# Optimization experiments

Hardware: AMD Instinct MI355X
Metric: run time of the kernel (lower is better)

## Reference

```python
import math
import jax
import jax.numpy as jnp
from jax import lax


D_MODEL = 1024
BATCH = 8
SEQ = 4096
DEPTH = 2

GRID_W = 64
CTX_LEN = 256
N_BRANCH = 3
MIX_W = 512
SHORT_CONV = 4
DN_H = 4
DN_DK = 128
DN_DV = MIX_W // DN_H
DN_W = DN_H * DN_DK
DN_CHUNK = 64
LRU_W = MIX_W
LRU_G = 8
LRU_BS = LRU_W // LRU_G
LRU_C = 8.0
DA_H = 4
DA_D = 64
DA_DV = MIX_W // DA_H
DA_QW = DA_H * 2 * DA_D
ATTN_BLOCK = 128
ROPE_BASE = 10000.0
ROPE_NF = DA_D // 4
D_FF = -(-8 * D_MODEL // (3 * 256)) * 256
SPLIT = (DN_W, DN_W, DN_H * DN_DV, DN_H * DN_DV, 2 * DN_H, 2 * DN_H, LRU_W, LRU_W, DA_QW, DA_QW, DA_H * DA_DV, N_BRANCH * D_MODEL)
IN_COLS = sum(SPLIT)


def rmsnorm(x, w, eps=1e-6):
    xf = x.astype(jnp.float32)
    y = xf * lax.rsqrt(jnp.mean(xf * xf, axis=-1, keepdims=True) + eps) * w.astype(jnp.float32)
    return y.astype(x.dtype)


def l2norm(x, eps=1e-6):
    xf = x.astype(jnp.float32)
    return xf * lax.rsqrt(jnp.sum(xf * xf, axis=-1, keepdims=True) + eps)


def modulate(h, shift, scale):
    return h * (1.0 + scale[:, None]) + shift[:, None]


def split_cols(p):
    out, start = [], 0
    for size in SPLIT:
        out.append(p[..., start:start + size])
        start += size
    return out


def flip_t(t):
    return jnp.flip(t, axis=1)


def ident_t(t):
    return t


def centred_dwconv(x, w):
    K = w.shape[0]
    left = (K - 1) // 2
    T = x.shape[1]
    xp = jnp.pad(x, ((0, 0), (left, K - 1 - left), (0, 0)))
    y = xp[:, 0:T] * w[0]
    for j in range(1, K):
        y = y + xp[:, j:j + T] * w[j]
    return y


def axial_angles(n_tokens):
    rows = n_tokens // GRID_W
    row = jnp.repeat(jnp.arange(rows, dtype=jnp.float32), GRID_W)
    col = jnp.tile(jnp.arange(GRID_W, dtype=jnp.float32), rows)
    inv = ROPE_BASE ** (-jnp.arange(ROPE_NF, dtype=jnp.float32) / ROPE_NF)
    return jnp.stack([row[:, None] * inv, col[:, None] * inv], axis=1)


def rope_2d(x, rope_cs):
    cos, sin = rope_cs
    B, T, H, Dh = x.shape
    xr = x.astype(jnp.float32).reshape(B, T, H, 2, 2, Dh // 4)
    x1, x2 = xr[..., 0, :], xr[..., 1, :]
    cos = cos[None, :, None]
    sin = sin[None, :, None]
    out = jnp.stack([x1 * cos - x2 * sin, x2 * cos + x1 * sin], axis=-2)
    return out.reshape(B, T, H, Dh).astype(x.dtype)


def gated_delta_chunked(q, k, v, g, beta, s0):
    B, T, H, DK = q.shape
    DV = v.shape[-1]
    C = DN_CHUNK
    N = T // C

    def to_chunks(t):
        t = t.astype(jnp.float32).reshape((B, N, C, H) + t.shape[3:])
        return jnp.moveaxis(t, (1, 3), (0, 2))

    q = to_chunks(q) * (DK ** -0.5)
    k = to_chunks(k)
    v = to_chunks(v)
    beta = to_chunks(beta)
    g = jnp.cumsum(to_chunks(g), axis=-1)
    incl = jnp.tril(jnp.ones((C, C), dtype=bool))
    strict = jnp.tril(jnp.ones((C, C), dtype=bool), -1)
    diff = g[..., :, None] - g[..., None, :]
    decay = jnp.where(incl, jnp.exp(jnp.where(incl, diff, 0.0)), 0.0)
    kb = k * beta[..., None]
    lower = jnp.where(strict, jnp.einsum('nbhid,nbhjd->nbhij', kb, k) * decay, 0.0)
    a_mat = lower + jnp.eye(C, dtype=jnp.float32)
    w = lax.linalg.triangular_solve(a_mat, kb * jnp.exp(g)[..., None], left_side=True, lower=True, unit_diagonal=True)
    u = lax.linalg.triangular_solve(a_mat, v * beta[..., None], left_side=True, lower=True, unit_diagonal=True)
    qk = jnp.where(incl, jnp.einsum('nbhid,nbhjd->nbhij', q, k) * decay, 0.0)
    q_in = q * jnp.exp(g)[..., None]
    k_out = k * jnp.exp(g[..., -1:] - g)[..., None]
    g_end = jnp.exp(g[..., -1])

    def step(s, inp):
        q_n, w_n, u_n, qk_n, ko_n, ge_n = inp
        v_new = u_n - jnp.einsum('bhck,bhkv->bhcv', w_n, s)
        o = jnp.einsum('bhck,bhkv->bhcv', q_n, s) + jnp.einsum('bhij,bhjv->bhiv', qk_n, v_new)
        s = s * ge_n[..., None, None] + jnp.einsum('bhck,bhcv->bhkv', ko_n, v_new)
        return s, o

    s_fin, o = lax.scan(step, s0.astype(jnp.float32), (q_in, w, u, qk, k_out, g_end))
    o = jnp.moveaxis(o, (0, 2), (1, 3)).reshape(B, T, H, DV)
    return o, s_fin


def deltanet_branch(pc, pl, conv_w, a_log, dt_bias, out_norm, need_ctx):
    def prep(q, k, v, a, b):
        B, T, _ = q.shape
        qkv = jax.nn.silu(centred_dwconv(jnp.concatenate([q, k, v], axis=-1), conv_w))
        q, k, v = jnp.split(qkv, [DN_W, 2 * DN_W], axis=-1)
        q = l2norm(q.reshape(B, T, DN_H, DN_DK))
        k = l2norm(k.reshape(B, T, DN_H, DN_DK))
        v = v.reshape(B, T, DN_H, DN_DV)
        g = -jnp.exp(a_log.astype(jnp.float32)) * jax.nn.softplus(a.reshape(B, T, 2, DN_H).astype(jnp.float32) + dt_bias.astype(jnp.float32))
        bt = jax.nn.sigmoid(b.reshape(B, T, 2, DN_H).astype(jnp.float32))
        return q, k, v, g, bt

    qc, kc, vc, gc, bc = prep(pc[0], pc[1], pc[2], pc[4], pc[5])
    ql, kl, vl, gl, bl = prep(pl[0], pl[1], pl[2], pl[4], pl[5])
    B = ql.shape[0]
    outs_c, outs_l = [], []
    for d in range(2):
        f = flip_t if d else ident_t
        s0 = jnp.zeros((B, DN_H, DN_DK, DN_DV), jnp.float32)
        oc, s_ctx = gated_delta_chunked(f(qc), f(kc), f(vc), f(gc[:, :, d]), f(bc[:, :, d]), s0)
        ol, _ = gated_delta_chunked(f(ql), f(kl), f(vl), f(gl[:, :, d]), f(bl[:, :, d]), s_ctx)
        outs_c.append(f(oc))
        outs_l.append(f(ol))

    def finish(o, z):
        B, T = z.shape[:2]
        o = rmsnorm(o, out_norm) * jax.nn.silu(z.reshape(B, T, DN_H, DN_DV).astype(jnp.float32))
        return o.reshape(B, T, DN_H * DN_DV).astype(z.dtype)

    y_l = finish(outs_l[0] + outs_l[1], pl[3])
    y_c = finish(outs_c[0] + outs_c[1], pc[3]) if need_ctx else None
    return y_c, y_l


def rglru_coeffs(xb, wa, ba, wi, bi, lam):
    B, T, W = xb.shape
    xg = xb.reshape(B, T, LRU_G, LRU_BS)
    r = jax.nn.sigmoid((jnp.einsum('btgi,gij->btgj', xg, wa).reshape(B, T, W) + ba).astype(jnp.float32))
    i = jax.nn.sigmoid((jnp.einsum('btgi,gij->btgj', xg, wi).reshape(B, T, W) + bi).astype(jnp.float32))
    log_a = -LRU_C * r * jax.nn.softplus(-lam.astype(jnp.float32))
    a = jnp.exp(log_a)
    b = jnp.sqrt(1.0 - jnp.exp(2.0 * log_a)) * (i * xb.astype(jnp.float32))
    return a, b


def linear_scan(a, b, h0):
    def combine(e1, e2):
        a1, b1 = e1
        a2, b2 = e2
        return a1 * a2, a2 * b1 + b2
    a_cum, b_cum = lax.associative_scan(combine, (a, b), axis=1)
    return b_cum + a_cum * h0[:, None, :]


def rglru_branch(pc, pl, conv_w, conv_b, wa, ba, wi, bi, lam, need_ctx):
    xc = centred_dwconv(pc[0], conv_w) + conv_b
    xl = centred_dwconv(pl[0], conv_w) + conv_b
    B = xl.shape[0]
    hs_c, hs_l = [], []
    for d in range(2):
        f = flip_t if d else ident_t
        a, b = rglru_coeffs(f(xc), wa[d], ba[d], wi[d], bi[d], lam[d])
        h_c = linear_scan(a, b, jnp.zeros((B, LRU_W), jnp.float32))
        a, b = rglru_coeffs(f(xl), wa[d], ba[d], wi[d], bi[d], lam[d])
        h_l = linear_scan(a, b, h_c[:, -1])
        hs_c.append(f(h_c))
        hs_l.append(f(h_l))

    def finish(h, y):
        return (h * jax.nn.gelu(y.astype(jnp.float32))).astype(y.dtype)

    y_l = finish(hs_l[0] + hs_l[1], pl[1])
    y_c = finish(hs_c[0] + hs_c[1], pc[1]) if need_ctx else None
    return y_c, y_l


def diff_attend(q1, q2, k1, k2, v, lam):
    scale = DA_D ** -0.5
    s1 = jnp.einsum('bqhd,bkhd->bhqk', q1.astype(jnp.float32), k1) * scale
    s2 = jnp.einsum('bqhd,bkhd->bhqk', q2.astype(jnp.float32), k2) * scale
    p = jax.nn.softmax(s1, axis=-1) - lam * jax.nn.softmax(s2, axis=-1)
    return jnp.einsum('bhqk,bkhv->bqhv', p, v)


def diffattn_branch(pc, pl, rope_cs, lam_vecs, sub_norm, lam_init, need_ctx):
    def heads(q, k, v):
        B, T, _ = q.shape
        q = q.reshape(B, T, DA_H, 2, DA_D)
        k = k.reshape(B, T, DA_H, 2, DA_D)
        return q[..., 0, :], q[..., 1, :], k[..., 0, :], k[..., 1, :], v.reshape(B, T, DA_H, DA_DV)

    q1c, q2c, k1c, k2c, vc = heads(pc[0], pc[1], pc[2])
    q1l, q2l, k1l, k2l, vl = heads(pl[0], pl[1], pl[2])
    q1l = rope_2d(q1l, rope_cs)
    q2l = rope_2d(q2l, rope_cs)
    k1l = rope_2d(k1l, rope_cs)
    k2l = rope_2d(k2l, rope_cs)
    lv = lam_vecs.astype(jnp.float32)
    lam = jnp.exp(jnp.sum(lv[0] * lv[1])) - jnp.exp(jnp.sum(lv[2] * lv[3])) + lam_init
    k1c32, k2c32, vc32 = k1c.astype(jnp.float32), k2c.astype(jnp.float32), vc.astype(jnp.float32)
    k1 = jnp.concatenate([k1c32, k1l.astype(jnp.float32)], axis=1)
    k2 = jnp.concatenate([k2c32, k2l.astype(jnp.float32)], axis=1)
    v = jnp.concatenate([vc32, vl.astype(jnp.float32)], axis=1)
    B, T = q1l.shape[:2]
    nb = T // ATTN_BLOCK

    def blocks(t):
        return jnp.moveaxis(t.reshape(B, nb, ATTN_BLOCK, DA_H, DA_D), 1, 0)

    o_l = lax.map(lambda qq: diff_attend(qq[0], qq[1], k1, k2, v, lam), (blocks(q1l), blocks(q2l)))
    o_l = jnp.moveaxis(o_l, 0, 1).reshape(B, T, DA_H, DA_DV)

    def finish(o, like):
        o = rmsnorm(o, sub_norm, 1e-5) * (1.0 - lam_init)
        return o.reshape(o.shape[0], o.shape[1], DA_H * DA_DV).astype(like.dtype)

    y_l = finish(o_l, pl[2])
    if need_ctx:
        y_c = finish(diff_attend(q1c, q2c, k1c32, k2c32, vc32, lam), pc[2])
    else:
        y_c = None
    return y_c, y_l


def merge_branches(ya, yb, yc, gate_logits, w_branch, w_out):
    B, T, _ = ya.shape
    up = jnp.einsum('btnm,nmd->btnd', jnp.stack([ya, yb, yc], axis=2), w_branch)
    gates = jax.nn.sigmoid(gate_logits.reshape(B, T, N_BRANCH, D_MODEL))
    return jnp.einsum('btnd,btnd->btd', gates, up) @ w_out


def mixer_sublayer(u_c, u_l, rope_cs, lam_init, need_ctx, w_in, dn_conv, dn_a_log, dn_dt_bias, dn_norm, lru_conv_w, lru_conv_b, lru_wa, lru_ba, lru_wi, lru_bi, lru_lambda, da_lambda, da_norm, w_branch, w_out):
    pc = split_cols(u_c @ w_in)
    pl = split_cols(u_l @ w_in)
    ya_c, ya_l = deltanet_branch(pc[0:6], pl[0:6], dn_conv, dn_a_log, dn_dt_bias, dn_norm, need_ctx)
    yb_c, yb_l = rglru_branch(pc[6:8], pl[6:8], lru_conv_w, lru_conv_b, lru_wa, lru_ba, lru_wi, lru_bi, lru_lambda, need_ctx)
    yc_c, yc_l = diffattn_branch(pc[8:11], pl[8:11], rope_cs, da_lambda, da_norm, lam_init, need_ctx)
    y_l = merge_branches(ya_l, yb_l, yc_l, pl[11], w_branch, w_out)
    y_c = merge_branches(ya_c, yb_c, yc_c, pc[11], w_branch, w_out) if need_ctx else None
    return y_c, y_l


def swiglu(h, wg, wu, wd):
    return (jax.nn.silu(h @ wg) * (h @ wu)) @ wd


def setup_inputs(seed: int = 0) -> dict:
    key = jax.random.key(seed)
    ks = jax.random.split(key, 28)
    L, D = DEPTH, D_MODEL
    f32 = jnp.float32

    def nrm(k, shape, scale):
        return jax.random.normal(k, shape, f32) * scale

    dt = jnp.exp(jax.random.uniform(ks[11], (L, 2, DN_H), f32, minval=math.log(1e-3), maxval=math.log(1e-1)))
    a_pow = jax.random.uniform(ks[19], (L, 2, LRU_W), f32, minval=0.9, maxval=0.999)
    a_base = a_pow ** (1.0 / LRU_C)
    return {
        'x': nrm(ks[0], (BATCH, SEQ, D), 1.0),
        'c': nrm(ks[1], (BATCH, D), 1.0),
        'ctx': nrm(ks[2], (BATCH, CTX_LEN, D), 1.0),
        'c_ctx': nrm(ks[3], (D,), 1.0),
        'w_mod': nrm(ks[4], (L, D, 6 * D), D ** -0.5),
        'b_mod': nrm(ks[5], (L, 6 * D), 0.02),
        'norm_mix': 1.0 + nrm(ks[6], (L, D), 0.02),
        'norm_ffn': 1.0 + nrm(ks[7], (L, D), 0.02),
        'w_in': nrm(ks[8], (L, D, IN_COLS), D ** -0.5),
        'dn_conv': nrm(ks[9], (L, SHORT_CONV, 3 * DN_W), SHORT_CONV ** -0.5),
        'dn_a_log': jnp.log(jax.random.uniform(ks[10], (L, 2, DN_H), f32, minval=1.0, maxval=16.0)),
        'dn_dt_bias': dt + jnp.log(-jnp.expm1(-dt)),
        'dn_norm': 1.0 + nrm(ks[12], (L, DN_DV), 0.02),
        'lru_conv_w': nrm(ks[13], (L, SHORT_CONV, LRU_W), SHORT_CONV ** -0.5),
        'lru_conv_b': nrm(ks[14], (L, LRU_W), 0.01),
        'lru_wa': nrm(ks[15], (L, 2, LRU_G, LRU_BS, LRU_BS), LRU_BS ** -0.5),
        'lru_ba': nrm(ks[16], (L, 2, LRU_W), 0.01),
        'lru_wi': nrm(ks[17], (L, 2, LRU_G, LRU_BS, LRU_BS), LRU_BS ** -0.5),
        'lru_bi': nrm(ks[18], (L, 2, LRU_W), 0.01),
        'lru_lambda': jnp.log(a_base) - jnp.log1p(-a_base),
        'da_lambda': nrm(ks[20], (L, 4, DA_D), 0.1),
        'da_norm': 1.0 + nrm(ks[21], (L, DA_DV), 0.02),
        'w_branch': nrm(ks[22], (L, N_BRANCH, MIX_W, D), MIX_W ** -0.5),
        'w_out': nrm(ks[23], (L, D, D), D ** -0.5),
        'w_ffn_gate': nrm(ks[24], (L, D, D_FF), D ** -0.5),
        'w_ffn_up': nrm(ks[25], (L, D, D_FF), D ** -0.5),
        'w_ffn_down': nrm(ks[26], (L, D_FF, D), D_FF ** -0.5),
        'norm_final': 1.0 + nrm(ks[27], (D,), 0.02),
    }


def reference(x, c, ctx, c_ctx, w_mod, b_mod, norm_mix, norm_ffn, w_in, dn_conv, dn_a_log, dn_dt_bias, dn_norm, lru_conv_w, lru_conv_b, lru_wa, lru_ba, lru_wi, lru_bi, lru_lambda, da_lambda, da_norm, w_branch, w_out, w_ffn_gate, w_ffn_up, w_ffn_down, norm_final):
    ang = axial_angles(x.shape[1])
    rope_cs = (jnp.cos(ang), jnp.sin(ang))
    s_lat = jax.nn.silu(c)
    s_ctx = jax.nn.silu(c_ctx)[None]
    h_lat, h_ctx = x, ctx
    for l in range(DEPTH):
        need_ctx = l < DEPTH - 1
        lam_init = 0.8 - 0.6 * math.exp(-0.3 * l)
        mod_l = jnp.split(s_lat @ w_mod[l] + b_mod[l], 6, axis=-1)
        mod_c = jnp.split(s_ctx @ w_mod[l] + b_mod[l], 6, axis=-1)
        u_l = modulate(rmsnorm(h_lat, norm_mix[l]), mod_l[0], mod_l[1])
        u_c = modulate(rmsnorm(h_ctx, norm_mix[l]), mod_c[0], mod_c[1])
        y_c, y_l = mixer_sublayer(u_c, u_l, rope_cs, lam_init, need_ctx, w_in[l], dn_conv[l], dn_a_log[l], dn_dt_bias[l], dn_norm[l], lru_conv_w[l], lru_conv_b[l], lru_wa[l], lru_ba[l], lru_wi[l], lru_bi[l], lru_lambda[l], da_lambda[l], da_norm[l], w_branch[l], w_out[l])
        h_lat = h_lat + mod_l[2][:, None] * y_l
        h_lat = h_lat + mod_l[5][:, None] * swiglu(modulate(rmsnorm(h_lat, norm_ffn[l]), mod_l[3], mod_l[4]), w_ffn_gate[l], w_ffn_up[l], w_ffn_down[l])
        if need_ctx:
            h_ctx = h_ctx + mod_c[2][:, None] * y_c
            h_ctx = h_ctx + mod_c[5][:, None] * swiglu(modulate(rmsnorm(h_ctx, norm_ffn[l]), mod_c[3], mod_c[4]), w_ffn_gate[l], w_ffn_up[l], w_ffn_down[l])
    return rmsnorm(h_lat, norm_final)
```

## Files before the change

kernel.hip:

```cpp
#include <hip/hip_runtime.h>
#include <hip/hip_cooperative_groups.h>
#include <cstdio>
#include <cstdint>
namespace cg = cooperative_groups;

#ifndef MEGA
#define MEGA 1
#endif

typedef unsigned short bf16_t;
typedef short bf16x8 __attribute__((ext_vector_type(8)));
typedef float f32x4 __attribute__((ext_vector_type(4)));
typedef unsigned u32x4 __attribute__((ext_vector_type(4)));
typedef unsigned u32x2 __attribute__((ext_vector_type(2)));
#define DEV __device__ __forceinline__

constexpr int D = 1024, NB = 8, SEQ = 4096, CTXL = 256, SB = 4352, MR = NB * SB, PW = 4096, DFF = 2816;
constexpr int C_DNQ = 0, C_DNK = 512, C_DNV = 1024, C_DNZ = 1536, C_LX = 2048, C_LG = 2560, C_DAQ = 3072, C_DAK = 3584;
constexpr int NIN = 4736;
constexpr int GLD = 80;

enum { I_X = 0, I_C, I_CTX, I_CCTX, I_WMOD, I_BMOD, I_NMIX, I_NFFN, I_WIN, I_DNCONV, I_DNALOG, I_DNDT, I_DNNORM, I_LCW, I_LCB,
       I_LWA, I_LBA, I_LWI, I_LBI, I_LLAM, I_DALAM, I_DANORM, I_WBR, I_WOUT, I_WFG, I_WFU, I_WFD, I_NFIN };

// ... 452 lines not shown
        for (int n = 0; n < 3; ++n) {
            f32x4 au[8][4]; zero_acc(au);
            const bf16_t* Y; int ldy;
            if (n == 0) { Y = wsb(p, O_TA) + (size_t)row0 * 512; ldy = 512; }
            else if (n == 1) { Y = P + (size_t)row0 * PW + C_LG; ldy = PW; }
            else { Y = P + (size_t)row0 * PW + C_DAQ; ldy = PW; }
            const int sc0 = sgcol(n, col0);
            gemm_core<8, 4>(Y, ldy, W + W_BR + ((size_t)n * 1024 + col0) * 512, 512, 512, au, sA);
            u32x4 sg[16];
            const bf16_t* ip = P + (size_t)(row0 + tid) * PW + sc0;
#pragma unroll
            for (int q = 0; q < 16; ++q) sg[q] = *(const u32x4*)(ip + q * 8);
#pragma unroll
            for (int mt = 0; mt < 8; ++mt)
#pragma unroll
                for (int nt = 0; nt < 4; ++nt) {
                    const unsigned g01 = sg[mt * 2 + (nt >> 1)][(nt & 1) * 2], g23 = sg[mt * 2 + (nt >> 1)][(nt & 1) * 2 + 1];
                    m[mt][nt][0] += lo16(g01) * au[mt][nt][0]; m[mt][nt][1] += hi16(g01) * au[mt][nt][1];
                    m[mt][nt][2] += lo16(g23) * au[mt][nt][2]; m[mt][nt][3] += hi16(g23) * au[mt][nt][3];
                }
        }
#pragma unroll
        for (int mt = 0; mt < 8; ++mt) {
            __builtin_amdgcn_sched_barrier(0);
            bf16_t* up = U + (size_t)(row0 + wr * 128 + mt * 16 + l15) * D + col0 + wc * 64 + quad * 4;
#pragma unroll
            for (int nt = 0; nt < 4; ++nt) { u32x2 o; o.x = pack2(m[mt][nt][0], m[mt][nt][1]); o.y = pack2(m[mt][nt][2], m[mt][nt][3]); *(u32x2*)(up + nt * 16) = o; }
        }
    }
}

DEV void phase_resid(const Params& p, int l, const bf16_t* A, int lda, const bf16_t* Wt, int K, int chunk, bool first, bool latent_only, unsigned char* smem) {
    bf16_t* sA = (bf16_t*)smem;
    const int tid = get_tid(), lane = tid & 63, wv = tid >> 6, wr = wv >> 1, wc = wv & 1, l15 = lane & 15, quad = lane >> 4;
    const int nrt = latent_only ? 128 : 136;
    for (TileIter ti(nrt, 8); ti.valid(); ti.next()) {
        int tm, tn; ti.get(tm, tn);
        const int row0 = rowtile0(tm, latent_only), col0 = tn * 128;
        f32x4 acc[8][4]; zero_acc(acc);
        gemm_core<8, 4>(A + (size_t)row0 * lda, lda, Wt + (size_t)col0 * K, K, K, acc, sA);
        const float* md = wsf(p, O_MOD) + ((size_t)l * 9 + modrow(row0)) * 6144 + chunk * D + col0 + wc * 64 + quad * 4;
        const float* hs0 = first ? xrow(p, row0) : hrow(p, row0);
        float* hd0 = hrow(p, row0);
        f32x4 mg[4];
#pragma unroll
        for (int nt = 0; nt < 4; ++nt) mg[nt] = *(const f32x4*)(md + nt * 16);
#pragma unroll
        for (int mt = 0; mt < 8; ++mt) {
            __builtin_amdgcn_sched_barrier(0);
            const size_t ro = (size_t)(wr * 128 + mt * 16 + l15) * D + col0 + wc * 64 + quad * 4;
#pragma unroll
            for (int nt = 0; nt < 4; ++nt) { const f32x4 h = *(const f32x4*)(hs0 + ro + nt * 16); *(f32x4*)(hd0 + ro + nt * 16) = h + mg[nt] * acc[mt][nt]; }
        }
    }
}
DEV void phase_gu(const Params& p, bool latent_only, unsigned char* smem) {
    bf16_t* sA = (bf16_t*)smem;
    const int tid = get_tid(), lane = tid & 63, wv = tid >> 6, wr = wv >> 1, wc = wv & 1, l15 = lane & 15, quad = lane >> 4;
    const bf16_t* U = wsb(p, O_U); const bf16_t* W = wsb(p, O_WT) + W_GU;
    bf16_t* P = wsb(p, O_P);
    const int nrt = latent_only ? 128 : 136;
    for (TileIter ti(nrt, 44); ti.valid(); ti.next()) {
        int tm, tn; ti.get(tm, tn);
        const int row0 = rowtile0(tm, latent_only);
        f32x4 acc[8][4]; zero_acc(acc);
        gemm_core<8, 4>(U + (size_t)row0 * D, D, W + (size_t)tn * 128 * D, D, D, acc, sA);
#pragma unroll
        for (int mt = 0; mt < 8; ++mt) {
            __builtin_amdgcn_sched_barrier(0);
            bf16_t* pp = P + (size_t)(row0 + wr * 128 + mt * 16 + l15) * PW + (tn * 4 + wc * 2) * 16 + quad * 4;
#pragma unroll
            for (int pr = 0; pr < 2; ++pr) {
                const f32x4 g = acc[mt][2 * pr], u = acc[mt][2 * pr + 1];
                u32x2 o; o.x = pack2(silu(g[0]) * u[0], silu(g[1]) * u[1]); o.y = pack2(silu(g[2]) * u[2], silu(g[3]) * u[3]);
                *(u32x2*)(pp + pr * 16) = o;
            }
        }
    }
}

DEV int chunk_of(int dir, int n) { return dir ? (n < 4 ? 3 - n : 71 - n) : n; }

typedef float f32x2 __attribute__((ext_vector_type(2)));
DEV void dn_solve(const float* __restrict__ Lt_s0, const bf16_t* __restrict__ colp, const float* __restrict__ mulp0, const float sg, bf16_t* __restrict__ outp) {
    int vz = 0; asm volatile("" : "+v"(vz));
    const float* __restrict__ Lt_s = Lt_s0 + vz; const float* __restrict__ mulp = mulp0 + vz;
    f32x2 X0, X1, X2, X3, X4, X5, X6, X7, X8, X9, X10, X11, X12, X13, X14, X15, X16, X17, X18, X19, X20, X21, X22, X23, X24, X25, X26, X27, X28, X29, X30, X31;
    f32x4 La0, La1, La2, La3, La4, La5, La6, La7, La8, La9, La10, La11, La12, La13, La14, La15, Lb0, Lb1, Lb2, Lb3, Lb4, Lb5, Lb6, Lb7, Lb8, Lb9, Lb10, Lb11, Lb12, Lb13, Lb14, Lb15;
    X0 = (f32x2){bf2f(colp[0]) * mulp[0], bf2f(colp[136]) * mulp[1]};
    X1 = (f32x2){bf2f(colp[272]) * mulp[2], bf2f(colp[408]) * mulp[3]};
    X2 = (f32x2){bf2f(colp[544]) * mulp[4], bf2f(colp[680]) * mulp[5]};
    X3 = (f32x2){bf2f(colp[816]) * mulp[6], bf2f(colp[952]) * mulp[7]};
    X4 = (f32x2){bf2f(colp[1088]) * mulp[8], bf2f(colp[1224]) * mulp[9]};
    X5 = (f32x2){bf2f(colp[1360]) * mulp[10], bf2f(colp[1496]) * mulp[11]};
    X6 = (f32x2){bf2f(colp[1632]) * mulp[12], bf2f(colp[1768]) * mulp[13]};
    X7 = (f32x2){bf2f(colp[1904]) * mulp[14], bf2f(colp[2040]) * mulp[15]};
    X8 = (f32x2){bf2f(colp[2176]) * mulp[16], bf2f(colp[2312]) * mulp[17]};
    X9 = (f32x2){bf2f(colp[2448]) * mulp[18], bf2f(colp[2584]) * mulp[19]};
    X10 = (f32x2){bf2f(colp[2720]) * mulp[20], bf2f(colp[2856]) * mulp[21]};
    X11 = (f32x2){bf2f(colp[2992]) * mulp[22], bf2f(colp[3128]) * mulp[23]};
    X12 = (f32x2){bf2f(colp[3264]) * mulp[24], bf2f(colp[3400]) * mulp[25]};
    X13 = (f32x2){bf2f(colp[3536]) * mulp[26], bf2f(colp[3672]) * mulp[27]};
    X14 = (f32x2){bf2f(colp[3808]) * mulp[28], bf2f(colp[3944]) * mulp[29]};
    X15 = (f32x2){bf2f(colp[4080]) * mulp[30], bf2f(colp[4216]) * mulp[31]};
    X16 = (f32x2){bf2f(colp[4352]) * mulp[32], bf2f(colp[4488]) * mulp[33]};
    X17 = (f32x2){bf2f(colp[4624]) * mulp[34], bf2f(colp[4760]) * mulp[35]};
    X18 = (f32x2){bf2f(colp[4896]) * mulp[36], bf2f(colp[5032]) * mulp[37]};
    X19 = (f32x2){bf2f(colp[5168]) * mulp[38], bf2f(colp[5304]) * mulp[39]};
    X20 = (f32x2){bf2f(colp[5440]) * mulp[40], bf2f(colp[5576]) * mulp[41]};
    X21 = (f32x2){bf2f(colp[5712]) * mulp[42], bf2f(colp[5848]) * mulp[43]};
    X22 = (f32x2){bf2f(colp[5984]) * mulp[44], bf2f(colp[6120]) * mulp[45]};
    X23 = (f32x2){bf2f(colp[6256]) * mulp[46], bf2f(colp[6392]) * mulp[47]};
    X24 = (f32x2){bf2f(colp[6528]) * mulp[48], bf2f(colp[6664]) * mulp[49]};
    X25 = (f32x2){bf2f(colp[6800]) * mulp[50], bf2f(colp[6936]) * mulp[51]};
    X26 = (f32x2){bf2f(colp[7072]) * mulp[52], bf2f(colp[7208]) * mulp[53]};
    X27 = (f32x2){bf2f(colp[7344]) * mulp[54], bf2f(colp[7480]) * mulp[55]};
    X28 = (f32x2){bf2f(colp[7616]) * mulp[56], bf2f(colp[7752]) * mulp[57]};
    X29 = (f32x2){bf2f(colp[7888]) * mulp[58], bf2f(colp[8024]) * mulp[59]};
    X30 = (f32x2){bf2f(colp[8160]) * mulp[60], bf2f(colp[8296]) * mulp[61]};
    X31 = (f32x2){bf2f(colp[8432]) * mulp[62], bf2f(colp[8568]) * mulp[63]};
    La0 = *(const f32x4*)(Lt_s + 0);
    La1 = *(const f32x4*)(Lt_s + 4);
    La2 = *(const f32x4*)(Lt_s + 8);
    La3 = *(const f32x4*)(Lt_s + 12);
    La4 = *(const f32x4*)(Lt_s + 16);
    La5 = *(const f32x4*)(Lt_s + 20);
    La6 = *(const f32x4*)(Lt_s + 24);
    La7 = *(const f32x4*)(Lt_s + 28);
    La8 = *(const f32x4*)(Lt_s + 32);
    La9 = *(const f32x4*)(Lt_s + 36);
    La10 = *(const f32x4*)(Lt_s + 40);
    La11 = *(const f32x4*)(Lt_s + 44);
    La12 = *(const f32x4*)(Lt_s + 48);
    La13 = *(const f32x4*)(Lt_s + 52);
    La14 = *(const f32x4*)(Lt_s + 56);
    La15 = *(const f32x4*)(Lt_s + 60);
    Lb0 = *(const f32x4*)(Lt_s + 68);
    Lb1 = *(const f32x4*)(Lt_s + 72);
    Lb2 = *(const f32x4*)(Lt_s + 76);
    Lb3 = *(const f32x4*)(Lt_s + 80);
    Lb4 = *(const f32x4*)(Lt_s + 84);
    Lb5 = *(const f32x4*)(Lt_s + 88);
    Lb6 = *(const f32x4*)(Lt_s + 92);
    Lb7 = *(const f32x4*)(Lt_s + 96);
    Lb8 = *(const f32x4*)(Lt_s + 100);
    Lb9 = *(const f32x4*)(Lt_s + 104);
    Lb10 = *(const f32x4*)(Lt_s + 108);
    Lb11 = *(const f32x4*)(Lt_s + 112);
    Lb12 = *(const f32x4*)(Lt_s + 116);
    Lb13 = *(const f32x4*)(Lt_s + 120);
    Lb14 = *(const f32x4*)(Lt_s + 124);
    Lb15 = *(const f32x4*)(Lt_s + 128);
    __builtin_amdgcn_sched_barrier(0);
    { const float xj = X0[0]; const f32x2 xj2 = (f32x2){xj, xj};
      X0 -= (f32x2){La0[0], La0[1]} * xj2;
      X1 -= (f32x2){La0[2], La0[3]} * xj2;
      X2 -= (f32x2){La1[0], La1[1]} * xj2;
      X3 -= (f32x2){La1[2], La1[3]} * xj2;
      X4 -= (f32x2){La2[0], La2[1]} * xj2;
      X5 -= (f32x2){La2[2], La2[3]} * xj2;
      X6 -= (f32x2){La3[0], La3[1]} * xj2;
      X7 -= (f32x2){La3[2], La3[3]} * xj2;
      X8 -= (f32x2){La4[0], La4[1]} * xj2;
      X9 -= (f32x2){La4[2], La4[3]} * xj2;
      X10 -= (f32x2){La5[0], La5[1]} * xj2;
      X11 -= (f32x2){La5[2], La5[3]} * xj2;
      X12 -= (f32x2){La6[0], La6[1]} * xj2;
      X13 -= (f32x2){La6[2], La6[3]} * xj2;
      X14 -= (f32x2){La7[0], La7[1]} * xj2;
      X15 -= (f32x2){La7[2], La7[3]} * xj2;
      X16 -= (f32x2){La8[0], La8[1]} * xj2;
      X17 -= (f32x2){La8[2], La8[3]} * xj2;
      X18 -= (f32x2){La9[0], La9[1]} * xj2;
      X19 -= (f32x2){La9[2], La9[3]} * xj2;
      X20 -= (f32x2){La10[0], La10[1]} * xj2;
      X21 -= (f32x2){La10[2], La10[3]} * xj2;
      X22 -= (f32x2){La11[0], La11[1]} * xj2;
      X23 -= (f32x2){La11[2], La11[3]} * xj2;
      X24 -= (f32x2){La12[0], La12[1]} * xj2;
      X25 -= (f32x2){La12[2], La12[3]} * xj2;
      X26 -= (f32x2){La13[0], La13[1]} * xj2;
      X27 -= (f32x2){La13[2], La13[3]} * xj2;
      X28 -= (f32x2){La14[0], La14[1]} * xj2;
      X29 -= (f32x2){La14[2], La14[3]} * xj2;
      X30 -= (f32x2){La15[0], La15[1]} * xj2;
      X31 -= (f32x2){La15[2], La15[3]} * xj2;
    }
    __builtin_amdgcn_sched_barrier(0);
    La0 = *(const f32x4*)(Lt_s + 136);
    La1 = *(const f32x4*)(Lt_s + 140);
    La2 = *(const f32x4*)(Lt_s + 144);
    La3 = *(const f32x4*)(Lt_s + 148);
    La4 = *(const f32x4*)(Lt_s + 152);
    La5 = *(const f32x4*)(Lt_s + 156);
    La6 = *(const f32x4*)(Lt_s + 160);
    La7 = *(const f32x4*)(Lt_s + 164);
    La8 = *(const f32x4*)(Lt_s + 168);
    La9 = *(const f32x4*)(Lt_s + 172);
    La10 = *(const f32x4*)(Lt_s + 176);
    La11 = *(const f32x4*)(Lt_s + 180);
    La12 = *(const f32x4*)(Lt_s + 184);
    La13 = *(const f32x4*)(Lt_s + 188);
    La14 = *(const f32x4*)(Lt_s + 192);
    La15 = *(const f32x4*)(Lt_s + 196);
    __builtin_amdgcn_sched_barrier(0);
    { const float xj = X0[1]; const f32x2 xj2 = (f32x2){xj, xj};
      X1 -= (f32x2){Lb0[2], Lb0[3]} * xj2;
      X2 -= (f32x2){Lb1[0], Lb1[1]} * xj2;
      X3 -= (f32x2){Lb1[2], Lb1[3]} * xj2;
      X4 -= (f32x2){Lb2[0], Lb2[1]} * xj2;
      X5 -= (f32x2){Lb2[2], Lb2[3]} * xj2;
      X6 -= (f32x2){Lb3[0], Lb3[1]} * xj2;
      X7 -= (f32x2){Lb3[2], Lb3[3]} * xj2;
      X8 -= (f32x2){Lb4[0], Lb4[1]} * xj2;
      X9 -= (f32x2){Lb4[2], Lb4[3]} * xj2;
      X10 -= (f32x2){Lb5[0], Lb5[1]} * xj2;
      X11 -= (f32x2){Lb5[2], Lb5[3]} * xj2;
      X12 -= (f32x2){Lb6[0], Lb6[1]} * xj2;
      X13 -= (f32x2){Lb6[2], Lb6[3]} * xj2;
      X14 -= (f32x2){Lb7[0], Lb7[1]} * xj2;
      X15 -= (f32x2){Lb7[2], Lb7[3]} * xj2;
      X16 -= (f32x2){Lb8[0], Lb8[1]} * xj2;
      X17 -= (f32x2){Lb8[2], Lb8[3]} * xj2;
      X18 -= (f32x2){Lb9[0], Lb9[1]} * xj2;
      X19 -= (f32x2){Lb9[2], Lb9[3]} * xj2;
      X20 -= (f32x2){Lb10[0], Lb10[1]} * xj2;
      X21 -= (f32x2){Lb10[2], Lb10[3]} * xj2;
      X22 -= (f32x2){Lb11[0], Lb11[1]} * xj2;
      X23 -= (f32x2){Lb11[2], Lb11[3]} * xj2;
      X24 -= (f32x2){Lb12[0], Lb12[1]} * xj2;
      X25 -= (f32x2){Lb12[2], Lb12[3]} * xj2;
      X26 -= (f32x2){Lb13[0], Lb13[1]} * xj2;
      X27 -= (f32x2){Lb13[2], Lb13[3]} * xj2;
      X28 -= (f32x2){Lb14[0], Lb14[1]} * xj2;
      X29 -= (f32x2){Lb14[2], Lb14[3]} * xj2;
      X30 -= (f32x2){Lb15[0], Lb15[1]} * xj2;
      X31 -= (f32x2){Lb15[2], Lb15[3]} * xj2;
    }
    __builtin_amdgcn_sched_barrier(0);
    Lb1 = *(const f32x4*)(Lt_s + 208);
    Lb2 = *(const f32x4*)(Lt_s + 212);
    Lb3 = *(const f32x4*)(Lt_s + 216);
    Lb4 = *(const f32x4*)(Lt_s + 220);
    Lb5 = *(const f32x4*)(Lt_s + 224);
    Lb6 = *(const f32x4*)(Lt_s + 228);
    Lb7 = *(const f32x4*)(Lt_s + 232);
    Lb8 = *(const f32x4*)(Lt_s + 236);
    Lb9 = *(const f32x4*)(Lt_s + 240);
    Lb10 = *(const f32x4*)(Lt_s + 244);
    Lb11 = *(const f32x4*)(Lt_s + 248);
    Lb12 = *(const f32x4*)(Lt_s + 252);
    Lb13 = *(const f32x4*)(Lt_s + 256);
    Lb14 = *(const f32x4*)(Lt_s + 260);
    Lb15 = *(const f32x4*)(Lt_s + 264);
    __builtin_amdgcn_sched_barrier(0);
    { const float xj = X1[0]; const f32x2 xj2 = (f32x2){xj, xj};
      X1 -= (f32x2){La0[2], La0[3]} * xj2;
      X2 -= (f32x2){La1[0], La1[1]} * xj2;
      X3 -= (f32x2){La1[2], La1[3]} * xj2;
      X4 -= (f32x2){La2[0], La2[1]} * xj2;
      X5 -= (f32x2){La2[2], La2[3]} * xj2;
      X6 -= (f32x2){La3[0], La3[1]} * xj2;
      X7 -= (f32x2){La3[2], La3[3]} * xj2;
      X8 -= (f32x2){La4[0], La4[1]} * xj2;
      X9 -= (f32x2){La4[2], La4[3]} * xj2;
      X10 -= (f32x2){La5[0], La5[1]} * xj2;
      X11 -= (f32x2){La5[2], La5[3]} * xj2;
      X12 -= (f32x2){La6[0], La6[1]} * xj2;
      X13 -= (f32x2){La6[2], La6[3]} * xj2;
      X14 -= (f32x2){La7[0], La7[1]} * xj2;
      X15 -= (f32x2){La7[2], La7[3]} * xj2;
      X16 -= (f32x2){La8[0], La8[1]} * xj2;
      X17 -= (f32x2){La8[2], La8[3]} * xj2;
      X18 -= (f32x2){La9[0], La9[1]} * xj2;
      X19 -= (f32x2){La9[2], La9[3]} * xj2;
      X20 -= (f32x2){La10[0], La10[1]} * xj2;
      X21 -= (f32x2){La10[2], La10[3]} * xj2;
      X22 -= (f32x2){La11[0], La11[1]} * xj2;
      X23 -= (f32x2){La11[2], La11[3]} * xj2;
      X24 -= (f32x2){La12[0], La12[1]} * xj2;
      X25 -= (f32x2){La12[2], La12[3]} * xj2;
      X26 -= (f32x2){La13[0], La13[1]} * xj2;
      X27 -= (f32x2){La13[2], La13[3]} * xj2;
      X28 -= (f32x2){La14[0], La14[1]} * xj2;
      X29 -= (f32x2){La14[2], La14[3]} * xj2;
      X30 -= (f32x2){La15[0], La15[1]} * xj2;
      X31 -= (f32x2){La15[2], La15[3]} * xj2;
    }
    __builtin_amdgcn_sched_barrier(0);
    La1 = *(const f32x4*)(Lt_s + 276);
    La2 = *(const f32x4*)(Lt_s + 280);
    La3 = *(const f32x4*)(Lt_s + 284);
    La4 = *(const f32x4*)(Lt_s + 288);
    La5 = *(const f32x4*)(Lt_s + 292);
    La6 = *(const f32x4*)(Lt_s + 296);
    La7 = *(const f32x4*)(Lt_s + 300);
    La8 = *(const f32x4*)(Lt_s + 304);
    La9 = *(const f32x4*)(Lt_s + 308);
    La10 = *(const f32x4*)(Lt_s + 312);
    La11 = *(const f32x4*)(Lt_s + 316);
    La12 = *(const f32x4*)(Lt_s + 320);
    La13 = *(const f32x4*)(Lt_s + 324);
    La14 = *(const f32x4*)(Lt_s + 328);
    La15 = *(const f32x4*)(Lt_s + 332);
    __builtin_amdgcn_sched_barrier(0);
    { const float xj = X1[1]; const f32x2 xj2 = (f32x2){xj, xj};
      X2 -= (f32x2){Lb1[0], Lb1[1]} * xj2;
      X3 -= (f32x2){Lb1[2], Lb1[3]} * xj2;
      X4 -= (f32x2){Lb2[0], Lb2[1]} * xj2;
      X5 -= (f32x2){Lb2[2], Lb2[3]} * xj2;
      X6 -= (f32x2){Lb3[0], Lb3[1]} * xj2;
      X7 -= (f32x2){Lb3[2], Lb3[3]} * xj2;
      X8 -= (f32x2){Lb4[0], Lb4[1]} * xj2;
      X9 -= (f32x2){Lb4[2], Lb4[3]} * xj2;
      X10 -= (f32x2){Lb5[0], Lb5[1]} * xj2;
      X11 -= (f32x2){Lb5[2], Lb5[3]} * xj2;
      X12 -= (f32x2){Lb6[0], Lb6[1]} * xj2;
      X13 -= (f32x2){Lb6[2], Lb6[3]} * xj2;
      X14 -= (f32x2){Lb7[0], Lb7[1]} * xj2;
      X15 -= (f32x2){Lb7[2], Lb7[3]} * xj2;
      X16 -= (f32x2){Lb8[0], Lb8[1]} * xj2;
      X17 -= (f32x2){Lb8[2], Lb8[3]} * xj2;
      X18 -= (f32x2){Lb9[0], Lb9[1]} * xj2;
      X19 -= (f32x2){Lb9[2], Lb9[3]} * xj2;
      X20 -= (f32x2){Lb10[0], Lb10[1]} * xj2;
      X21 -= (f32x2){Lb10[2], Lb10[3]} * xj2;
      X22 -= (f32x2){Lb11[0], Lb11[1]} * xj2;
      X23 -= (f32x2){Lb11[2], Lb11[3]} * xj2;
      X24 -= (f32x2){Lb12[0], Lb12[1]} * xj2;
      X25 -= (f32x2){Lb12[2], Lb12[3]} * xj2;
      X26 -= (f32x2){Lb13[0], Lb13[1]} * xj2;
      X27 -= (f32x2){Lb13[2], Lb13[3]} * xj2;
      X28 -= (f32x2){Lb14[0], Lb14[1]} * xj2;
      X29 -= (f32x2){Lb14[2], Lb14[3]} * xj2;
      X30 -= (f32x2){Lb15[0], Lb15[1]} * xj2;
      X31 -= (f32x2){Lb15[2], Lb15[3]} * xj2;
    }
    __builtin_amdgcn_sched_barrier(0);
    Lb1 = *(const f32x4*)(Lt_s + 344);
    Lb2 = *(const f32x4*)(Lt_s + 348);
    Lb3 = *(const f32x4*)(Lt_s + 352);
    Lb4 = *(const f32x4*)(Lt_s + 356);
    Lb5 = *(const f32x4*)(Lt_s + 360);
    Lb6 = *(const f32x4*)(Lt_s + 364);
    Lb7 = *(const f32x4*)(Lt_s + 368);
    Lb8 = *(const f32x4*)(Lt_s + 372);
    Lb9 = *(const f32x4*)(Lt_s + 376);
    Lb10 = *(const f32x4*)(Lt_s + 380);
    Lb11 = *(const f32x4*)(Lt_s + 384);
    Lb12 = *(const f32x4*)(Lt_s + 388);
    Lb13 = *(const f32x4*)(Lt_s + 392);
    Lb14 = *(const f32x4*)(Lt_s + 396);
    Lb15 = *(const f32x4*)(Lt_s + 400);
    __builtin_amdgcn_sched_barrier(0);
    { const float xj = X2[0]; const f32x2 xj2 = (f32x2){xj, xj};
      X2 -= (f32x2){La1[0], La1[1]} * xj2;
      X3 -= (f32x2){La1[2], La1[3]} * xj2;
      X4 -= (f32x2){La2[0], La2[1]} * xj2;
      X5 -= (f32x2){La2[2], La2[3]} * xj2;
      X6 -= (f32x2){La3[0], La3[1]} * xj2;
      X7 -= (f32x2){La3[2], La3[3]} * xj2;
      X8 -= (f32x2){La4[0], La4[1]} * xj2;
      X9 -= (f32x2){La4[2], La4[3]} * xj2;
      X10 -= (f32x2){La5[0], La5[1]} * xj2;
      X11 -= (f32x2){La5[2], La5[3]} * xj2;
      X12 -= (f32x2){La6[0], La6[1]} * xj2;
      X13 -= (f32x2){La6[2], La6[3]} * xj2;
      X14 -= (f32x2){La7[0], La7[1]} * xj2;
      X15 -= (f32x2){La7[2], La7[3]} * xj2;
      X16 -= (f32x2){La8[0], La8[1]} * xj2;
      X17 -= (f32x2){La8[2], La8[3]} * xj2;
      X18 -= (f32x2){La9[0], La9[1]} * xj2;
      X19 -= (f32x2){La9[2], La9[3]} * xj2;
      X20 -= (f32x2){La10[0], La10[1]} * xj2;
      X21 -= (f32x2){La10[2], La10[3]} * xj2;
      X22 -= (f32x2){La11[0], La11[1]} * xj2;
      X23 -= (f32x2){La11[2], La11[3]} * xj2;
      X24 -= (f32x2){La12[0], La12[1]} * xj2;
      X25 -= (f32x2){La12[2], La12[3]} * xj2;
      X26 -= (f32x2){La13[0], La13[1]} * xj2;
      X27 -= (f32x2){La13[2], La13[3]} * xj2;
      X28 -= (f32x2){La14[0], La14[1]} * xj2;
      X29 -= (f32x2){La14[2], La14[3]} * xj2;
      X30 -= (f32x2){La15[0], La15[1]} * xj2;
      X31 -= (f32x2){La15[2], La15[3]} * xj2;
    }
    __builtin_amdgcn_sched_barrier(0);
    La1 = *(const f32x4*)(Lt_s + 412);
    La2 = *(const f32x4*)(Lt_s + 416);
    La3 = *(const f32x4*)(Lt_s + 420);
    La4 = *(const f32x4*)(Lt_s + 424);
    La5 = *(const f32x4*)(Lt_s + 428);
    La6 = *(const f32x4*)(Lt_s + 432);
    La7 = *(const f32x4*)(Lt_s + 436);
    La8 = *(const f32x4*)(Lt_s + 440);
    La9 = *(const f32x4*)(Lt_s + 444);
    La10 = *(const f32x4*)(Lt_s + 448);
    La11 = *(const f32x4*)(Lt_s + 452);
    La12 = *(const f32x4*)(Lt_s + 456);
    La13 = *(const f32x4*)(Lt_s + 460);
    La14 = *(const f32x4*)(Lt_s + 464);
    La15 = *(const f32x4*)(Lt_s + 468);
    __builtin_amdgcn_sched_barrier(0);
    { const float xj = X2[1]; const f32x2 xj2 = (f32x2){xj, xj};
      X3 -= (f32x2){Lb1[2], Lb1[3]} * xj2;
      X4 -= (f32x2){Lb2[0], Lb2[1]} * xj2;
      X5 -= (f32x2){Lb2[2], Lb2[3]} * xj2;
      X6 -= (f32x2){Lb3[0], Lb3[1]} * xj2;
      X7 -= (f32x2){Lb3[2], Lb3[3]} * xj2;
      X8 -= (f32x2){Lb4[0], Lb4[1]} * xj2;
      X9 -= (f32x2){Lb4[2], Lb4[3]} * xj2;
      X10 -= (f32x2){Lb5[0], Lb5[1]} * xj2;
      X11 -= (f32x2){Lb5[2], Lb5[3]} * xj2;
      X12 -= (f32x2){Lb6[0], Lb6[1]} * xj2;
      X13 -= (f32x2){Lb6[2], Lb6[3]} * xj2;
      X14 -= (f32x2){Lb7[0], Lb7[1]} * xj2;
      X15 -= (f32x2){Lb7[2], Lb7[3]} * xj2;
      X16 -= (f32x2){Lb8[0], Lb8[1]} * xj2;
      X17 -= (f32x2){Lb8[2], Lb8[3]} * xj2;
      X18 -= (f32x2){Lb9[0], Lb9[1]} * xj2;
      X19 -= (f32x2){Lb9[2], Lb9[3]} * xj2;
      X20 -= (f32x2){Lb10[0], Lb10[1]} * xj2;
      X21 -= (f32x2){Lb10[2], Lb10[3]} * xj2;
      X22 -= (f32x2){Lb11[0], Lb11[1]} * xj2;
      X23 -= (f32x2){Lb11[2], Lb11[3]} * xj2;
      X24 -= (f32x2){Lb12[0], Lb12[1]} * xj2;
      X25 -= (f32x2){Lb12[2], Lb12[3]} * xj2;
      X26 -= (f32x2){Lb13[0], Lb13[1]} * xj2;
      X27 -= (f32x2){Lb13[2], Lb13[3]} * xj2;
      X28 -= (f32x2){Lb14[0], Lb14[1]} * xj2;
      X29 -= (f32x2){Lb14[2], Lb14[3]} * xj2;
      X30 -= (f32x2){Lb15[0], Lb15[1]} * xj2;
      X31 -= (f32x2){Lb15[2], Lb15[3]} * xj2;
    }
    __builtin_amdgcn_sched_barrier(0);
    Lb2 = *(const f32x4*)(Lt_s + 484);
    Lb3 = *(const f32x4*)(Lt_s + 488);
    Lb4 = *(const f32x4*)(Lt_s + 492);
    Lb5 = *(const f32x4*)(Lt_s + 496);
    Lb6 = *(const f32x4*)(Lt_s + 500);
    Lb7 = *(const f32x4*)(Lt_s + 504);
    Lb8 = *(const f32x4*)(Lt_s + 508);
    Lb9 = *(const f32x4*)(Lt_s + 512);
    Lb10 = *(const f32x4*)(Lt_s + 516);
    Lb11 = *(const f32x4*)(Lt_s + 520);
    Lb12 = *(const f32x4*)(Lt_s + 524);
    Lb13 = *(const f32x4*)(Lt_s + 528);
    Lb14 = *(const f32x4*)(Lt_s + 532);
    Lb15 = *(const f32x4*)(Lt_s + 536);
    __builtin_amdgcn_sched_barrier(0);
    { const float xj = X3[0]; const f32x2 xj2 = (f32x2){xj, xj};
      X3 -= (f32x2){La1[2], La1[3]} * xj2;
      X4 -= (f32x2){La2[0], La2[1]} * xj2;
      X5 -= (f32x2){La2[2], La2[3]} * xj2;
      X6 -= (f32x2){La3[0], La3[1]} * xj2;
      X7 -= (f32x2){La3[2], La3[3]} * xj2;
      X8 -= (f32x2){La4[0], La4[1]} * xj2;
      X9 -= (f32x2){La4[2], La4[3]} * xj2;
      X10 -= (f32x2){La5[0], La5[1]} * xj2;
      X11 -= (f32x2){La5[2], La5[3]} * xj2;
      X12 -= (f32x2){La6[0], La6[1]} * xj2;
      X13 -= (f32x2){La6[2], La6[3]} * xj2;
      X14 -= (f32x2){La7[0], La7[1]} * xj2;
      X15 -= (f32x2){La7[2], La7[3]} * xj2;
      X16 -= (f32x2){La8[0], La8[1]} * xj2;
      X17 -= (f32x2){La8[2], La8[3]} * xj2;
      X18 -= (f32x2){La9[0], La9[1]} * xj2;
      X19 -= (f32x2){La9[2], La9[3]} * xj2;
      X20 -= (f32x2){La10[0], La10[1]} * xj2;
      X21 -= (f32x2){La10[2], La10[3]} * xj2;
      X22 -= (f32x2){La11[0], La11[1]} * xj2;
      X23 -= (f32x2){La11[2], La11[3]} * xj2;
      X24 -= (f32x2){La12[0], La12[1]} * xj2;
      X25 -= (f32x2){La12[2], La12[3]} * xj2;
      X26 -= (f32x2){La13[0], La13[1]} * xj2;
      X27 -= (f32x2){La13[2], La13[3]} * xj2;
      X28 -= (f32x2){La14[0], La14[1]} * xj2;
      X29 -= (f32x2){La14[2], La14[3]} * xj2;
      X30 -= (f32x2){La15[0], La15[1]} * xj2;
      X31 -= (f32x2){La15[2], La15[3]} * xj2;
    }
    __builtin_amdgcn_sched_barrier(0);
    La2 = *(const f32x4*)(Lt_s + 552);
    La3 = *(const f32x4*)(Lt_s + 556);
    La4 = *(const f32x4*)(Lt_s + 560);
    La5 = *(const f32x4*)(Lt_s + 564);
    La6 = *(const f32x4*)(Lt_s + 568);
    La7 = *(const f32x4*)(Lt_s + 572);
    La8 = *(const f32x4*)(Lt_s + 576);
    La9 = *(const f32x4*)(Lt_s + 580);
    La10 = *(const f32x4*)(Lt_s + 584);
    La11 = *(const f32x4*)(Lt_s + 588);
    La12 = *(const f32x4*)(Lt_s + 592);
    La13 = *(const f32x4*)(Lt_s + 596);
    La14 = *(const f32x4*)(Lt_s + 600);
    La15 = *(const f32x4*)(Lt_s + 604);
    __builtin_amdgcn_sched_barrier(0);
    { const float xj = X3[1]; const f32x2 xj2 = (f32x2){xj, xj};
      X4 -= (f32x2){Lb2[0], Lb2[1]} * xj2;
      X5 -= (f32x2){Lb2[2], Lb2[3]} * xj2;
      X6 -= (f32x2){Lb3[0], Lb3[1]} * xj2;
      X7 -= (f32x2){Lb3[2], Lb3[3]} * xj2;
      X8 -= (f32x2){Lb4[0], Lb4[1]} * xj2;
      X9 -= (f32x2){Lb4[2], Lb4[3]} * xj2;
      X10 -= (f32x2){Lb5[0], Lb5[1]} * xj2;
      X11 -= (f32x2){Lb5[2], Lb5[3]} * xj2;
      X12 -= (f32x2){Lb6[0], Lb6[1]} * xj2;
      X13 -= (f32x2){Lb6[2], Lb6[3]} * xj2;
      X14 -= (f32x2){Lb7[0], Lb7[1]} * xj2;
      X15 -= (f32x2){Lb7[2], Lb7[3]} * xj2;
      X16 -= (f32x2){Lb8[0], Lb8[1]} * xj2;
      X17 -= (f32x2){Lb8[2], Lb8[3]} * xj2;
      X18 -= (f32x2){Lb9[0], Lb9[1]} * xj2;
      X19 -= (f32x2){Lb9[2], Lb9[3]} * xj2;
      X20 -= (f32x2){Lb10[0], Lb10[1]} * xj2;
      X21 -= (f32x2){Lb10[2], Lb10[3]} * xj2;
      X22 -= (f32x2){Lb11[0], Lb11[1]} * xj2;
      X23 -= (f32x2){Lb11[2], Lb11[3]} * xj2;
      X24 -= (f32x2){Lb12[0], Lb12[1]} * xj2;
      X25 -= (f32x2){Lb12[2], Lb12[3]} * xj2;
      X26 -= (f32x2){Lb13[0], Lb13[1]} * xj2;
      X27 -= (f32x2){Lb13[2], Lb13[3]} * xj2;
      X28 -= (f32x2){Lb14[0], Lb14[1]} * xj2;
      X29 -= (f32x2){Lb14[2], Lb14[3]} * xj2;
      X30 -= (f32x2){Lb15[0], Lb15[1]} * xj2;
      X31 -= (f32x2){Lb15[2], Lb15[3]} * xj2;
    }
    __builtin_amdgcn_sched_barrier(0);
    Lb2 = *(const f32x4*)(Lt_s + 620);
    Lb3 = *(const f32x4*)(Lt_s + 624);
    Lb4 = *(const f32x4*)(Lt_s + 628);
    Lb5 = *(const f32x4*)(Lt_s + 632);
    Lb6 = *(const f32x4*)(Lt_s + 636);
    Lb7 = *(const f32x4*)(Lt_s + 640);
    Lb8 = *(const f32x4*)(Lt_s + 644);
    Lb9 = *(const f32x4*)(Lt_s + 648);
    Lb10 = *(const f32x4*)(Lt_s + 652);
    Lb11 = *(const f32x4*)(Lt_s + 656);
    Lb12 = *(const f32x4*)(Lt_s + 660);
    Lb13 = *(const f32x4*)(Lt_s + 664);
    Lb14 = *(const f32x4*)(Lt_s + 668);
    Lb15 = *(const f32x4*)(Lt_s + 672);
    __builtin_amdgcn_sched_barrier(0);
    { const float xj = X4[0]; const f32x2 xj2 = (f32x2){xj, xj};
      X4 -= (f32x2){La2[0], La2[1]} * xj2;
      X5 -= (f32x2){La2[2], La2[3]} * xj2;
      X6 -= (f32x2){La3[0], La3[1]} * xj2;
      X7 -= (f32x2){La3[2], La3[3]} * xj2;
      X8 -= (f32x2){La4[0], La4[1]} * xj2;
      X9 -= (f32x2){La4[2], La4[3]} * xj2;
      X10 -= (f32x2){La5[0], La5[1]} * xj2;
      X11 -= (f32x2){La5[2], La5[3]} * xj2;
      X12 -= (f32x2){La6[0], La6[1]} * xj2;
      X13 -= (f32x2){La6[2], La6[3]} * xj2;
      X14 -= (f32x2){La7[0], La7[1]} * xj2;
      X15 -= (f32x2){La7[2], La7[3]} * xj2;
      X16 -= (f32x2){La8[0], La8[1]} * xj2;
      X17 -= (f32x2){La8[2], La8[3]} * xj2;
      X18 -= (f32x2){La9[0], La9[1]} * xj2;
      X19 -= (f32x2){La9[2], La9[3]} * xj2;
      X20 -= (f32x2){La10[0], La10[1]} * xj2;
      X21 -= (f32x2){La10[2], La10[3]} * xj2;
      X22 -= (f32x2){La11[0], La11[1]} * xj2;
      X23 -= (f32x2){La11[2], La11[3]} * xj2;
      X24 -= (f32x2){La12[0], La12[1]} * xj2;
      X25 -= (f32x2){La12[2], La12[3]} * xj2;
      X26 -= (f32x2){La13[0], La13[1]} * xj2;
      X27 -= (f32x2){La13[2], La13[3]} * xj2;
      X28 -= (f32x2){La14[0], La14[1]} * xj2;
      X29 -= (f32x2){La14[2], La14[3]} * xj2;
      X30 -= (f32x2){La15[0], La15[1]} * xj2;
      X31 -= (f32x2){La15[2], La15[3]} * xj2;
    }
    __builtin_amdgcn_sched_barrier(0);
    La2 = *(const f32x4*)(Lt_s + 688);
    La3 = *(const f32x4*)(Lt_s + 692);
    La4 = *(const f32x4*)(Lt_s + 696);
    La5 = *(const f32x4*)(Lt_s + 700);
    La6 = *(const f32x4*)(Lt_s + 704);
    La7 = *(const f32x4*)(Lt_s + 708);
    La8 = *(const f32x4*)(Lt_s + 712);
    La9 = *(const f32x4*)(Lt_s + 716);
    La10 = *(const f32x4*)(Lt_s + 720);
    La11 = *(const f32x4*)(Lt_s + 724);
    La12 = *(const f32x4*)(Lt_s + 728);
    La13 = *(const f32x4*)(Lt_s + 732);
    La14 = *(const f32x4*)(Lt_s + 736);
    La15 = *(const f32x4*)(Lt_s + 740);
    __builtin_amdgcn_sched_barrier(0);
    { const float xj = X4[1]; const f32x2 xj2 = (f32x2){xj, xj};
      X5 -= (f32x2){Lb2[2], Lb2[3]} * xj2;
      X6 -= (f32x2){Lb3[0], Lb3[1]} * xj2;
      X7 -= (f32x2){Lb3[2], Lb3[3]} * xj2;
      X8 -= (f32x2){Lb4[0], Lb4[1]} * xj2;
      X9 -= (f32x2){Lb4[2], Lb4[3]} * xj2;
      X10 -= (f32x2){Lb5[0], Lb5[1]} * xj2;
      X11 -= (f32x2){Lb5[2], Lb5[3]} * xj2;
      X12 -= (f32x2){Lb6[0], Lb6[1]} * xj2;
      X13 -= (f32x2){Lb6[2], Lb6[3]} * xj2;
      X14 -= (f32x2){Lb7[0], Lb7[1]} * xj2;
      X15 -= (f32x2){Lb7[2], Lb7[3]} * xj2;
      X16 -= (f32x2){Lb8[0], Lb8[1]} * xj2;
      X17 -= (f32x2){Lb8[2], Lb8[3]} * xj2;
      X18 -= (f32x2){Lb9[0], Lb9[1]} * xj2;
      X19 -= (f32x2){Lb9[2], Lb9[3]} * xj2;
      X20 -= (f32x2){Lb10[0], Lb10[1]} * xj2;
      X21 -= (f32x2){Lb10[2], Lb10[3]} * xj2;
      X22 -= (f32x2){Lb11[0], Lb11[1]} * xj2;
      X23 -= (f32x2){Lb11[2], Lb11[3]} * xj2;
      X24 -= (f32x2){Lb12[0], Lb12[1]} * xj2;
      X25 -= (f32x2){Lb12[2], Lb12[3]} * xj2;
      X26 -= (f32x2){Lb13[0], Lb13[1]} * xj2;
      X27 -= (f32x2){Lb13[2], Lb13[3]} * xj2;
      X28 -= (f32x2){Lb14[0], Lb14[1]} * xj2;
      X29 -= (f32x2){Lb14[2], Lb14[3]} * xj2;
      X30 -= (f32x2){Lb15[0], Lb15[1]} * xj2;
      X31 -= (f32x2){Lb15[2], Lb15[3]} * xj2;
    }
    __builtin_amdgcn_sched_barrier(0);
    Lb3 = *(const f32x4*)(Lt_s + 760);
    Lb4 = *(const f32x4*)(Lt_s + 764);
    Lb5 = *(const f32x4*)(Lt_s + 768);
    Lb6 = *(const f32x4*)(Lt_s + 772);
    Lb7 = *(const f32x4*)(Lt_s + 776);
    Lb8 = *(const f32x4*)(Lt_s + 780);
    Lb9 = *(const f32x4*)(Lt_s + 784);
    Lb10 = *(const f32x4*)(Lt_s + 788);
    Lb11 = *(const f32x4*)(Lt_s + 792);
    Lb12 = *(const f32x4*)(Lt_s + 796);
    Lb13 = *(const f32x4*)(Lt_s + 800);
    Lb14 = *(const f32x4*)(Lt_s + 804);
    Lb15 = *(const f32x4*)(Lt_s + 808);
    __builtin_amdgcn_sched_barrier(0);
    { const float xj = X5[0]; const f32x2 xj2 = (f32x2){xj, xj};
      X5 -= (f32x2){La2[2], La2[3]} * xj2;
      X6 -= (f32x2){La3[0], La3[1]} * xj2;
      X7 -= (f32x2){La3[2], La3[3]} * xj2;
      X8 -= (f32x2){La4[0], La4[1]} * xj2;
      X9 -= (f32x2){La4[2], La4[3]} * xj2;
      X10 -= (f32x2){La5[0], La5[1]} * xj2;
      X11 -= (f32x2){La5[2], La5[3]} * xj2;
      X12 -= (f32x2){La6[0], La6[1]} * xj2;
      X13 -= (f32x2){La6[2], La6[3]} * xj2;
      X14 -= (f32x2){La7[0], La7[1]} * xj2;
      X15 -= (f32x2){La7[2], La7[3]} * xj2;
      X16 -= (f32x2){La8[0], La8[1]} * xj2;
      X17 -= (f32x2){La8[2], La8[3]} * xj2;
      X18 -= (f32x2){La9[0], La9[1]} * xj2;
      X19 -= (f32x2){La9[2], La9[3]} * xj2;
      X20 -= (f32x2){La10[0], La10[1]} * xj2;
      X21 -= (f32x2){La10[2], La10[3]} * xj2;
      X22 -= (f32x2){La11[0], La11[1]} * xj2;
      X23 -= (f32x2){La11[2], La11[3]} * xj2;
      X24 -= (f32x2){La12[0], La12[1]} * xj2;
      X25 -= (f32x2){La12[2], La12[3]} * xj2;
      X26 -= (f32x2){La13[0], La13[1]} * xj2;
      X27 -= (f32x2){La13[2], La13[3]} * xj2;
      X28 -= (f32x2){La14[0], La14[1]} * xj2;
      X29 -= (f32x2){La14[2], La14[3]} * xj2;
      X30 -= (f32x2){La15[0], La15[1]} * xj2;
      X31 -= (f32x2){La15[2], La15[3]} * xj2;
    }
    __builtin_amdgcn_sched_barrier(0);
    La3 = *(const f32x4*)(Lt_s + 828);
    La4 = *(const f32x4*)(Lt_s + 832);
    La5 = *(const f32x4*)(Lt_s + 836);
    La6 = *(const f32x4*)(Lt_s + 840);
    La7 = *(const f32x4*)(Lt_s + 844);
    La8 = *(const f32x4*)(Lt_s + 848);
    La9 = *(const f32x4*)(Lt_s + 852);
    La10 = *(const f32x4*)(Lt_s + 856);
    La11 = *(const f32x4*)(Lt_s + 860);
    La12 = *(const f32x4*)(Lt_s + 864);
    La13 = *(const f32x4*)(Lt_s + 868);
    La14 = *(const f32x4*)(Lt_s + 872);
    La15 = *(const f32x4*)(Lt_s + 876);
    __builtin_amdgcn_sched_barrier(0);
    { const float xj = X5[1]; const f32x2 xj2 = (f32x2){xj, xj};
      X6 -= (f32x2){Lb3[0], Lb3[1]} * xj2;
      X7 -= (f32x2){Lb3[2], Lb3[3]} * xj2;
      X8 -= (f32x2){Lb4[0], Lb4[1]} * xj2;
      X9 -= (f32x2){Lb4[2], Lb4[3]} * xj2;
      X10 -= (f32x2){Lb5[0], Lb5[1]} * xj2;
      X11 -= (f32x2){Lb5[2], Lb5[3]} * xj2;
      X12 -= (f32x2){Lb6[0], Lb6[1]} * xj2;
      X13 -= (f32x2){Lb6[2], Lb6[3]} * xj2;
      X14 -= (f32x2){Lb7[0], Lb7[1]} * xj2;
      X15 -= (f32x2){Lb7[2], Lb7[3]} * xj2;
      X16 -= (f32x2){Lb8[0], Lb8[1]} * xj2;
      X17 -= (f32x2){Lb8[2], Lb8[3]} * xj2;
      X18 -= (f32x2){Lb9[0], Lb9[1]} * xj2;
      X19 -= (f32x2){Lb9[2], Lb9[3]} * xj2;
      X20 -= (f32x2){Lb10[0], Lb10[1]} * xj2;
      X21 -= (f32x2){Lb10[2], Lb10[3]} * xj2;
      X22 -= (f32x2){Lb11[0], Lb11[1]} * xj2;
      X23 -= (f32x2){Lb11[2], Lb11[3]} * xj2;
      X24 -= (f32x2){Lb12[0], Lb12[1]} * xj2;
      X25 -= (f32x2){Lb12[2], Lb12[3]} * xj2;
      X26 -= (f32x2){Lb13[0], Lb13[1]} * xj2;
      X27 -= (f32x2){Lb13[2], Lb13[3]} * xj2;
      X28 -= (f32x2){Lb14[0], Lb14[1]} * xj2;
      X29 -= (f32x2){Lb14[2], Lb14[3]} * xj2;
      X30 -= (f32x2){Lb15[0], Lb15[1]} * xj2;
      X31 -= (f32x2){Lb15[2], Lb15[3]} * xj2;
    }
    __builtin_amdgcn_sched_barrier(0);
    Lb3 = *(const f32x4*)(Lt_s + 896);
    Lb4 = *(const f32x4*)(Lt_s + 900);
    Lb5 = *(const f32x4*)(Lt_s + 904);
    Lb6 = *(const f32x4*)(Lt_s + 908);
    Lb7 = *(const f32x4*)(Lt_s + 912);
    Lb8 = *(const f32x4*)(Lt_s + 916);
    Lb9 = *(const f32x4*)(Lt_s + 920);
    Lb10 = *(const f32x4*)(Lt_s + 924);
    Lb11 = *(const f32x4*)(Lt_s + 928);
    Lb12 = *(const f32x4*)(Lt_s + 932);
    Lb13 = *(const f32x4*)(Lt_s + 936);
    Lb14 = *(const f32x4*)(Lt_s + 940);
    Lb15 = *(const f32x4*)(Lt_s + 944);
    __builtin_amdgcn_sched_barrier(0);
    { const float xj = X6[0]; const f32x2 xj2 = (f32x2){xj, xj};
      X6 -= (f32x2){La3[0], La3[1]} * xj2;
      X7 -= (f32x2){La3[2], La3[3]} * xj2;
      X8 -= (f32x2){La4[0], La4[1]} * xj2;
      X9 -= (f32x2){La4[2], La4[3]} * xj2;
      X10 -= (f32x2){La5[0], La5[1]} * xj2;
      X11 -= (f32x2){La5[2], La5[3]} * xj2;
      X12 -= (f32x2){La6[0], La6[1]} * xj2;
      X13 -= (f32x2){La6[2], La6[3]} * xj2;
      X14 -= (f32x2){La7[0], La7[1]} * xj2;
      X15 -= (f32x2){La7[2], La7[3]} * xj2;
      X16 -= (f32x2){La8[0], La8[1]} * xj2;
      X17 -= (f32x2){La8[2], La8[3]} * xj2;
      X18 -= (f32x2){La9[0], La9[1]} * xj2;
      X19 -= (f32x2){La9[2], La9[3]} * xj2;
      X20 -= (f32x2){La10[0], La10[1]} * xj2;
      X21 -= (f32x2){La10[2], La10[3]} * xj2;
      X22 -= (f32x2){La11[0], La11[1]} * xj2;
      X23 -= (f32x2){La11[2], La11[3]} * xj2;
      X24 -= (f32x2){La12[0], La12[1]} * xj2;
      X25 -= (f32x2){La12[2], La12[3]} * xj2;
      X26 -= (f32x2){La13[0], La13[1]} * xj2;
      X27 -= (f32x2){La13[2], La13[3]} * xj2;
      X28 -= (f32x2){La14[0], La14[1]} * xj2;
      X29 -= (f32x2){La14[2], La14[3]} * xj2;
      X30 -= (f32x2){La15[0], La15[1]} * xj2;
      X31 -= (f32x2){La15[2], La15[3]} * xj2;
    }
    __builtin_amdgcn_sched_barrier(0);
    La3 = *(const f32x4*)(Lt_s + 964);
    La4 = *(const f32x4*)(Lt_s + 968);
    La5 = *(const f32x4*)(Lt_s + 972);
    La6 = *(const f32x4*)(Lt_s + 976);
    La7 = *(const f32x4*)(Lt_s + 980);
    La8 = *(const f32x4*)(Lt_s + 984);
    La9 = *(const f32x4*)(Lt_s + 988);
    La10 = *(const f32x4*)(Lt_s + 992);
    La11 = *(const f32x4*)(Lt_s + 996);
    La12 = *(const f32x4*)(Lt_s + 1000);
    La13 = *(const f32x4*)(Lt_s + 1004);
    La14 = *(const f32x4*)(Lt_s + 1008);
    La15 = *(const f32x4*)(Lt_s + 1012);
    __builtin_amdgcn_sched_barrier(0);
    { const float xj = X6[1]; const f32x2 xj2 = (f32x2){xj, xj};
      X7 -= (f32x2){Lb3[2], Lb3[3]} * xj2;
      X8 -= (f32x2){Lb4[0], Lb4[1]} * xj2;
      X9 -= (f32x2){Lb4[2], Lb4[3]} * xj2;
      X10 -= (f32x2){Lb5[0], Lb5[1]} * xj2;
      X11 -= (f32x2){Lb5[2], Lb5[3]} * xj2;
      X12 -= (f32x2){Lb6[0], Lb6[1]} * xj2;
      X13 -= (f32x2){Lb6[2], Lb6[3]} * xj2;
      X14 -= (f32x2){Lb7[0], Lb7[1]} * xj2;
      X15 -= (f32x2){Lb7[2], Lb7[3]} * xj2;
      X16 -= (f32x2){Lb8[0], Lb8[1]} * xj2;
      X17 -= (f32x2){Lb8[2], Lb8[3]} * xj2;
      X18 -= (f32x2){Lb9[0], Lb9[1]} * xj2;
      X19 -= (f32x2){Lb9[2], Lb9[3]} * xj2;
      X20 -= (f32x2){Lb10[0], Lb10[1]} * xj2;
      X21 -= (f32x2){Lb10[2], Lb10[3]} * xj2;
      X22 -= (f32x2){Lb11[0], Lb11[1]} * xj2;
      X23 -= (f32x2){Lb11[2], Lb11[3]} * xj2;
      X24 -= (f32x2){Lb12[0], Lb12[1]} * xj2;
      X25 -= (f32x2){Lb12[2], Lb12[3]} * xj2;
      X26 -= (f32x2){Lb13[0], Lb13[1]} * xj2;
      X27 -= (f32x2){Lb13[2], Lb13[3]} * xj2;
      X28 -= (f32x2){Lb14[0], Lb14[1]} * xj2;
      X29 -= (f32x2){Lb14[2], Lb14[3]} * xj2;
      X30 -= (f32x2){Lb15[0], Lb15[1]} * xj2;
      X31 -= (f32x2){Lb15[2], Lb15[3]} * xj2;
    }
    __builtin_amdgcn_sched_barrier(0);
    Lb4 = *(const f32x4*)(Lt_s + 1036);
    Lb5 = *(const f32x4*)(Lt_s + 1040);
    Lb6 = *(const f32x4*)(Lt_s + 1044);
    Lb7 = *(const f32x4*)(Lt_s + 1048);
    Lb8 = *(const f32x4*)(Lt_s + 1052);
    Lb9 = *(const f32x4*)(Lt_s + 1056);
    Lb10 = *(const f32x4*)(Lt_s + 1060);
    Lb11 = *(const f32x4*)(Lt_s + 1064);
    Lb12 = *(const f32x4*)(Lt_s + 1068);
    Lb13 = *(const f32x4*)(Lt_s + 1072);
    Lb14 = *(const f32x4*)(Lt_s + 1076);
    Lb15 = *(const f32x4*)(Lt_s + 1080);
    __builtin_amdgcn_sched_barrier(0);
    { const float xj = X7[0]; const f32x2 xj2 = (f32x2){xj, xj};
      X7 -= (f32x2){La3[2], La3[3]} * xj2;
      X8 -= (f32x2){La4[0], La4[1]} * xj2;
      X9 -= (f32x2){La4[2], La4[3]} * xj2;
      X10 -= (f32x2){La5[0], La5[1]} * xj2;
      X11 -= (f32x2){La5[2], La5[3]} * xj2;
      X12 -= (f32x2){La6[0], La6[1]} * xj2;
      X13 -= (f32x2){La6[2], La6[3]} * xj2;
      X14 -= (f32x2){La7[0], La7[1]} * xj2;
      X15 -= (f32x2){La7[2], La7[3]} * xj2;
      X16 -= (f32x2){La8[0], La8[1]} * xj2;
      X17 -= (f32x2){La8[2], La8[3]} * xj2;
      X18 -= (f32x2){La9[0], La9[1]} * xj2;
      X19 -= (f32x2){La9[2], La9[3]} * xj2;
      X20 -= (f32x2){La10[0], La10[1]} * xj2;
      X21 -= (f32x2){La10[2], La10[3]} * xj2;
      X22 -= (f32x2){La11[0], La11[1]} * xj2;
      X23 -= (f32x2){La11[2], La11[3]} * xj2;
      X24 -= (f32x2){La12[0], La12[1]} * xj2;
      X25 -= (f32x2){La12[2], La12[3]} * xj2;
      X26 -= (f32x2){La13[0], La13[1]} * xj2;
      X27 -= (f32x2){La13[2], La13[3]} * xj2;
      X28 -= (f32x2){La14[0], La14[1]} * xj2;
      X29 -= (f32x2){La14[2], La14[3]} * xj2;
      X30 -= (f32x2){La15[0], La15[1]} * xj2;
      X31 -= (f32x2){La15[2], La15[3]} * xj2;
    }
    __builtin_amdgcn_sched_barrier(0);
    La4 = *(const f32x4*)(Lt_s + 1104);
    La5 = *(const f32x4*)(Lt_s + 1108);
    La6 = *(const f32x4*)(Lt_s + 1112);
    La7 = *(const f32x4*)(Lt_s + 1116);
    La8 = *(const f32x4*)(Lt_s + 1120);
    La9 = *(const f32x4*)(Lt_s + 1124);
    La10 = *(const f32x4*)(Lt_s + 1128);
    La11 = *(const f32x4*)(Lt_s + 1132);
    La12 = *(const f32x4*)(Lt_s + 1136);
    La13 = *(const f32x4*)(Lt_s + 1140);
    La14 = *(const f32x4*)(Lt_s + 1144);
    La15 = *(const f32x4*)(Lt_s + 1148);
    __builtin_amdgcn_sched_barrier(0);
    { const float xj = X7[1]; const f32x2 xj2 = (f32x2){xj, xj};
      X8 -= (f32x2){Lb4[0], Lb4[1]} * xj2;
      X9 -= (f32x2){Lb4[2], Lb4[3]} * xj2;
      X10 -= (f32x2){Lb5[0], Lb5[1]} * xj2;
      X11 -= (f32x2){Lb5[2], Lb5[3]} * xj2;
      X12 -= (f32x2){Lb6[0], Lb6[1]} * xj2;
      X13 -= (f32x2){Lb6[2], Lb6[3]} * xj2;
      X14 -= (f32x2){Lb7[0], Lb7[1]} * xj2;
      X15 -= (f32x2){Lb7[2], Lb7[3]} * xj2;
      X16 -= (f32x2){Lb8[0], Lb8[1]} * xj2;
      X17 -= (f32x2){Lb8[2], Lb8[3]} * xj2;
      X18 -= (f32x2){Lb9[0], Lb9[1]} * xj2;
      X19 -= (f32x2){Lb9[2], Lb9[3]} * xj2;
      X20 -= (f32x2){Lb10[0], Lb10[1]} * xj2;
      X21 -= (f32x2){Lb10[2], Lb10[3]} * xj2;
      X22 -= (f32x2){Lb11[0], Lb11[1]} * xj2;
      X23 -= (f32x2){Lb11[2], Lb11[3]} * xj2;
      X24 -= (f32x2){Lb12[0], Lb12[1]} * xj2;
      X25 -= (f32x2){Lb12[2], Lb12[3]} * xj2;
      X26 -= (f32x2){Lb13[0], Lb13[1]} * xj2;
      X27 -= (f32x2){Lb13[2], Lb13[3]} * xj2;
      X28 -= (f32x2){Lb14[0], Lb14[1]} * xj2;
      X29 -= (f32x2){Lb14[2], Lb14[3]} * xj2;
      X30 -= (f32x2){Lb15[0], Lb15[1]} * xj2;
      X31 -= (f32x2){Lb15[2], Lb15[3]} * xj2;
    }
    __builtin_amdgcn_sched_barrier(0);
    Lb4 = *(const f32x4*)(Lt_s + 1172);
    Lb5 = *(const f32x4*)(Lt_s + 1176);
    Lb6 = *(const f32x4*)(Lt_s + 1180);
    Lb7 = *(const f32x4*)(Lt_s + 1184);
    Lb8 = *(const f32x4*)(Lt_s + 1188);
    Lb9 = *(const f32x4*)(Lt_s + 1192);
    Lb10 = *(const f32x4*)(Lt_s + 1196);
    Lb11 = *(const f32x4*)(Lt_s + 1200);
    Lb12 = *(const f32x4*)(Lt_s + 1204);
    Lb13 = *(const f32x4*)(Lt_s + 1208);
    Lb14 = *(const f32x4*)(Lt_s + 1212);
    Lb15 = *(const f32x4*)(Lt_s + 1216);
    __builtin_amdgcn_sched_barrier(0);
    { const float xj = X8[0]; const f32x2 xj2 = (f32x2){xj, xj};
      X8 -= (f32x2){La4[0], La4[1]} * xj2;
      X9 -= (f32x2){La4[2], La4[3]} * xj2;
      X10 -= (f32x2){La5[0], La5[1]} * xj2;
      X11 -= (f32x2){La5[2], La5[3]} * xj2;
      X12 -= (f32x2){La6[0], La6[1]} * xj2;
      X13 -= (f32x2){La6[2], La6[3]} * xj2;
      X14 -= (f32x2){La7[0], La7[1]} * xj2;
      X15 -= (f32x2){La7[2], La7[3]} * xj2;
      X16 -= (f32x2){La8[0], La8[1]} * xj2;
      X17 -= (f32x2){La8[2], La8[3]} * xj2;
      X18 -= (f32x2){La9[0], La9[1]} * xj2;
      X19 -= (f32x2){La9[2], La9[3]} * xj2;
      X20 -= (f32x2){La10[0], La10[1]} * xj2;
      X21 -= (f32x2){La10[2], La10[3]} * xj2;
      X22 -= (f32x2){La11[0], La11[1]} * xj2;
      X23 -= (f32x2){La11[2], La11[3]} * xj2;
      X24 -= (f32x2){La12[0], La12[1]} * xj2;
      X25 -= (f32x2){La12[2], La12[3]} * xj2;
      X26 -= (f32x2){La13[0], La13[1]} * xj2;
      X27 -= (f32x2){La13[2], La13[3]} * xj2;
      X28 -= (f32x2){La14[0], La14[1]} * xj2;
      X29 -= (f32x2){La14[2], La14[3]} * xj2;
      X30 -= (f32x2){La15[0], La15[1]} * xj2;
      X31 -= (f32x2){La15[2], La15[3]} * xj2;
    }
    __builtin_amdgcn_sched_barrier(0);
    La4 = *(const f32x4*)(Lt_s + 1240);
    La5 = *(const f32x4*)(Lt_s + 1244);
    La6 = *(const f32x4*)(Lt_s + 1248);
    La7 = *(const f32x4*)(Lt_s + 1252);
    La8 = *(const f32x4*)(Lt_s + 1256);
    La9 = *(const f32x4*)(Lt_s + 1260);
    La10 = *(const f32x4*)(Lt_s + 1264);
    La11 = *(const f32x4*)(Lt_s + 1268);
    La12 = *(const f32x4*)(Lt_s + 1272);
    La13 = *(const f32x4*)(Lt_s + 1276);
    La14 = *(const f32x4*)(Lt_s + 1280);
    La15 = *(const f32x4*)(Lt_s + 1284);
    __builtin_amdgcn_sched_barrier(0);
    { const float xj = X8[1]; const f32x2 xj2 = (f32x2){xj, xj};
      X9 -= (f32x2){Lb4[2], Lb4[3]} * xj2;
      X10 -= (f32x2){Lb5[0], Lb5[1]} * xj2;
      X11 -= (f32x2){Lb5[2], Lb5[3]} * xj2;
      X12 -= (f32x2){Lb6[0], Lb6[1]} * xj2;
      X13 -= (f32x2){Lb6[2], Lb6[3]} * xj2;
      X14 -= (f32x2){Lb7[0], Lb7[1]} * xj2;
      X15 -= (f32x2){Lb7[2], Lb7[3]} * xj2;
      X16 -= (f32x2){Lb8[0], Lb8[1]} * xj2;
      X17 -= (f32x2){Lb8[2], Lb8[3]} * xj2;
      X18 -= (f32x2){Lb9[0], Lb9[1]} * xj2;
      X19 -= (f32x2){Lb9[2], Lb9[3]} * xj2;
      X20 -= (f32x2){Lb10[0], Lb10[1]} * xj2;
      X21 -= (f32x2){Lb10[2], Lb10[3]} * xj2;
      X22 -= (f32x2){Lb11[0], Lb11[1]} * xj2;
      X23 -= (f32x2){Lb11[2], Lb11[3]} * xj2;
      X24 -= (f32x2){Lb12[0], Lb12[1]} * xj2;
      X25 -= (f32x2){Lb12[2], Lb12[3]} * xj2;
      X26 -= (f32x2){Lb13[0], Lb13[1]} * xj2;
      X27 -= (f32x2){Lb13[2], Lb13[3]} * xj2;
      X28 -= (f32x2){Lb14[0], Lb14[1]} * xj2;
      X29 -= (f32x2){Lb14[2], Lb14[3]} * xj2;
      X30 -= (f32x2){Lb15[0], Lb15[1]} * xj2;
      X31 -= (f32x2){Lb15[2], Lb15[3]} * xj2;
    }
    __builtin_amdgcn_sched_barrier(0);
    Lb5 = *(const f32x4*)(Lt_s + 1312);
    Lb6 = *(const f32x4*)(Lt_s + 1316);
    Lb7 = *(const f32x4*)(Lt_s + 1320);
    Lb8 = *(const f32x4*)(Lt_s + 1324);
    Lb9 = *(const f32x4*)(Lt_s + 1328);
    Lb10 = *(const f32x4*)(Lt_s + 1332);
    Lb11 = *(const f32x4*)(Lt_s + 1336);
    Lb12 = *(const f32x4*)(Lt_s + 1340);
    Lb13 = *(const f32x4*)(Lt_s + 1344);
    Lb14 = *(const f32x4*)(Lt_s + 1348);
    Lb15 = *(const f32x4*)(Lt_s + 1352);
    __builtin_amdgcn_sched_barrier(0);
    { const float xj = X9[0]; const f32x2 xj2 = (f32x2){xj, xj};
      X9 -= (f32x2){La4[2], La4[3]} * xj2;
      X10 -= (f32x2){La5[0], La5[1]} * xj2;
      X11 -= (f32x2){La5[2], La5[3]} * xj2;
      X12 -= (f32x2){La6[0], La6[1]} * xj2;
      X13 -= (f32x2){La6[2], La6[3]} * xj2;
      X14 -= (f32x2){La7[0], La7[1]} * xj2;
      X15 -= (f32x2){La7[2], La7[3]} * xj2;
      X16 -= (f32x2){La8[0], La8[1]} * xj2;
      X17 -= (f32x2){La8[2], La8[3]} * xj2;
      X18 -= (f32x2){La9[0], La9[1]} * xj2;
      X19 -= (f32x2){La9[2], La9[3]} * xj2;
      X20 -= (f32x2){La10[0], La10[1]} * xj2;
      X21 -= (f32x2){La10[2], La10[3]} * xj2;
      X22 -= (f32x2){La11[0], La11[1]} * xj2;
      X23 -= (f32x2){La11[2], La11[3]} * xj2;
      X24 -= (f32x2){La12[0], La12[1]} * xj2;
      X25 -= (f32x2){La12[2], La12[3]} * xj2;
      X26 -= (f32x2){La13[0], La13[1]} * xj2;
      X27 -= (f32x2){La13[2], La13[3]} * xj2;
      X28 -= (f32x2){La14[0], La14[1]} * xj2;
      X29 -= (f32x2){La14[2], La14[3]} * xj2;
      X30 -= (f32x2){La15[0], La15[1]} * xj2;
      X31 -= (f32x2){La15[2], La15[3]} * xj2;
    }
    __builtin_amdgcn_sched_barrier(0);
    La5 = *(const f32x4*)(Lt_s + 1380);
    La6 = *(const f32x4*)(Lt_s + 1384);
    La7 = *(const f32x4*)(Lt_s + 1388);
    La8 = *(const f32x4*)(Lt_s + 1392);
    La9 = *(const f32x4*)(Lt_s + 1396);
    La10 = *(const f32x4*)(Lt_s + 1400);
    La11 = *(const f32x4*)(Lt_s + 1404);
    La12 = *(const f32x4*)(Lt_s + 1408);
    La13 = *(const f32x4*)(Lt_s + 1412);
    La14 = *(const f32x4*)(Lt_s + 1416);
    La15 = *(const f32x4*)(Lt_s + 1420);
    __builtin_amdgcn_sched_barrier(0);
    { const float xj = X9[1]; const f32x2 xj2 = (f32x2){xj, xj};
      X10 -= (f32x2){Lb5[0], Lb5[1]} * xj2;
      X11 -= (f32x2){Lb5[2], Lb5[3]} * xj2;
      X12 -= (f32x2){Lb6[0], Lb6[1]} * xj2;
      X13 -= (f32x2){Lb6[2], Lb6[3]} * xj2;
      X14 -= (f32x2){Lb7[0], Lb7[1]} * xj2;
      X15 -= (f32x2){Lb7[2], Lb7[3]} * xj2;
      X16 -= (f32x2){Lb8[0], Lb8[1]} * xj2;
      X17 -= (f32x2){Lb8[2], Lb8[3]} * xj2;
      X18 -= (f32x2){Lb9[0], Lb9[1]} * xj2;
      X19 -= (f32x2){Lb9[2], Lb9[3]} * xj2;
      X20 -= (f32x2){Lb10[0], Lb10[1]} * xj2;
      X21 -= (f32x2){Lb10[2], Lb10[3]} * xj2;
      X22 -= (f32x2){Lb11[0], Lb11[1]} * xj2;
      X23 -= (f32x2){Lb11[2], Lb11[3]} * xj2;
      X24 -= (f32x2){Lb12[0], Lb12[1]} * xj2;
      X25 -= (f32x2){Lb12[2], Lb12[3]} * xj2;
      X26 -= (f32x2){Lb13[0], Lb13[1]} * xj2;
      X27 -= (f32x2){Lb13[2], Lb13[3]} * xj2;
      X28 -= (f32x2){Lb14[0], Lb14[1]} * xj2;
      X29 -= (f32x2){Lb14[2], Lb14[3]} * xj2;
      X30 -= (f32x2){Lb15[0], Lb15[1]} * xj2;
      X31 -= (f32x2){Lb15[2], Lb15[3]} * xj2;
    }
    __builtin_amdgcn_sched_barrier(0);
    Lb5 = *(const f32x4*)(Lt_s + 1448);
    Lb6 = *(const f32x4*)(Lt_s + 1452);
    Lb7 = *(const f32x4*)(Lt_s + 1456);
    Lb8 = *(const f32x4*)(Lt_s + 1460);
    Lb9 = *(const f32x4*)(Lt_s + 1464);
    Lb10 = *(const f32x4*)(Lt_s + 1468);
    Lb11 = *(const f32x4*)(Lt_s + 1472);
    Lb12 = *(const f32x4*)(Lt_s + 1476);
    Lb13 = *(const f32x4*)(Lt_s + 1480);
    Lb14 = *(const f32x4*)(Lt_s + 1484);
    Lb15 = *(const f32x4*)(Lt_s + 1488);
    __builtin_amdgcn_sched_barrier(0);
    { const float xj = X10[0]; const f32x2 xj2 = (f32x2){xj, xj};
      X10 -= (f32x2){La5[0], La5[1]} * xj2;
      X11 -= (f32x2){La5[2], La5[3]} * xj2;
      X12 -= (f32x2){La6[0], La6[1]} * xj2;
      X13 -= (f32x2){La6[2], La6[3]} * xj2;
      X14 -= (f32x2){La7[0], La7[1]} * xj2;
      X15 -= (f32x2){La7[2], La7[3]} * xj2;
      X16 -= (f32x2){La8[0], La8[1]} * xj2;
      X17 -= (f32x2){La8[2], La8[3]} * xj2;
      X18 -= (f32x2){La9[0], La9[1]} * xj2;
      X19 -= (f32x2){La9[2], La9[3]} * xj2;
      X20 -= (f32x2){La10[0], La10[1]} * xj2;
      X21 -= (f32x2){La10[2], La10[3]} * xj2;
      X22 -= (f32x2){La11[0], La11[1]} * xj2;
      X23 -= (f32x2){La11[2], La11[3]} * xj2;
      X24 -= (f32x2){La12[0], La12[1]} * xj2;
      X25 -= (f32x2){La12[2], La12[3]} * xj2;
      X26 -= (f32x2){La13[0], La13[1]} * xj2;
      X27 -= (f32x2){La13[2], La13[3]} * xj2;
      X28 -= (f32x2){La14[0], La14[1]} * xj2;
      X29 -= (f32x2){La14[2], La14[3]} * xj2;
      X30 -= (f32x2){La15[0], La15[1]} * xj2;
      X31 -= (f32x2){La15[2], La15[3]} * xj2;
    }
    __builtin_amdgcn_sched_barrier(0);
    La5 = *(const f32x4*)(Lt_s + 1516);
    La6 = *(const f32x4*)(Lt_s + 1520);
    La7 = *(const f32x4*)(Lt_s + 1524);
    La8 = *(const f32x4*)(Lt_s + 1528);
    La9 = *(const f32x4*)(Lt_s + 1532);
    La10 = *(const f32x4*)(Lt_s + 1536);
    La11 = *(const f32x4*)(Lt_s + 1540);
    La12 = *(const f32x4*)(Lt_s + 1544);
    La13 = *(const f32x4*)(Lt_s + 1548);
    La14 = *(const f32x4*)(Lt_s + 1552);
    La15 = *(const f32x4*)(Lt_s + 1556);
    __builtin_amdgcn_sched_barrier(0);
    { const float xj = X10[1]; const f32x2 xj2 = (f32x2){xj, xj};
      X11 -= (f32x2){Lb5[2], Lb5[3]} * xj2;
      X12 -= (f32x2){Lb6[0], Lb6[1]} * xj2;
      X13 -= (f32x2){Lb6[2], Lb6[3]} * xj2;
      X14 -= (f32x2){Lb7[0], Lb7[1]} * xj2;
      X15 -= (f32x2){Lb7[2], Lb7[3]} * xj2;
      X16 -= (f32x2){Lb8[0], Lb8[1]} * xj2;
      X17 -= (f32x2){Lb8[2], Lb8[3]} * xj2;
      X18 -= (f32x2){Lb9[0], Lb9[1]} * xj2;
      X19 -= (f32x2){Lb9[2], Lb9[3]} * xj2;
      X20 -= (f32x2){Lb10[0], Lb10[1]} * xj2;
      X21 -= (f32x2){Lb10[2], Lb10[3]} * xj2;
      X22 -= (f32x2){Lb11[0], Lb11[1]} * xj2;
      X23 -= (f32x2){Lb11[2], Lb11[3]} * xj2;
      X24 -= (f32x2){Lb12[0], Lb12[1]} * xj2;
      X25 -= (f32x2){Lb12[2], Lb12[3]} * xj2;
      X26 -= (f32x2){Lb13[0], Lb13[1]} * xj2;
      X27 -= (f32x2){Lb13[2], Lb13[3]} * xj2;
      X28 -= (f32x2){Lb14[0], Lb14[1]} * xj2;
      X29 -= (f32x2){Lb14[2], Lb14[3]} * xj2;
      X30 -= (f32x2){Lb15[0], Lb15[1]} * xj2;
      X31 -= (f32x2){Lb15[2], Lb15[3]} * xj2;
    }
    __builtin_amdgcn_sched_barrier(0);
    Lb6 = *(const f32x4*)(Lt_s + 1588);
    Lb7 = *(const f32x4*)(Lt_s + 1592);
    Lb8 = *(const f32x4*)(Lt_s + 1596);
    Lb9 = *(const f32x4*)(Lt_s + 1600);
    Lb10 = *(const f32x4*)(Lt_s + 1604);
    Lb11 = *(const f32x4*)(Lt_s + 1608);
    Lb12 = *(const f32x4*)(Lt_s + 1612);
    Lb13 = *(const f32x4*)(Lt_s + 1616);
    Lb14 = *(const f32x4*)(Lt_s + 1620);
    Lb15 = *(const f32x4*)(Lt_s + 1624);
    __builtin_amdgcn_sched_barrier(0);
    { const float xj = X11[0]; const f32x2 xj2 = (f32x2){xj, xj};
      X11 -= (f32x2){La5[2], La5[3]} * xj2;
      X12 -= (f32x2){La6[0], La6[1]} * xj2;
      X13 -= (f32x2){La6[2], La6[3]} * xj2;
      X14 -= (f32x2){La7[0], La7[1]} * xj2;
      X15 -= (f32x2){La7[2], La7[3]} * xj2;
      X16 -= (f32x2){La8[0], La8[1]} * xj2;
      X17 -= (f32x2){La8[2], La8[3]} * xj2;
      X18 -= (f32x2){La9[0], La9[1]} * xj2;
      X19 -= (f32x2){La9[2], La9[3]} * xj2;
      X20 -= (f32x2){La10[0], La10[1]} * xj2;
      X21 -= (f32x2){La10[2], La10[3]} * xj2;
      X22 -= (f32x2){La11[0], La11[1]} * xj2;
      X23 -= (f32x2){La11[2], La11[3]} * xj2;
      X24 -= (f32x2){La12[0], La12[1]} * xj2;
      X25 -= (f32x2){La12[2], La12[3]} * xj2;
      X26 -= (f32x2){La13[0], La13[1]} * xj2;
      X27 -= (f32x2){La13[2], La13[3]} * xj2;
      X28 -= (f32x2){La14[0], La14[1]} * xj2;
      X29 -= (f32x2){La14[2], La14[3]} * xj2;
      X30 -= (f32x2){La15[0], La15[1]} * xj2;
      X31 -= (f32x2){La15[2], La15[3]} * xj2;
    }
    __builtin_amdgcn_sched_barrier(0);
    La6 = *(const f32x4*)(Lt_s + 1656);
    La7 = *(const f32x4*)(Lt_s + 1660);
    La8 = *(const f32x4*)(Lt_s + 1664);
    La9 = *(const f32x4*)(Lt_s + 1668);
    La10 = *(const f32x4*)(Lt_s + 1672);
    La11 = *(const f32x4*)(Lt_s + 1676);
    La12 = *(const f32x4*)(Lt_s + 1680);
    La13 = *(const f32x4*)(Lt_s + 1684);
    La14 = *(const f32x4*)(Lt_s + 1688);
    La15 = *(const f32x4*)(Lt_s + 1692);
    __builtin_amdgcn_sched_barrier(0);
    { const float xj = X11[1]; const f32x2 xj2 = (f32x2){xj, xj};
      X12 -= (f32x2){Lb6[0], Lb6[1]} * xj2;
      X13 -= (f32x2){Lb6[2], Lb6[3]} * xj2;
      X14 -= (f32x2){Lb7[0], Lb7[1]} * xj2;
      X15 -= (f32x2){Lb7[2], Lb7[3]} * xj2;
      X16 -= (f32x2){Lb8[0], Lb8[1]} * xj2;
      X17 -= (f32x2){Lb8[2], Lb8[3]} * xj2;
      X18 -= (f32x2){Lb9[0], Lb9[1]} * xj2;
      X19 -= (f32x2){Lb9[2], Lb9[3]} * xj2;
      X20 -= (f32x2){Lb10[0], Lb10[1]} * xj2;
      X21 -= (f32x2){Lb10[2], Lb10[3]} * xj2;
      X22 -= (f32x2){Lb11[0], Lb11[1]} * xj2;
      X23 -= (f32x2){Lb11[2], Lb11[3]} * xj2;
      X24 -= (f32x2){Lb12[0], Lb12[1]} * xj2;
      X25 -= (f32x2){Lb12[2], Lb12[3]} * xj2;
      X26 -= (f32x2){Lb13[0], Lb13[1]} * xj2;
      X27 -= (f32x2){Lb13[2], Lb13[3]} * xj2;
      X28 -= (f32x2){Lb14[0], Lb14[1]} * xj2;
      X29 -= (f32x2){Lb14[2], Lb14[3]} * xj2;
      X30 -= (f32x2){Lb15[0], Lb15[1]} * xj2;
      X31 -= (f32x2){Lb15[2], Lb15[3]} * xj2;
    }
    __builtin_amdgcn_sched_barrier(0);
    Lb6 = *(const f32x4*)(Lt_s + 1724);
    Lb7 = *(const f32x4*)(Lt_s + 1728);
    Lb8 = *(const f32x4*)(Lt_s + 1732);
    Lb9 = *(const f32x4*)(Lt_s + 1736);
    Lb10 = *(const f32x4*)(Lt_s + 1740);
    Lb11 = *(const f32x4*)(Lt_s + 1744);
    Lb12 = *(const f32x4*)(Lt_s + 1748);
    Lb13 = *(const f32x4*)(Lt_s + 1752);
    Lb14 = *(const f32x4*)(Lt_s + 1756);
    Lb15 = *(const f32x4*)(Lt_s + 1760);
    __builtin_amdgcn_sched_barrier(0);
    { const float xj = X12[0]; const f32x2 xj2 = (f32x2){xj, xj};
      X12 -= (f32x2){La6[0], La6[1]} * xj2;
      X13 -= (f32x2){La6[2], La6[3]} * xj2;
      X14 -= (f32x2){La7[0], La7[1]} * xj2;
      X15 -= (f32x2){La7[2], La7[3]} * xj2;
      X16 -= (f32x2){La8[0], La8[1]} * xj2;
      X17 -= (f32x2){La8[2], La8[3]} * xj2;
      X18 -= (f32x2){La9[0], La9[1]} * xj2;
      X19 -= (f32x2){La9[2], La9[3]} * xj2;
      X20 -= (f32x2){La10[0], La10[1]} * xj2;
      X21 -= (f32x2){La10[2], La10[3]} * xj2;
      X22 -= (f32x2){La11[0], La11[1]} * xj2;
      X23 -= (f32x2){La11[2], La11[3]} * xj2;
      X24 -= (f32x2){La12[0], La12[1]} * xj2;
      X25 -= (f32x2){La12[2], La12[3]} * xj2;
      X26 -= (f32x2){La13[0], La13[1]} * xj2;
      X27 -= (f32x2){La13[2], La13[3]} * xj2;
      X28 -= (f32x2){La14[0], La14[1]} * xj2;
      X29 -= (f32x2){La14[2], La14[3]} * xj2;
      X30 -= (f32x2){La15[0], La15[1]} * xj2;
      X31 -= (f32x2){La15[2], La15[3]} * xj2;
    }
    __builtin_amdgcn_sched_barrier(0);
    La6 = *(const f32x4*)(Lt_s + 1792);
    La7 = *(const f32x4*)(Lt_s + 1796);
    La8 = *(const f32x4*)(Lt_s + 1800);
    La9 = *(const f32x4*)(Lt_s + 1804);
    La10 = *(const f32x4*)(Lt_s + 1808);
    La11 = *(const f32x4*)(Lt_s + 1812);
    La12 = *(const f32x4*)(Lt_s + 1816);
    La13 = *(const f32x4*)(Lt_s + 1820);
    La14 = *(const f32x4*)(Lt_s + 1824);
    La15 = *(const f32x4*)(Lt_s + 1828);
    __builtin_amdgcn_sched_barrier(0);
    { const float xj = X12[1]; const f32x2 xj2 = (f32x2){xj, xj};
      X13 -= (f32x2){Lb6[2], Lb6[3]} * xj2;
      X14 -= (f32x2){Lb7[0], Lb7[1]} * xj2;
      X15 -= (f32x2){Lb7[2], Lb7[3]} * xj2;
      X16 -= (f32x2){Lb8[0], Lb8[1]} * xj2;
      X17 -= (f32x2){Lb8[2], Lb8[3]} * xj2;
      X18 -= (f32x2){Lb9[0], Lb9[1]} * xj2;
      X19 -= (f32x2){Lb9[2], Lb9[3]} * xj2;
      X20 -= (f32x2){Lb10[0], Lb10[1]} * xj2;
      X21 -= (f32x2){Lb10[2], Lb10[3]} * xj2;
      X22 -= (f32x2){Lb11[0], Lb11[1]} * xj2;
      X23 -= (f32x2){Lb11[2], Lb11[3]} * xj2;
      X24 -= (f32x2){Lb12[0], Lb12[1]} * xj2;
      X25 -= (f32x2){Lb12[2], Lb12[3]} * xj2;
      X26 -= (f32x2){Lb13[0], Lb13[1]} * xj2;
      X27 -= (f32x2){Lb13[2], Lb13[3]} * xj2;
      X28 -= (f32x2){Lb14[0], Lb14[1]} * xj2;
      X29 -= (f32x2){Lb14[2], Lb14[3]} * xj2;
      X30 -= (f32x2){Lb15[0], Lb15[1]} * xj2;
      X31 -= (f32x2){Lb15[2], Lb15[3]} * xj2;
    }
    __builtin_amdgcn_sched_barrier(0);
    Lb7 = *(const f32x4*)(Lt_s + 1864);
    Lb8 = *(const f32x4*)(Lt_s + 1868);
    Lb9 = *(const f32x4*)(Lt_s + 1872);
    Lb10 = *(const f32x4*)(Lt_s + 1876);
    Lb11 = *(const f32x4*)(Lt_s + 1880);
    Lb12 = *(const f32x4*)(Lt_s + 1884);
    Lb13 = *(const f32x4*)(Lt_s + 1888);
    Lb14 = *(const f32x4*)(Lt_s + 1892);
    Lb15 = *(const f32x4*)(Lt_s + 1896);
    __builtin_amdgcn_sched_barrier(0);
    { const float xj = X13[0]; const f32x2 xj2 = (f32x2){xj, xj};
      X13 -= (f32x2){La6[2], La6[3]} * xj2;
      X14 -= (f32x2){La7[0], La7[1]} * xj2;
      X15 -= (f32x2){La7[2], La7[3]} * xj2;
      X16 -= (f32x2){La8[0], La8[1]} * xj2;
      X17 -= (f32x2){La8[2], La8[3]} * xj2;
      X18 -= (f32x2){La9[0], La9[1]} * xj2;
      X19 -= (f32x2){La9[2], La9[3]} * xj2;
      X20 -= (f32x2){La10[0], La10[1]} * xj2;
      X21 -= (f32x2){La10[2], La10[3]} * xj2;
      X22 -= (f32x2){La11[0], La11[1]} * xj2;
      X23 -= (f32x2){La11[2], La11[3]} * xj2;
      X24 -= (f32x2){La12[0], La12[1]} * xj2;
      X25 -= (f32x2){La12[2], La12[3]} * xj2;
      X26 -= (f32x2){La13[0], La13[1]} * xj2;
      X27 -= (f32x2){La13[2], La13[3]} * xj2;
      X28 -= (f32x2){La14[0], La14[1]} * xj2;
      X29 -= (f32x2){La14[2], La14[3]} * xj2;
      X30 -= (f32x2){La15[0], La15[1]} * xj2;
      X31 -= (f32x2){La15[2], La15[3]} * xj2;
    }
    __builtin_amdgcn_sched_barrier(0);
    La7 = *(const f32x4*)(Lt_s + 1932);
    La8 = *(const f32x4*)(Lt_s + 1936);
    La9 = *(const f32x4*)(Lt_s + 1940);
    La10 = *(const f32x4*)(Lt_s + 1944);
    La11 = *(const f32x4*)(Lt_s + 1948);
    La12 = *(const f32x4*)(Lt_s + 1952);
    La13 = *(const f32x4*)(Lt_s + 1956);
    La14 = *(const f32x4*)(Lt_s + 1960);
    La15 = *(const f32x4*)(Lt_s + 1964);
    __builtin_amdgcn_sched_barrier(0);
    { const float xj = X13[1]; const f32x2 xj2 = (f32x2){xj, xj};
      X14 -= (f32x2){Lb7[0], Lb7[1]} * xj2;
      X15 -= (f32x2){Lb7[2], Lb7[3]} * xj2;
      X16 -= (f32x2){Lb8[0], Lb8[1]} * xj2;
      X17 -= (f32x2){Lb8[2], Lb8[3]} * xj2;
      X18 -= (f32x2){Lb9[0], Lb9[1]} * xj2;
      X19 -= (f32x2){Lb9[2], Lb9[3]} * xj2;
      X20 -= (f32x2){Lb10[0], Lb10[1]} * xj2;
      X21 -= (f32x2){Lb10[2], Lb10[3]} * xj2;
      X22 -= (f32x2){Lb11[0], Lb11[1]} * xj2;
      X23 -= (f32x2){Lb11[2], Lb11[3]} * xj2;
      X24 -= (f32x2){Lb12[0], Lb12[1]} * xj2;
      X25 -= (f32x2){Lb12[2], Lb12[3]} * xj2;
      X26 -= (f32x2){Lb13[0], Lb13[1]} * xj2;
      X27 -= (f32x2){Lb13[2], Lb13[3]} * xj2;
      X28 -= (f32x2){Lb14[0], Lb14[1]} * xj2;
      X29 -= (f32x2){Lb14[2], Lb14[3]} * xj2;
      X30 -= (f32x2){Lb15[0], Lb15[1]} * xj2;
      X31 -= (f32x2){Lb15[2], Lb15[3]} * xj2;
    }
    __builtin_amdgcn_sched_barrier(0);
    Lb7 = *(const f32x4*)(Lt_s + 2000);
    Lb8 = *(const f32x4*)(Lt_s + 2004);
    Lb9 = *(const f32x4*)(Lt_s + 2008);
    Lb10 = *(const f32x4*)(Lt_s + 2012);
    Lb11 = *(const f32x4*)(Lt_s + 2016);
    Lb12 = *(const f32x4*)(Lt_s + 2020);
    Lb13 = *(const f32x4*)(Lt_s + 2024);
    Lb14 = *(const f32x4*)(Lt_s + 2028);
    Lb15 = *(const f32x4*)(Lt_s + 2032);
    __builtin_amdgcn_sched_barrier(0);
    { const float xj = X14[0]; const f32x2 xj2 = (f32x2){xj, xj};
      X14 -= (f32x2){La7[0], La7[1]} * xj2;
      X15 -= (f32x2){La7[2], La7[3]} * xj2;
      X16 -= (f32x2){La8[0], La8[1]} * xj2;
      X17 -= (f32x2){La8[2], La8[3]} * xj2;
      X18 -= (f32x2){La9[0], La9[1]} * xj2;
      X19 -= (f32x2){La9[2], La9[3]} * xj2;
      X20 -= (f32x2){La10[0], La10[1]} * xj2;
      X21 -= (f32x2){La10[2], La10[3]} * xj2;
      X22 -= (f32x2){La11[0], La11[1]} * xj2;
      X23 -= (f32x2){La11[2], La11[3]} * xj2;
      X24 -= (f32x2){La12[0], La12[1]} * xj2;
      X25 -= (f32x2){La12[2], La12[3]} * xj2;
      X26 -= (f32x2){La13[0], La13[1]} * xj2;
      X27 -= (f32x2){La13[2], La13[3]} * xj2;
      X28 -= (f32x2){La14[0], La14[1]} * xj2;
      X29 -= (f32x2){La14[2], La14[3]} * xj2;
      X30 -= (f32x2){La15[0], La15[1]} * xj2;
      X31 -= (f32x2){La15[2], La15[3]} * xj2;
    }
    __builtin_amdgcn_sched_barrier(0);
    La7 = *(const f32x4*)(Lt_s + 2068);
    La8 = *(const f32x4*)(Lt_s + 2072);
    La9 = *(const f32x4*)(Lt_s + 2076);
    La10 = *(const f32x4*)(Lt_s + 2080);
    La11 = *(const f32x4*)(Lt_s + 2084);
    La12 = *(const f32x4*)(Lt_s + 2088);
    La13 = *(const f32x4*)(Lt_s + 2092);
    La14 = *(const f32x4*)(Lt_s + 2096);
    La15 = *(const f32x4*)(Lt_s + 2100);
    __builtin_amdgcn_sched_barrier(0);
    { const float xj = X14[1]; const f32x2 xj2 = (f32x2){xj, xj};
      X15 -= (f32x2){Lb7[2], Lb7[3]} * xj2;
      X16 -= (f32x2){Lb8[0], Lb8[1]} * xj2;
      X17 -= (f32x2){Lb8[2], Lb8[3]} * xj2;
      X18 -= (f32x2){Lb9[0], Lb9[1]} * xj2;
      X19 -= (f32x2){Lb9[2], Lb9[3]} * xj2;
      X20 -= (f32x2){Lb10[0], Lb10[1]} * xj2;
      X21 -= (f32x2){Lb10[2], Lb10[3]} * xj2;
      X22 -= (f32x2){Lb11[0], Lb11[1]} * xj2;
      X23 -= (f32x2){Lb11[2], Lb11[3]} * xj2;
      X24 -= (f32x2){Lb12[0], Lb12[1]} * xj2;
      X25 -= (f32x2){Lb12[2], Lb12[3]} * xj2;
      X26 -= (f32x2){Lb13[0], Lb13[1]} * xj2;
      X27 -= (f32x2){Lb13[2], Lb13[3]} * xj2;
      X28 -= (f32x2){Lb14[0], Lb14[1]} * xj2;
      X29 -= (f32x2){Lb14[2], Lb14[3]} * xj2;
      X30 -= (f32x2){Lb15[0], Lb15[1]} * xj2;
      X31 -= (f32x2){Lb15[2], Lb15[3]} * xj2;
    }
    __builtin_amdgcn_sched_barrier(0);
    Lb8 = *(const f32x4*)(Lt_s + 2140);
    Lb9 = *(const f32x4*)(Lt_s + 2144);
    Lb10 = *(const f32x4*)(Lt_s + 2148);
    Lb11 = *(const f32x4*)(Lt_s + 2152);
    Lb12 = *(const f32x4*)(Lt_s + 2156);
    Lb13 = *(const f32x4*)(Lt_s + 2160);
    Lb14 = *(const f32x4*)(Lt_s + 2164);
    Lb15 = *(const f32x4*)(Lt_s + 2168);
    __builtin_amdgcn_sched_barrier(0);
    { const float xj = X15[0]; const f32x2 xj2 = (f32x2){xj, xj};
      X15 -= (f32x2){La7[2], La7[3]} * xj2;
      X16 -= (f32x2){La8[0], La8[1]} * xj2;
      X17 -= (f32x2){La8[2], La8[3]} * xj2;
      X18 -= (f32x2){La9[0], La9[1]} * xj2;
      X19 -= (f32x2){La9[2], La9[3]} * xj2;
      X20 -= (f32x2){La10[0], La10[1]} * xj2;
      X21 -= (f32x2){La10[2], La10[3]} * xj2;
      X22 -= (f32x2){La11[0], La11[1]} * xj2;
      X23 -= (f32x2){La11[2], La11[3]} * xj2;
      X24 -= (f32x2){La12[0], La12[1]} * xj2;
      X25 -= (f32x2){La12[2], La12[3]} * xj2;
      X26 -= (f32x2){La13[0], La13[1]} * xj2;
      X27 -= (f32x2){La13[2], La13[3]} * xj2;
      X28 -= (f32x2){La14[0], La14[1]} * xj2;
      X29 -= (f32x2){La14[2], La14[3]} * xj2;
      X30 -= (f32x2){La15[0], La15[1]} * xj2;
      X31 -= (f32x2){La15[2], La15[3]} * xj2;
    }
    __builtin_amdgcn_sched_barrier(0);
    La8 = *(const f32x4*)(Lt_s + 2208);
    La9 = *(const f32x4*)(Lt_s + 2212);
    La10 = *(const f32x4*)(Lt_s + 2216);
    La11 = *(const f32x4*)(Lt_s + 2220);
    La12 = *(const f32x4*)(Lt_s + 2224);
    La13 = *(const f32x4*)(Lt_s + 2228);
    La14 = *(const f32x4*)(Lt_s + 2232);
    La15 = *(const f32x4*)(Lt_s + 2236);
    __builtin_amdgcn_sched_barrier(0);
    { const float xj = X15[1]; const f32x2 xj2 = (f32x2){xj, xj};
      X16 -= (f32x2){Lb8[0], Lb8[1]} * xj2;
      X17 -= (f32x2){Lb8[2], Lb8[3]} * xj2;
      X18 -= (f32x2){Lb9[0], Lb9[1]} * xj2;
      X19 -= (f32x2){Lb9[2], Lb9[3]} * xj2;
      X20 -= (f32x2){Lb10[0], Lb10[1]} * xj2;
      X21 -= (f32x2){Lb10[2], Lb10[3]} * xj2;
      X22 -= (f32x2){Lb11[0], Lb11[1]} * xj2;
      X23 -= (f32x2){Lb11[2], Lb11[3]} * xj2;
      X24 -= (f32x2){Lb12[0], Lb12[1]} * xj2;
      X25 -= (f32x2){Lb12[2], Lb12[3]} * xj2;
      X26 -= (f32x2){Lb13[0], Lb13[1]} * xj2;
      X27 -= (f32x2){Lb13[2], Lb13[3]} * xj2;
      X28 -= (f32x2){Lb14[0], Lb14[1]} * xj2;
      X29 -= (f32x2){Lb14[2], Lb14[3]} * xj2;
      X30 -= (f32x2){Lb15[0], Lb15[1]} * xj2;
      X31 -= (f32x2){Lb15[2], Lb15[3]} * xj2;
    }
    __builtin_amdgcn_sched_barrier(0);
    Lb8 = *(const f32x4*)(Lt_s + 2276);
    Lb9 = *(const f32x4*)(Lt_s + 2280);
    Lb10 = *(const f32x4*)(Lt_s + 2284);
    Lb11 = *(const f32x4*)(Lt_s + 2288);
    Lb12 = *(const f32x4*)(Lt_s + 2292);
    Lb13 = *(const f32x4*)(Lt_s + 2296);
    Lb14 = *(const f32x4*)(Lt_s + 2300);
    Lb15 = *(const f32x4*)(Lt_s + 2304);
    __builtin_amdgcn_sched_barrier(0);
    { const float xj = X16[0]; const f32x2 xj2 = (f32x2){xj, xj};
      X16 -= (f32x2){La8[0], La8[1]} * xj2;
      X17 -= (f32x2){La8[2], La8[3]} * xj2;
      X18 -= (f32x2){La9[0], La9[1]} * xj2;
      X19 -= (f32x2){La9[2], La9[3]} * xj2;
      X20 -= (f32x2){La10[0], La10[1]} * xj2;
      X21 -= (f32x2){La10[2], La10[3]} * xj2;
      X22 -= (f32x2){La11[0], La11[1]} * xj2;
      X23 -= (f32x2){La11[2], La11[3]} * xj2;
      X24 -= (f32x2){La12[0], La12[1]} * xj2;
      X25 -= (f32x2){La12[2], La12[3]} * xj2;
      X26 -= (f32x2){La13[0], La13[1]} * xj2;
      X27 -= (f32x2){La13[2], La13[3]} * xj2;
      X28 -= (f32x2){La14[0], La14[1]} * xj2;
      X29 -= (f32x2){La14[2], La14[3]} * xj2;
      X30 -= (f32x2){La15[0], La15[1]} * xj2;
      X31 -= (f32x2){La15[2], La15[3]} * xj2;
    }
    __builtin_amdgcn_sched_barrier(0);
    La8 = *(const f32x4*)(Lt_s + 2344);
    La9 = *(const f32x4*)(Lt_s + 2348);
    La10 = *(const f32x4*)(Lt_s + 2352);
    La11 = *(const f32x4*)(Lt_s + 2356);
    La12 = *(const f32x4*)(Lt_s + 2360);
    La13 = *(const f32x4*)(Lt_s + 2364);
    La14 = *(const f32x4*)(Lt_s + 2368);
    La15 = *(const f32x4*)(Lt_s + 2372);
    __builtin_amdgcn_sched_barrier(0);
    { const float xj = X16[1]; const f32x2 xj2 = (f32x2){xj, xj};
      X17 -= (f32x2){Lb8[2], Lb8[3]} * xj2;
      X18 -= (f32x2){Lb9[0], Lb9[1]} * xj2;
      X19 -= (f32x2){Lb9[2], Lb9[3]} * xj2;
      X20 -= (f32x2){Lb10[0], Lb10[1]} * xj2;
      X21 -= (f32x2){Lb10[2], Lb10[3]} * xj2;
      X22 -= (f32x2){Lb11[0], Lb11[1]} * xj2;
      X23 -= (f32x2){Lb11[2], Lb11[3]} * xj2;
      X24 -= (f32x2){Lb12[0], Lb12[1]} * xj2;
      X25 -= (f32x2){Lb12[2], Lb12[3]} * xj2;
      X26 -= (f32x2){Lb13[0], Lb13[1]} * xj2;
      X27 -= (f32x2){Lb13[2], Lb13[3]} * xj2;
      X28 -= (f32x2){Lb14[0], Lb14[1]} * xj2;
      X29 -= (f32x2){Lb14[2], Lb14[3]} * xj2;
      X30 -= (f32x2){Lb15[0], Lb15[1]} * xj2;
      X31 -= (f32x2){Lb15[2], Lb15[3]} * xj2;
    }
    __builtin_amdgcn_sched_barrier(0);
    Lb9 = *(const f32x4*)(Lt_s + 2416);
    Lb10 = *(const f32x4*)(Lt_s + 2420);
    Lb11 = *(const f32x4*)(Lt_s + 2424);
    Lb12 = *(const f32x4*)(Lt_s + 2428);
    Lb13 = *(const f32x4*)(Lt_s + 2432);
    Lb14 = *(const f32x4*)(Lt_s + 2436);
    Lb15 = *(const f32x4*)(Lt_s + 2440);
    __builtin_amdgcn_sched_barrier(0);
    { const float xj = X17[0]; const f32x2 xj2 = (f32x2){xj, xj};
      X17 -= (f32x2){La8[2], La8[3]} * xj2;
      X18 -= (f32x2){La9[0], La9[1]} * xj2;
      X19 -= (f32x2){La9[2], La9[3]} * xj2;
      X20 -= (f32x2){La10[0], La10[1]} * xj2;
      X21 -= (f32x2){La10[2], La10[3]} * xj2;
      X22 -= (f32x2){La11[0], La11[1]} * xj2;
      X23 -= (f32x2){La11[2], La11[3]} * xj2;
      X24 -= (f32x2){La12[0], La12[1]} * xj2;
      X25 -= (f32x2){La12[2], La12[3]} * xj2;
      X26 -= (f32x2){La13[0], La13[1]} * xj2;
      X27 -= (f32x2){La13[2], La13[3]} * xj2;
      X28 -= (f32x2){La14[0], La14[1]} * xj2;
      X29 -= (f32x2){La14[2], La14[3]} * xj2;
      X30 -= (f32x2){La15[0], La15[1]} * xj2;
      X31 -= (f32x2){La15[2], La15[3]} * xj2;
    }
    __builtin_amdgcn_sched_barrier(0);
    La9 = *(const f32x4*)(Lt_s + 2484);
    La10 = *(const f32x4*)(Lt_s + 2488);
// ... 426 lines not shown
    outp[0] = f2bf(sg * X0[0]);
    outp[136] = f2bf(sg * X0[1]);
    outp[272] = f2bf(sg * X1[0]);
    outp[408] = f2bf(sg * X1[1]);
    outp[544] = f2bf(sg * X2[0]);
    outp[680] = f2bf(sg * X2[1]);
    outp[816] = f2bf(sg * X3[0]);
    outp[952] = f2bf(sg * X3[1]);
    outp[1088] = f2bf(sg * X4[0]);
    outp[1224] = f2bf(sg * X4[1]);
    outp[1360] = f2bf(sg * X5[0]);
    outp[1496] = f2bf(sg * X5[1]);
    outp[1632] = f2bf(sg * X6[0]);
    outp[1768] = f2bf(sg * X6[1]);
    outp[1904] = f2bf(sg * X7[0]);
    outp[2040] = f2bf(sg * X7[1]);
    outp[2176] = f2bf(sg * X8[0]);
    outp[2312] = f2bf(sg * X8[1]);
    outp[2448] = f2bf(sg * X9[0]);
    outp[2584] = f2bf(sg * X9[1]);
    outp[2720] = f2bf(sg * X10[0]);
    outp[2856] = f2bf(sg * X10[1]);
    outp[2992] = f2bf(sg * X11[0]);
    outp[3128] = f2bf(sg * X11[1]);
    outp[3264] = f2bf(sg * X12[0]);
    outp[3400] = f2bf(sg * X12[1]);
    outp[3536] = f2bf(sg * X13[0]);
    outp[3672] = f2bf(sg * X13[1]);
    outp[3808] = f2bf(sg * X14[0]);
    outp[3944] = f2bf(sg * X14[1]);
    outp[4080] = f2bf(sg * X15[0]);
    outp[4216] = f2bf(sg * X15[1]);
    outp[4352] = f2bf(sg * X16[0]);
    outp[4488] = f2bf(sg * X16[1]);
    outp[4624] = f2bf(sg * X17[0]);
    outp[4760] = f2bf(sg * X17[1]);
    outp[4896] = f2bf(sg * X18[0]);
    outp[5032] = f2bf(sg * X18[1]);
    outp[5168] = f2bf(sg * X19[0]);
    outp[5304] = f2bf(sg * X19[1]);
    outp[5440] = f2bf(sg * X20[0]);
    outp[5576] = f2bf(sg * X20[1]);
    outp[5712] = f2bf(sg * X21[0]);
    outp[5848] = f2bf(sg * X21[1]);
    outp[5984] = f2bf(sg * X22[0]);
    outp[6120] = f2bf(sg * X22[1]);
    outp[6256] = f2bf(sg * X23[0]);
    outp[6392] = f2bf(sg * X23[1]);
    outp[6528] = f2bf(sg * X24[0]);
    outp[6664] = f2bf(sg * X24[1]);
    outp[6800] = f2bf(sg * X25[0]);
    outp[6936] = f2bf(sg * X25[1]);
    outp[7072] = f2bf(sg * X26[0]);
    outp[7208] = f2bf(sg * X26[1]);
    outp[7344] = f2bf(sg * X27[0]);
    outp[7480] = f2bf(sg * X27[1]);
    outp[7616] = f2bf(sg * X28[0]);
    outp[7752] = f2bf(sg * X28[1]);
    outp[7888] = f2bf(sg * X29[0]);
    outp[8024] = f2bf(sg * X29[1]);
    outp[8160] = f2bf(sg * X30[0]);
    outp[8296] = f2bf(sg * X30[1]);
    outp[8432] = f2bf(sg * X31[0]);
    outp[8568] = f2bf(sg * X31[1]);
}

DEV void dn_item(const Params& p, int l, int item, unsigned char* smem) {
    const int dir = item & 1, hh = (item >> 1) & 3, b = item >> 3;
    bf16_t* q_s = (bf16_t*)(smem);
    bf16_t* k_s = (bf16_t*)(smem + 17408);
    bf16_t* vnT_s = k_s;
    bf16_t* kT_s = (bf16_t*)(smem + 35840);
    bf16_t* v_s = (bf16_t*)(smem + 54272);
    bf16_t* u_s = v_s;
    float* L_s = (float*)(smem + 71680);
    bf16_t* w_s = (bf16_t*)(smem + 71680);
    bf16_t* qk_s = (bf16_t*)(smem + 89088);
    bf16_t* St_s = (bf16_t*)(smem + 98304);
    float* G_s = (float*)(smem + 133120);
    float* beta_s = G_s + 64;
    float* eG_s = G_s + 128;
    float* bw_s = G_s + 192;
    float* cw_s = G_s + 256;
    const int tid = get_tid(), lane = tid & 63, wv = tid >> 6, l15 = lane & 15, quad = lane >> 4;
    const float Aneg = -expf(p.in[I_DNALOG][(l * 2 + dir) * 4 + hh]);
    const float dtb = p.in[I_DNDT][(l * 2 + dir) * 4 + hh];
    const bf16_t* P = wsb(p, O_P);
    const float* AB = wsf(p, O_AB);
    bf16_t* TO = wsb(p, dir ? O_TA2 : O_TA);
    __syncthreads();
    for (int e = tid; e < 4 * 384; e += 256) { int j = e / 384, c = e % 384, mat = c >> 7, cc = c & 127; cw_s[e] = p.in[I_DNCONV][((size_t)l * 4 + j) * 1536 + mat * 512 + hh * 128 + cc]; }
    for (int e = tid; e < 128 * 136 / 2; e += 256) ((unsigned*)St_s)[e] = 0u;
    f32x4 Sacc[2][8];
#pragma unroll
    for (int a = 0; a < 2; ++a)
#pragma unroll
        for (int c = 0; c < 8; ++c) Sacc[a][c] = (f32x4){0.f, 0.f, 0.f, 0.f};

    const int rg = tid >> 4, cseg = tid & 15, i0 = rg * 4;
    u32x4 raw[3][7];
    float pf_al = 0.f, pf_bb = 0.f;
#define DN_PREFETCH(NN, M0, M1) { \
        const int c_ = chunk_of(dir, (NN)); const int lo_ = c_ < 4 ? 0 : CTXL, hi_ = c_ < 4 ? CTXL : SB, base_ = c_ * 64; \
        const int slo_ = dir ? base_ + 60 - i0 : base_ + i0; \
        _Pragma("unroll") for (int u = 0; u < 7; ++u) { const int ss_ = slo_ - 1 + u; const bool ok_ = ss_ >= lo_ && ss_ < hi_; \
            const bf16_t* rp_ = P + ((size_t)b * SB + (ok_ ? ss_ : base_)) * PW + hh * 128 + cseg * 8; \
            _Pragma("unroll") for (int mat = (M0); mat < (M1); ++mat) { u32x4 t_ = *(const u32x4*)(rp_ + mat * 512); raw[mat][u] = ok_ ? t_ : (u32x4){0u, 0u, 0u, 0u}; } } \
        if ((M0) == 0) { const int sa_ = dir ? base_ + 63 - lane : base_ + lane; \
        pf_al = AB[((size_t)b * SB + sa_) * 16 + dir * 4 + hh]; pf_bb = AB[((size_t)b * SB + sa_) * 16 + 8 + dir * 4 + hh]; } }
    DN_PREFETCH(0, 0, 3);
    const int wv0_ = wv, l150_ = l15, quad0_ = quad, lane0_ = lane;

#pragma unroll 1
    for (int n = 0; n < 68; ++n) {
        int tz0 = 0; asm volatile("" : "+v"(tz0));
        const int wv = wv0_ + tz0, l15 = l150_ + tz0, quad = quad0_ + tz0, lane = lane0_ + tz0;
        const int c = chunk_of(dir, n);
        const int base = c * 64;
        __syncthreads();
        if (wv == 0) {
            float g = Aneg * softplus_fast(pf_al + dtb);
#pragma unroll
            for (int o = 1; o < 64; o <<= 1) { float t = __shfl_up(g, o); if (lane >= o) g += t; }
            const float eg_ = expf(g), bt_ = sigm(pf_bb); G_s[lane] = g; beta_s[lane] = bt_; eG_s[lane] = eg_; bw_s[lane] = bt_ * eg_;
        }
        __syncthreads();
        const float Glast = G_s[63];
        {
            int tz = 0; asm volatile("" : "+v"(tz));
            const int i0l = i0 + tz, csl = cseg + tz;
            float ksc[4];
#pragma unroll
            for (int m = 0; m < 4; ++m) ksc[m] = expf(Glast - G_s[i0l + m]);
#pragma unroll
            for (int mat = 0; mat < 3; ++mat) {
                float w[4][8];
#pragma unroll
                for (int j = 0; j < 4; ++j) { const f32x4 w0 = *(const f32x4*)(cw_s + j * 384 + mat * 128 + csl * 8), w1 = *(const f32x4*)(cw_s + j * 384 + mat * 128 + csl * 8 + 4);
#pragma unroll
                    for (int e = 0; e < 4; ++e) { w[j][e] = w0[e]; w[j][4 + e] = w1[e]; } }
                float v[4][8];
#pragma unroll
                for (int t = 0; t < 4; ++t)
#pragma unroll
                    for (int e = 0; e < 8; ++e) v[t][e] = 0.f;
#pragma unroll
                for (int u = 0; u < 7; ++u) {
                    float x[8];
#pragma unroll
                    for (int e = 0; e < 4; ++e) { x[2 * e] = lo16(raw[mat][u][e]); x[2 * e + 1] = hi16(raw[mat][u][e]); }
#pragma unroll
                    for (int t = 0; t < 4; ++t) { const int j = u - t; if (j >= 0 && j < 4) {
#pragma unroll
                        for (int e = 0; e < 8; ++e) v[t][e] += w[j][e] * x[e]; } }
                }
                float sc[4];
#pragma unroll
                for (int t = 0; t < 4; ++t) {
                    float ss2 = 0.f;
#pragma unroll
                    for (int e = 0; e < 8; ++e) { v[t][e] = silu(v[t][e]); ss2 += v[t][e] * v[t][e]; }
                    if (mat < 2) { ss2 += __shfl_xor(ss2, 1); ss2 += __shfl_xor(ss2, 2); ss2 += __shfl_xor(ss2, 4); ss2 += __shfl_xor(ss2, 8); }
                    sc[t] = mat == 0 ? rsqrtf(ss2 + 1e-6f) * 0.08838834764831845f : (mat == 1 ? rsqrtf(ss2 + 1e-6f) : 1.f);
                }
                bf16_t* dst = mat == 0 ? q_s : (mat == 1 ? k_s : v_s);
#pragma unroll
                for (int t = 0; t < 4; ++t) {
                    const int it_ = dir ? i0l + 3 - t : i0l + t;
                    u32x4 o;
#pragma unroll
                    for (int e = 0; e < 4; ++e) o[e] = pack2(v[t][2 * e] * sc[t], v[t][2 * e + 1] * sc[t]);
                    *(u32x4*)(dst + it_ * 136 + csl * 8) = o;
                }
                if (mat == 1) {
#pragma unroll
                    for (int e = 0; e < 8; ++e) {
                        const float k0 = v[dir ? 3 : 0][e] * sc[dir ? 3 : 0] * ksc[0], k1 = v[dir ? 2 : 1][e] * sc[dir ? 2 : 1] * ksc[1];
                        const float k2 = v[dir ? 1 : 2][e] * sc[dir ? 1 : 2] * ksc[2], k3 = v[dir ? 0 : 3][e] * sc[dir ? 0 : 3] * ksc[3];
                        u32x2 o; o.x = pack2(k0, k1); o.y = pack2(k2, k3);
                        *(u32x2*)(kT_s + (csl * 8 + e) * 72 + i0l) = o;
                    }
                }
            }
        }
        __syncthreads();
        {
            bf16x8 ak[4], aq[4];
#pragma unroll
            for (int ks = 0; ks < 4; ++ks) { ak[ks] = *(const bf16x8*)(k_s + (wv * 16 + l15) * 136 + ks * 32 + quad * 8); aq[ks] = *(const bf16x8*)(q_s + (wv * 16 + l15) * 136 + ks * 32 + quad * 8); }
#pragma unroll
            for (int nt = 0; nt < 4; ++nt) {
                f32x4 kk = {0.f, 0.f, 0.f, 0.f}, qq = {0.f, 0.f, 0.f, 0.f};
#pragma unroll
                for (int ks = 0; ks < 4; ++ks) { bf16x8 bk = *(const bf16x8*)(k_s + (nt * 16 + l15) * 136 + ks * 32 + quad * 8); kk = mfma16(ak[ks], bk, kk); qq = mfma16(aq[ks], bk, qq); }
                const int jj = nt * 16 + l15; const float Gj = G_s[jj];
                f32x4 lv;
#pragma unroll
                for (int j = 0; j < 4; ++j) {
                    const int i = wv * 16 + quad * 4 + j;
                    const float dec = jj <= i ? expf(G_s[i] - Gj) : 0.f;
                    lv[j] = jj < i ? beta_s[i] * kk[j] * dec : 0.f;
                    qk_s[i * 72 + jj] = f2bf(qq[j] * dec);
                }
                *(f32x4*)(L_s + jj * 68 + wv * 16 + quad * 4) = lv;
            }
        }
        __syncthreads();
        dn_solve(L_s, tid < 128 ? (k_s + tid) : (v_s + (tid - 128)), tid < 128 ? bw_s : beta_s, tid < 128 ? -1.f : 1.f, tid < 128 ? (w_s + tid) : (u_s + (tid - 128)));
        __syncthreads();
        {
            f32x4 vn[8], o1[8];
#pragma unroll
            for (int nt = 0; nt < 8; ++nt) {
#pragma unroll
                for (int j = 0; j < 4; ++j) vn[nt][j] = bf2f(u_s[(wv * 16 + quad * 4 + j) * 136 + nt * 16 + l15]);
                o1[nt] = (f32x4){0.f, 0.f, 0.f, 0.f};
            }
            bf16x8 aw[4], aq[4];
#pragma unroll
            for (int ks = 0; ks < 4; ++ks) { aw[ks] = *(const bf16x8*)(w_s + (wv * 16 + l15) * 136 + ks * 32 + quad * 8); aq[ks] = *(const bf16x8*)(q_s + (wv * 16 + l15) * 136 + ks * 32 + quad * 8); }
#pragma unroll
            for (int nt = 0; nt < 8; ++nt)
#pragma unroll
                for (int ks = 0; ks < 4; ++ks) { bf16x8 bs = *(const bf16x8*)(St_s + (nt * 16 + l15) * 136 + ks * 32 + quad * 8); vn[nt] = mfma16(aw[ks], bs, vn[nt]); o1[nt] = mfma16(aq[ks], bs, o1[nt]); }
#pragma unroll
            for (int nt = 0; nt < 8; ++nt) { u32x2 o; o.x = pack2(vn[nt][0], vn[nt][1]); o.y = pack2(vn[nt][2], vn[nt][3]); *(u32x2*)(vnT_s + (nt * 16 + l15) * 72 + wv * 16 + quad * 4) = o; }
            __syncthreads();
            if (n + 1 < 68) DN_PREFETCH(n + 1, 0, 2);
            float eg[4];
#pragma unroll
            for (int j = 0; j < 4; ++j) eg[j] = eG_s[wv * 16 + quad * 4 + j];
            bf16x8 aqk[2], akt[2][2];
#pragma unroll
            for (int ks = 0; ks < 2; ++ks) {
                aqk[ks] = *(const bf16x8*)(qk_s + (wv * 16 + l15) * 72 + ks * 32 + quad * 8);
                akt[0][ks] = *(const bf16x8*)(kT_s + (wv * 32 + l15) * 72 + ks * 32 + quad * 8);
                akt[1][ks] = *(const bf16x8*)(kT_s + (wv * 32 + 16 + l15) * 72 + ks * 32 + quad * 8);
            }
            const float gend = eG_s[63];
            const size_t orow0 = (size_t)b * SB;
#pragma unroll
            for (int nt = 0; nt < 8; ++nt) {
                f32x4 o;
#pragma unroll
                for (int j = 0; j < 4; ++j) { o[j] = o1[nt][j] * eg[j]; Sacc[0][nt][j] *= gend; Sacc[1][nt][j] *= gend; }
#pragma unroll
                for (int ks = 0; ks < 2; ++ks) {
                    bf16x8 bv = *(const bf16x8*)(vnT_s + (nt * 16 + l15) * 72 + ks * 32 + quad * 8);
                    o = mfma16(aqk[ks], bv, o);
                    Sacc[0][nt] = mfma16(akt[0][ks], bv, Sacc[0][nt]);
                    Sacc[1][nt] = mfma16(akt[1][ks], bv, Sacc[1][nt]);
                }
#pragma unroll
                for (int j = 0; j < 4; ++j) {
                    const int i = wv * 16 + quad * 4 + j;
                    const int s = dir ? base + 63 - i : base + i;
                    TO[(orow0 + s) * 512 + hh * 128 + nt * 16 + l15] = f2bf(o[j]);
                }
#pragma unroll
                for (int mt = 0; mt < 2; ++mt) { u32x2 sv; sv.x = pack2(Sacc[mt][nt][0], Sacc[mt][nt][1]); sv.y = pack2(Sacc[mt][nt][2], Sacc[mt][nt][3]);
                    *(u32x2*)(St_s + (nt * 16 + l15) * 136 + wv * 32 + mt * 16 + quad * 4) = sv; }
            }
        }
        if (n + 1 < 68) DN_PREFETCH(n + 1, 2, 3);
    }
}

#undef DN_PREFETCH
DEV void lru_item(const Params& p, int l, int item, unsigned char* smem) {
    const int g = item & 7, b = item >> 3;
    bf16_t* Wt_s = (bf16_t*)smem;
    bf16_t* xbh_s = Wt_s + 2 * 128 * 72;
    float* xbf_s = (float*)(smem + 36864 + 18432);
    float* a_s = xbf_s + 2 * 64 * 65;
    float* cw_s = a_s + 2 * 64 * 65;
    const int tid = get_tid(), lane = tid & 63, wv = tid >> 6, l15 = lane & 15, quad = lane >> 4;
    bf16_t* P = wsb(p, O_P);
    bf16_t* HF = wsb(p, O_U);
    __syncthreads();
    for (int e = tid; e < 320; e += 256) cw_s[e] = e < 256 ? p.in[I_LCW][((size_t)l * 4 + (e >> 6)) * 512 + g * 64 + (e & 63)] : p.in[I_LCB][l * 512 + g * 64 + (e - 256)];
    for (int e = tid; e < 2 * 4096; e += 256) {
        const int d = e >> 12, ch = (e >> 6) & 63, j = e & 63;
        const size_t wi_ = (((size_t)l * 2 + d) * 8 + g) * 4096 + ch * 64 + j;
        Wt_s[(d * 128 + j) * 72 + ch] = f2bf(p.in[I_LWA][wi_]);
        Wt_s[(d * 128 + 64 + j) * 72 + ch] = f2bf(p.in[I_LWI][wi_]);
    }
    float ba_[2][4], bi_[2][4], sp_[2][4];
#pragma unroll
    for (int d = 0; d < 2; ++d)
#pragma unroll
        for (int nt = 0; nt < 4; ++nt) {
// ... 426 lines not shown
```

Before: 7.233 ms.

## Replace off-diagonal block of triangular solve with an MFMA update

The per-thread forward substitution in the delta-rule chunk solve now eliminates only the first 32 unknowns with scalar FMAs. The coupling of those 32 solved values into the remaining 32 rows is done as a small bf16 MFMA matrix product, staged through shared memory (reusing the k buffer plus a new bf16 copy of the lower-left L block). This is meant to cut VALU work and register pressure in the serial solve. In exchange it adds bf16 rounding of intermediates, extra LDS traffic and an extra block barrier inside the solve.

```diff
diff --git a/kernel.hip b/kernel.hip
--- a/kernel.hip
+++ b/kernel.hip
@@ -558,7 +558,8 @@
 DEV int chunk_of(int dir, int n) { return dir ? (n < 4 ? 3 - n : 71 - n) : n; }
 
 typedef float f32x2 __attribute__((ext_vector_type(2)));
-DEV void dn_solve(const float* __restrict__ Lt_s0, const bf16_t* __restrict__ colp, const float* __restrict__ mulp0, const float sg, bf16_t* __restrict__ outp) {
+DEV void dn_solve(const float* __restrict__ Lt_s0, const bf16_t* __restrict__ colp, const float* __restrict__ mulp0, const float sg, bf16_t* __restrict__ outp,
+                  bf16_t* XT_s, const bf16_t* Lb_s, const int tid, const int wv, const int l15, const int quad) {
     int vz = 0; asm volatile("" : "+v"(vz));
     const float* __restrict__ Lt_s = Lt_s0 + vz; const float* __restrict__ mulp = mulp0 + vz;
     f32x2 X0, X1, X2, X3, X4, X5, X6, X7, X8, X9, X10, X11, X12, X13, X14, X15, X16, X17, X18, X19, X20, X21, X22, X23, X24, X25, X26, X27, X28, X29, X30, X31;
@@ -595,6 +596,7 @@
     X29 = (f32x2){bf2f(colp[7888]) * mulp[58], bf2f(colp[8024]) * mulp[59]};
     X30 = (f32x2){bf2f(colp[8160]) * mulp[60], bf2f(colp[8296]) * mulp[61]};
     X31 = (f32x2){bf2f(colp[8432]) * mulp[62], bf2f(colp[8568]) * mulp[63]};
+    __syncthreads();
     La0 = *(const f32x4*)(Lt_s + 0);
     La1 = *(const f32x4*)(Lt_s + 4);
     La2 = *(const f32x4*)(Lt_s + 8);
@@ -603,14 +605,6 @@
     La5 = *(const f32x4*)(Lt_s + 20);
     La6 = *(const f32x4*)(Lt_s + 24);
     La7 = *(const f32x4*)(Lt_s + 28);
-    La8 = *(const f32x4*)(Lt_s + 32);
-    La9 = *(const f32x4*)(Lt_s + 36);
-    La10 = *(const f32x4*)(Lt_s + 40);
-    La11 = *(const f32x4*)(Lt_s + 44);
-    La12 = *(const f32x4*)(Lt_s + 48);
-    La13 = *(const f32x4*)(Lt_s + 52);
-    La14 = *(const f32x4*)(Lt_s + 56);
-    La15 = *(const f32x4*)(Lt_s + 60);
     Lb0 = *(const f32x4*)(Lt_s + 68);
     Lb1 = *(const f32x4*)(Lt_s + 72);
     Lb2 = *(const f32x4*)(Lt_s + 76);
@@ -619,14 +613,6 @@
     Lb5 = *(const f32x4*)(Lt_s + 88);
     Lb6 = *(const f32x4*)(Lt_s + 92);
     Lb7 = *(const f32x4*)(Lt_s + 96);
-    Lb8 = *(const f32x4*)(Lt_s + 100);
-    Lb9 = *(const f32x4*)(Lt_s + 104);
-    Lb10 = *(const f32x4*)(Lt_s + 108);
-    Lb11 = *(const f32x4*)(Lt_s + 112);
-    Lb12 = *(const f32x4*)(Lt_s + 116);
-    Lb13 = *(const f32x4*)(Lt_s + 120);
-    Lb14 = *(const f32x4*)(Lt_s + 124);
-    Lb15 = *(const f32x4*)(Lt_s + 128);
     __builtin_amdgcn_sched_barrier(0);
     { const float xj = X0[0]; const f32x2 xj2 = (f32x2){xj, xj};
       X0 -= (f32x2){La0[0], La0[1]} * xj2;
@@ -645,22 +631,6 @@
       X13 -= (f32x2){La6[2], La6[3]} * xj2;
       X14 -= (f32x2){La7[0], La7[1]} * xj2;
       X15 -= (f32x2){La7[2], La7[3]} * xj2;
-      X16 -= (f32x2){La8[0], La8[1]} * xj2;
-      X17 -= (f32x2){La8[2], La8[3]} * xj2;
-      X18 -= (f32x2){La9[0], La9[1]} * xj2;
-      X19 -= (f32x2){La9[2], La9[3]} * xj2;
-      X20 -= (f32x2){La10[0], La10[1]} * xj2;
-      X21 -= (f32x2){La10[2], La10[3]} * xj2;
-      X22 -= (f32x2){La11[0], La11[1]} * xj2;
-      X23 -= (f32x2){La11[2], La11[3]} * xj2;
-      X24 -= (f32x2){La12[0], La12[1]} * xj2;
-      X25 -= (f32x2){La12[2], La12[3]} * xj2;
-      X26 -= (f32x2){La13[0], La13[1]} * xj2;
-      X27 -= (f32x2){La13[2], La13[3]} * xj2;
-      X28 -= (f32x2){La14[0], La14[1]} * xj2;
-      X29 -= (f32x2){La14[2], La14[3]} * xj2;
-      X30 -= (f32x2){La15[0], La15[1]} * xj2;
-      X31 -= (f32x2){La15[2], La15[3]} * xj2;
     }
     __builtin_amdgcn_sched_barrier(0);
     La0 = *(const f32x4*)(Lt_s + 136);
@@ -671,14 +641,6 @@
     La5 = *(const f32x4*)(Lt_s + 156);
     La6 = *(const f32x4*)(Lt_s + 160);
     La7 = *(const f32x4*)(Lt_s + 164);
-    La8 = *(const f32x4*)(Lt_s + 168);
-    La9 = *(const f32x4*)(Lt_s + 172);
-    La10 = *(const f32x4*)(Lt_s + 176);
-    La11 = *(const f32x4*)(Lt_s + 180);
-    La12 = *(const f32x4*)(Lt_s + 184);
-    La13 = *(const f32x4*)(Lt_s + 188);
-    La14 = *(const f32x4*)(Lt_s + 192);
-    La15 = *(const f32x4*)(Lt_s + 196);
     __builtin_amdgcn_sched_barrier(0);
     { const float xj = X0[1]; const f32x2 xj2 = (f32x2){xj, xj};
       X1 -= (f32x2){Lb0[2], Lb0[3]} * xj2;
@@ -696,22 +658,6 @@
       X13 -= (f32x2){Lb6[2], Lb6[3]} * xj2;
       X14 -= (f32x2){Lb7[0], Lb7[1]} * xj2;
       X15 -= (f32x2){Lb7[2], Lb7[3]} * xj2;
-      X16 -= (f32x2){Lb8[0], Lb8[1]} * xj2;
-      X17 -= (f32x2){Lb8[2], Lb8[3]} * xj2;
-      X18 -= (f32x2){Lb9[0], Lb9[1]} * xj2;
-      X19 -= (f32x2){Lb9[2], Lb9[3]} * xj2;
-      X20 -= (f32x2){Lb10[0], Lb10[1]} * xj2;
-      X21 -= (f32x2){Lb10[2], Lb10[3]} * xj2;
-      X22 -= (f32x2){Lb11[0], Lb11[1]} * xj2;
-      X23 -= (f32x2){Lb11[2], Lb11[3]} * xj2;
-      X24 -= (f32x2){Lb12[0], Lb12[1]} * xj2;
-      X25 -= (f32x2){Lb12[2], Lb12[3]} * xj2;
-      X26 -= (f32x2){Lb13[0], Lb13[1]} * xj2;
-      X27 -= (f32x2){Lb13[2], Lb13[3]} * xj2;
-      X28 -= (f32x2){Lb14[0], Lb14[1]} * xj2;
-      X29 -= (f32x2){Lb14[2], Lb14[3]} * xj2;
-      X30 -= (f32x2){Lb15[0], Lb15[1]} * xj2;
-      X31 -= (f32x2){Lb15[2], Lb15[3]} * xj2;
     }
     __builtin_amdgcn_sched_barrier(0);
     Lb1 = *(const f32x4*)(Lt_s + 208);
@@ -721,14 +667,6 @@
     Lb5 = *(const f32x4*)(Lt_s + 224);
     Lb6 = *(const f32x4*)(Lt_s + 228);
     Lb7 = *(const f32x4*)(Lt_s + 232);
-    Lb8 = *(const f32x4*)(Lt_s + 236);
-    Lb9 = *(const f32x4*)(Lt_s + 240);
-    Lb10 = *(const f32x4*)(Lt_s + 244);
-    Lb11 = *(const f32x4*)(Lt_s + 248);
-    Lb12 = *(const f32x4*)(Lt_s + 252);
-    Lb13 = *(const f32x4*)(Lt_s + 256);
-    Lb14 = *(const f32x4*)(Lt_s + 260);
-    Lb15 = *(const f32x4*)(Lt_s + 264);
     __builtin_amdgcn_sched_barrier(0);
     { const float xj = X1[0]; const f32x2 xj2 = (f32x2){xj, xj};
       X1 -= (f32x2){La0[2], La0[3]} * xj2;
@@ -746,22 +684,6 @@
       X13 -= (f32x2){La6[2], La6[3]} * xj2;
       X14 -= (f32x2){La7[0], La7[1]} * xj2;
       X15 -= (f32x2){La7[2], La7[3]} * xj2;
-      X16 -= (f32x2){La8[0], La8[1]} * xj2;
-      X17 -= (f32x2){La8[2], La8[3]} * xj2;
-      X18 -= (f32x2){La9[0], La9[1]} * xj2;
-      X19 -= (f32x2){La9[2], La9[3]} * xj2;
-      X20 -= (f32x2){La10[0], La10[1]} * xj2;
-      X21 -= (f32x2){La10[2], La10[3]} * xj2;
-      X22 -= (f32x2){La11[0], La11[1]} * xj2;
-      X23 -= (f32x2){La11[2], La11[3]} * xj2;
-      X24 -= (f32x2){La12[0], La12[1]} * xj2;
-      X25 -= (f32x2){La12[2], La12[3]} * xj2;
-      X26 -= (f32x2){La13[0], La13[1]} * xj2;
-      X27 -= (f32x2){La13[2], La13[3]} * xj2;
-      X28 -= (f32x2){La14[0], La14[1]} * xj2;
-      X29 -= (f32x2){La14[2], La14[3]} * xj2;
-      X30 -= (f32x2){La15[0], La15[1]} * xj2;
-      X31 -= (f32x2){La15[2], La15[3]} * xj2;
     }
     __builtin_amdgcn_sched_barrier(0);
     La1 = *(const f32x4*)(Lt_s + 276);
@@ -771,14 +693,6 @@
     La5 = *(const f32x4*)(Lt_s + 292);
     La6 = *(const f32x4*)(Lt_s + 296);
     La7 = *(const f32x4*)(Lt_s + 300);
-    La8 = *(const f32x4*)(Lt_s + 304);
-    La9 = *(const f32x4*)(Lt_s + 308);
-    La10 = *(const f32x4*)(Lt_s + 312);
-    La11 = *(const f32x4*)(Lt_s + 316);
-    La12 = *(const f32x4*)(Lt_s + 320);
-    La13 = *(const f32x4*)(Lt_s + 324);
-    La14 = *(const f32x4*)(Lt_s + 328);
-    La15 = *(const f32x4*)(Lt_s + 332);
     __builtin_amdgcn_sched_barrier(0);
     { const float xj = X1[1]; const f32x2 xj2 = (f32x2){xj, xj};
       X2 -= (f32x2){Lb1[0], Lb1[1]} * xj2;
@@ -795,22 +709,6 @@
       X13 -= (f32x2){Lb6[2], Lb6[3]} * xj2;
       X14 -= (f32x2){Lb7[0], Lb7[1]} * xj2;
       X15 -= (f32x2){Lb7[2], Lb7[3]} * xj2;
-      X16 -= (f32x2){Lb8[0], Lb8[1]} * xj2;
-      X17 -= (f32x2){Lb8[2], Lb8[3]} * xj2;
-      X18 -= (f32x2){Lb9[0], Lb9[1]} * xj2;
-      X19 -= (f32x2){Lb9[2], Lb9[3]} * xj2;
-      X20 -= (f32x2){Lb10[0], Lb10[1]} * xj2;
-      X21 -= (f32x2){Lb10[2], Lb10[3]} * xj2;
-      X22 -= (f32x2){Lb11[0], Lb11[1]} * xj2;
-      X23 -= (f32x2){Lb11[2], Lb11[3]} * xj2;
-      X24 -= (f32x2){Lb12[0], Lb12[1]} * xj2;
-      X25 -= (f32x2){Lb12[2], Lb12[3]} * xj2;
-      X26 -= (f32x2){Lb13[0], Lb13[1]} * xj2;
-      X27 -= (f32x2){Lb13[2], Lb13[3]} * xj2;
-      X28 -= (f32x2){Lb14[0], Lb14[1]} * xj2;
-      X29 -= (f32x2){Lb14[2], Lb14[3]} * xj2;
-      X30 -= (f32x2){Lb15[0], Lb15[1]} * xj2;
-      X31 -= (f32x2){Lb15[2], Lb15[3]} * xj2;
     }
     __builtin_amdgcn_sched_barrier(0);
     Lb1 = *(const f32x4*)(Lt_s + 344);
@@ -820,14 +718,6 @@
     Lb5 = *(const f32x4*)(Lt_s + 360);
     Lb6 = *(const f32x4*)(Lt_s + 364);
     Lb7 = *(const f32x4*)(Lt_s + 368);
-    Lb8 = *(const f32x4*)(Lt_s + 372);
-    Lb9 = *(const f32x4*)(Lt_s + 376);
-    Lb10 = *(const f32x4*)(Lt_s + 380);
-    Lb11 = *(const f32x4*)(Lt_s + 384);
-    Lb12 = *(const f32x4*)(Lt_s + 388);
-    Lb13 = *(const f32x4*)(Lt_s + 392);
-    Lb14 = *(const f32x4*)(Lt_s + 396);
-    Lb15 = *(const f32x4*)(Lt_s + 400);
     __builtin_amdgcn_sched_barrier(0);
     { const float xj = X2[0]; const f32x2 xj2 = (f32x2){xj, xj};
       X2 -= (f32x2){La1[0], La1[1]} * xj2;
@@ -844,22 +734,6 @@
       X13 -= (f32x2){La6[2], La6[3]} * xj2;
       X14 -= (f32x2){La7[0], La7[1]} * xj2;
       X15 -= (f32x2){La7[2], La7[3]} * xj2;
-      X16 -= (f32x2){La8[0], La8[1]} * xj2;
-      X17 -= (f32x2){La8[2], La8[3]} * xj2;
-      X18 -= (f32x2){La9[0], La9[1]} * xj2;
-      X19 -= (f32x2){La9[2], La9[3]} * xj2;
-      X20 -= (f32x2){La10[0], La10[1]} * xj2;
-      X21 -= (f32x2){La10[2], La10[3]} * xj2;
-      X22 -= (f32x2){La11[0], La11[1]} * xj2;
-      X23 -= (f32x2){La11[2], La11[3]} * xj2;
-      X24 -= (f32x2){La12[0], La12[1]} * xj2;
-      X25 -= (f32x2){La12[2], La12[3]} * xj2;
-      X26 -= (f32x2){La13[0], La13[1]} * xj2;
-      X27 -= (f32x2){La13[2], La13[3]} * xj2;
-      X28 -= (f32x2){La14[0], La14[1]} * xj2;
-      X29 -= (f32x2){La14[2], La14[3]} * xj2;
-      X30 -= (f32x2){La15[0], La15[1]} * xj2;
-      X31 -= (f32x2){La15[2], La15[3]} * xj2;
     }
     __builtin_amdgcn_sched_barrier(0);
     La1 = *(const f32x4*)(Lt_s + 412);
@@ -869,14 +743,6 @@
     La5 = *(const f32x4*)(Lt_s + 428);
     La6 = *(const f32x4*)(Lt_s + 432);
     La7 = *(const f32x4*)(Lt_s + 436);
-    La8 = *(const f32x4*)(Lt_s + 440);
-    La9 = *(const f32x4*)(Lt_s + 444);
-    La10 = *(const f32x4*)(Lt_s + 448);
-    La11 = *(const f32x4*)(Lt_s + 452);
-    La12 = *(const f32x4*)(Lt_s + 456);
-    La13 = *(const f32x4*)(Lt_s + 460);
-    La14 = *(const f32x4*)(Lt_s + 464);
-    La15 = *(const f32x4*)(Lt_s + 468);
     __builtin_amdgcn_sched_barrier(0);
     { const float xj = X2[1]; const f32x2 xj2 = (f32x2){xj, xj};
       X3 -= (f32x2){Lb1[2], Lb1[3]} * xj2;
@@ -892,22 +758,6 @@
       X13 -= (f32x2){Lb6[2], Lb6[3]} * xj2;
       X14 -= (f32x2){Lb7[0], Lb7[1]} * xj2;
       X15 -= (f32x2){Lb7[2], Lb7[3]} * xj2;
-      X16 -= (f32x2){Lb8[0], Lb8[1]} * xj2;
-      X17 -= (f32x2){Lb8[2], Lb8[3]} * xj2;
-      X18 -= (f32x2){Lb9[0], Lb9[1]} * xj2;
-      X19 -= (f32x2){Lb9[2], Lb9[3]} * xj2;
-      X20 -= (f32x2){Lb10[0], Lb10[1]} * xj2;
-      X21 -= (f32x2){Lb10[2], Lb10[3]} * xj2;
-      X22 -= (f32x2){Lb11[0], Lb11[1]} * xj2;
-      X23 -= (f32x2){Lb11[2], Lb11[3]} * xj2;
-      X24 -= (f32x2){Lb12[0], Lb12[1]} * xj2;
-      X25 -= (f32x2){Lb12[2], Lb12[3]} * xj2;
-      X26 -= (f32x2){Lb13[0], Lb13[1]} * xj2;
-      X27 -= (f32x2){Lb13[2], Lb13[3]} * xj2;
-      X28 -= (f32x2){Lb14[0], Lb14[1]} * xj2;
-      X29 -= (f32x2){Lb14[2], Lb14[3]} * xj2;
-      X30 -= (f32x2){Lb15[0], Lb15[1]} * xj2;
-      X31 -= (f32x2){Lb15[2], Lb15[3]} * xj2;
     }
     __builtin_amdgcn_sched_barrier(0);
     Lb2 = *(const f32x4*)(Lt_s + 484);
@@ -916,14 +766,6 @@
     Lb5 = *(const f32x4*)(Lt_s + 496);
     Lb6 = *(const f32x4*)(Lt_s + 500);
     Lb7 = *(const f32x4*)(Lt_s + 504);
-    Lb8 = *(const f32x4*)(Lt_s + 508);
-    Lb9 = *(const f32x4*)(Lt_s + 512);
-    Lb10 = *(const f32x4*)(Lt_s + 516);
-    Lb11 = *(const f32x4*)(Lt_s + 520);
-    Lb12 = *(const f32x4*)(Lt_s + 524);
-    Lb13 = *(const f32x4*)(Lt_s + 528);
-    Lb14 = *(const f32x4*)(Lt_s + 532);
-    Lb15 = *(const f32x4*)(Lt_s + 536);
     __builtin_amdgcn_sched_barrier(0);
     { const float xj = X3[0]; const f32x2 xj2 = (f32x2){xj, xj};
       X3 -= (f32x2){La1[2], La1[3]} * xj2;
@@ -939,22 +781,6 @@
       X13 -= (f32x2){La6[2], La6[3]} * xj2;
       X14 -= (f32x2){La7[0], La7[1]} * xj2;
       X15 -= (f32x2){La7[2], La7[3]} * xj2;
-      X16 -= (f32x2){La8[0], La8[1]} * xj2;
-      X17 -= (f32x2){La8[2], La8[3]} * xj2;
-      X18 -= (f32x2){La9[0], La9[1]} * xj2;
-      X19 -= (f32x2){La9[2], La9[3]} * xj2;
-      X20 -= (f32x2){La10[0], La10[1]} * xj2;
-      X21 -= (f32x2){La10[2], La10[3]} * xj2;
-      X22 -= (f32x2){La11[0], La11[1]} * xj2;
-      X23 -= (f32x2){La11[2], La11[3]} * xj2;
-      X24 -= (f32x2){La12[0], La12[1]} * xj2;
-      X25 -= (f32x2){La12[2], La12[3]} * xj2;
-      X26 -= (f32x2){La13[0], La13[1]} * xj2;
-      X27 -= (f32x2){La13[2], La13[3]} * xj2;
-      X28 -= (f32x2){La14[0], La14[1]} * xj2;
-      X29 -= (f32x2){La14[2], La14[3]} * xj2;
-      X30 -= (f32x2){La15[0], La15[1]} * xj2;
-      X31 -= (f32x2){La15[2], La15[3]} * xj2;
     }
     __builtin_amdgcn_sched_barrier(0);
     La2 = *(const f32x4*)(Lt_s + 552);
@@ -963,14 +789,6 @@
     La5 = *(const f32x4*)(Lt_s + 564);
     La6 = *(const f32x4*)(Lt_s + 568);
     La7 = *(const f32x4*)(Lt_s + 572);
-    La8 = *(const f32x4*)(Lt_s + 576);
-    La9 = *(const f32x4*)(Lt_s + 580);
-    La10 = *(const f32x4*)(Lt_s + 584);
-    La11 = *(const f32x4*)(Lt_s + 588);
-    La12 = *(const f32x4*)(Lt_s + 592);
-    La13 = *(const f32x4*)(Lt_s + 596);
-    La14 = *(const f32x4*)(Lt_s + 600);
-    La15 = *(const f32x4*)(Lt_s + 604);
     __builtin_amdgcn_sched_barrier(0);
     { const float xj = X3[1]; const f32x2 xj2 = (f32x2){xj, xj};
       X4 -= (f32x2){Lb2[0], Lb2[1]} * xj2;
@@ -985,22 +803,6 @@
       X13 -= (f32x2){Lb6[2], Lb6[3]} * xj2;
       X14 -= (f32x2){Lb7[0], Lb7[1]} * xj2;
       X15 -= (f32x2){Lb7[2], Lb7[3]} * xj2;
-      X16 -= (f32x2){Lb8[0], Lb8[1]} * xj2;
-      X17 -= (f32x2){Lb8[2], Lb8[3]} * xj2;
-      X18 -= (f32x2){Lb9[0], Lb9[1]} * xj2;
-      X19 -= (f32x2){Lb9[2], Lb9[3]} * xj2;
-      X20 -= (f32x2){Lb10[0], Lb10[1]} * xj2;
-      X21 -= (f32x2){Lb10[2], Lb10[3]} * xj2;
-      X22 -= (f32x2){Lb11[0], Lb11[1]} * xj2;
-      X23 -= (f32x2){Lb11[2], Lb11[3]} * xj2;
-      X24 -= (f32x2){Lb12[0], Lb12[1]} * xj2;
-      X25 -= (f32x2){Lb12[2], Lb12[3]} * xj2;
-      X26 -= (f32x2){Lb13[0], Lb13[1]} * xj2;
-      X27 -= (f32x2){Lb13[2], Lb13[3]} * xj2;
-      X28 -= (f32x2){Lb14[0], Lb14[1]} * xj2;
-      X29 -= (f32x2){Lb14[2], Lb14[3]} * xj2;
-      X30 -= (f32x2){Lb15[0], Lb15[1]} * xj2;
-      X31 -= (f32x2){Lb15[2], Lb15[3]} * xj2;
     }
     __builtin_amdgcn_sched_barrier(0);
     Lb2 = *(const f32x4*)(Lt_s + 620);
@@ -1009,14 +811,6 @@
     Lb5 = *(const f32x4*)(Lt_s + 632);
     Lb6 = *(const f32x4*)(Lt_s + 636);
     Lb7 = *(const f32x4*)(Lt_s + 640);
-    Lb8 = *(const f32x4*)(Lt_s + 644);
-    Lb9 = *(const f32x4*)(Lt_s + 648);
-    Lb10 = *(const f32x4*)(Lt_s + 652);
-    Lb11 = *(const f32x4*)(Lt_s + 656);
-    Lb12 = *(const f32x4*)(Lt_s + 660);
-    Lb13 = *(const f32x4*)(Lt_s + 664);
-    Lb14 = *(const f32x4*)(Lt_s + 668);
-    Lb15 = *(const f32x4*)(Lt_s + 672);
     __builtin_amdgcn_sched_barrier(0);
     { const float xj = X4[0]; const f32x2 xj2 = (f32x2){xj, xj};
       X4 -= (f32x2){La2[0], La2[1]} * xj2;
@@ -1031,22 +825,6 @@
       X13 -= (f32x2){La6[2], La6[3]} * xj2;
       X14 -= (f32x2){La7[0], La7[1]} * xj2;
       X15 -= (f32x2){La7[2], La7[3]} * xj2;
-      X16 -= (f32x2){La8[0], La8[1]} * xj2;
-      X17 -= (f32x2){La8[2], La8[3]} * xj2;
-      X18 -= (f32x2){La9[0], La9[1]} * xj2;
-      X19 -= (f32x2){La9[2], La9[3]} * xj2;
-      X20 -= (f32x2){La10[0], La10[1]} * xj2;
-      X21 -= (f32x2){La10[2], La10[3]} * xj2;
-      X22 -= (f32x2){La11[0], La11[1]} * xj2;
-      X23 -= (f32x2){La11[2], La11[3]} * xj2;
-      X24 -= (f32x2){La12[0], La12[1]} * xj2;
-      X25 -= (f32x2){La12[2], La12[3]} * xj2;
-      X26 -= (f32x2){La13[0], La13[1]} * xj2;
-      X27 -= (f32x2){La13[2], La13[3]} * xj2;
-      X28 -= (f32x2){La14[0], La14[1]} * xj2;
-      X29 -= (f32x2){La14[2], La14[3]} * xj2;
-      X30 -= (f32x2){La15[0], La15[1]} * xj2;
-      X31 -= (f32x2){La15[2], La15[3]} * xj2;
     }
     __builtin_amdgcn_sched_barrier(0);
     La2 = *(const f32x4*)(Lt_s + 688);
@@ -1055,14 +833,6 @@
     La5 = *(const f32x4*)(Lt_s + 700);
     La6 = *(const f32x4*)(Lt_s + 704);
     La7 = *(const f32x4*)(Lt_s + 708);
-    La8 = *(const f32x4*)(Lt_s + 712);
-    La9 = *(const f32x4*)(Lt_s + 716);
-    La10 = *(const f32x4*)(Lt_s + 720);
-    La11 = *(const f32x4*)(Lt_s + 724);
-    La12 = *(const f32x4*)(Lt_s + 728);
-    La13 = *(const f32x4*)(Lt_s + 732);
-    La14 = *(const f32x4*)(Lt_s + 736);
-    La15 = *(const f32x4*)(Lt_s + 740);
     __builtin_amdgcn_sched_barrier(0);
     { const float xj = X4[1]; const f32x2 xj2 = (f32x2){xj, xj};
       X5 -= (f32x2){Lb2[2], Lb2[3]} * xj2;
@@ -1076,22 +846,6 @@
       X13 -= (f32x2){Lb6[2], Lb6[3]} * xj2;
       X14 -= (f32x2){Lb7[0], Lb7[1]} * xj2;
       X15 -= (f32x2){Lb7[2], Lb7[3]} * xj2;
-      X16 -= (f32x2){Lb8[0], Lb8[1]} * xj2;
-      X17 -= (f32x2){Lb8[2], Lb8[3]} * xj2;
-      X18 -= (f32x2){Lb9[0], Lb9[1]} * xj2;
-      X19 -= (f32x2){Lb9[2], Lb9[3]} * xj2;
-      X20 -= (f32x2){Lb10[0], Lb10[1]} * xj2;
-      X21 -= (f32x2){Lb10[2], Lb10[3]} * xj2;
-      X22 -= (f32x2){Lb11[0], Lb11[1]} * xj2;
-      X23 -= (f32x2){Lb11[2], Lb11[3]} * xj2;
-      X24 -= (f32x2){Lb12[0], Lb12[1]} * xj2;
-      X25 -= (f32x2){Lb12[2], Lb12[3]} * xj2;
-      X26 -= (f32x2){Lb13[0], Lb13[1]} * xj2;
-      X27 -= (f32x2){Lb13[2], Lb13[3]} * xj2;
-      X28 -= (f32x2){Lb14[0], Lb14[1]} * xj2;
-      X29 -= (f32x2){Lb14[2], Lb14[3]} * xj2;
-      X30 -= (f32x2){Lb15[0], Lb15[1]} * xj2;
-      X31 -= (f32x2){Lb15[2], Lb15[3]} * xj2;
     }
     __builtin_amdgcn_sched_barrier(0);
     Lb3 = *(const f32x4*)(Lt_s + 760);
@@ -1099,14 +853,6 @@
     Lb5 = *(const f32x4*)(Lt_s + 768);
     Lb6 = *(const f32x4*)(Lt_s + 772);
     Lb7 = *(const f32x4*)(Lt_s + 776);
-    Lb8 = *(const f32x4*)(Lt_s + 780);
-    Lb9 = *(const f32x4*)(Lt_s + 784);
-    Lb10 = *(const f32x4*)(Lt_s + 788);
-    Lb11 = *(const f32x4*)(Lt_s + 792);
-    Lb12 = *(const f32x4*)(Lt_s + 796);
-    Lb13 = *(const f32x4*)(Lt_s + 800);
-    Lb14 = *(const f32x4*)(Lt_s + 804);
-    Lb15 = *(const f32x4*)(Lt_s + 808);
     __builtin_amdgcn_sched_barrier(0);
     { const float xj = X5[0]; const f32x2 xj2 = (f32x2){xj, xj};
       X5 -= (f32x2){La2[2], La2[3]} * xj2;
@@ -1120,22 +866,6 @@
       X13 -= (f32x2){La6[2], La6[3]} * xj2;
       X14 -= (f32x2){La7[0], La7[1]} * xj2;
       X15 -= (f32x2){La7[2], La7[3]} * xj2;
-      X16 -= (f32x2){La8[0], La8[1]} * xj2;
-      X17 -= (f32x2){La8[2], La8[3]} * xj2;
-      X18 -= (f32x2){La9[0], La9[1]} * xj2;
-      X19 -= (f32x2){La9[2], La9[3]} * xj2;
-      X20 -= (f32x2){La10[0], La10[1]} * xj2;
-      X21 -= (f32x2){La10[2], La10[3]} * xj2;
-      X22 -= (f32x2){La11[0], La11[1]} * xj2;
-      X23 -= (f32x2){La11[2], La11[3]} * xj2;
-      X24 -= (f32x2){La12[0], La12[1]} * xj2;
-      X25 -= (f32x2){La12[2], La12[3]} * xj2;
-      X26 -= (f32x2){La13[0], La13[1]} * xj2;
-      X27 -= (f32x2){La13[2], La13[3]} * xj2;
-      X28 -= (f32x2){La14[0], La14[1]} * xj2;
-      X29 -= (f32x2){La14[2], La14[3]} * xj2;
-      X30 -= (f32x2){La15[0], La15[1]} * xj2;
-      X31 -= (f32x2){La15[2], La15[3]} * xj2;
     }
     __builtin_amdgcn_sched_barrier(0);
     La3 = *(const f32x4*)(Lt_s + 828);
@@ -1143,14 +873,6 @@
     La5 = *(const f32x4*)(Lt_s + 836);
     La6 = *(const f32x4*)(Lt_s + 840);
     La7 = *(const f32x4*)(Lt_s + 844);
-    La8 = *(const f32x4*)(Lt_s + 848);
-    La9 = *(const f32x4*)(Lt_s + 852);
-    La10 = *(const f32x4*)(Lt_s + 856);
-    La11 = *(const f32x4*)(Lt_s + 860);
-    La12 = *(const f32x4*)(Lt_s + 864);
-    La13 = *(const f32x4*)(Lt_s + 868);
-    La14 = *(const f32x4*)(Lt_s + 872);
-    La15 = *(const f32x4*)(Lt_s + 876);
     __builtin_amdgcn_sched_barrier(0);
     { const float xj = X5[1]; const f32x2 xj2 = (f32x2){xj, xj};
       X6 -= (f32x2){Lb3[0], Lb3[1]} * xj2;
@@ -1163,22 +885,6 @@
       X13 -= (f32x2){Lb6[2], Lb6[3]} * xj2;
       X14 -= (f32x2){Lb7[0], Lb7[1]} * xj2;
       X15 -= (f32x2){Lb7[2], Lb7[3]} * xj2;
-      X16 -= (f32x2){Lb8[0], Lb8[1]} * xj2;
-      X17 -= (f32x2){Lb8[2], Lb8[3]} * xj2;
-      X18 -= (f32x2){Lb9[0], Lb9[1]} * xj2;
-      X19 -= (f32x2){Lb9[2], Lb9[3]} * xj2;
-      X20 -= (f32x2){Lb10[0], Lb10[1]} * xj2;
-      X21 -= (f32x2){Lb10[2], Lb10[3]} * xj2;
-      X22 -= (f32x2){Lb11[0], Lb11[1]} * xj2;
-      X23 -= (f32x2){Lb11[2], Lb11[3]} * xj2;
-      X24 -= (f32x2){Lb12[0], Lb12[1]} * xj2;
-      X25 -= (f32x2){Lb12[2], Lb12[3]} * xj2;
-      X26 -= (f32x2){Lb13[0], Lb13[1]} * xj2;
-      X27 -= (f32x2){Lb13[2], Lb13[3]} * xj2;
-      X28 -= (f32x2){Lb14[0], Lb14[1]} * xj2;
-      X29 -= (f32x2){Lb14[2], Lb14[3]} * xj2;
-      X30 -= (f32x2){Lb15[0], Lb15[1]} * xj2;
-      X31 -= (f32x2){Lb15[2], Lb15[3]} * xj2;
     }
     __builtin_amdgcn_sched_barrier(0);
     Lb3 = *(const f32x4*)(Lt_s + 896);
@@ -1186,14 +892,6 @@
     Lb5 = *(const f32x4*)(Lt_s + 904);
     Lb6 = *(const f32x4*)(Lt_s + 908);
     Lb7 = *(const f32x4*)(Lt_s + 912);
-    Lb8 = *(const f32x4*)(Lt_s + 916);
-    Lb9 = *(const f32x4*)(Lt_s + 920);
-    Lb10 = *(const f32x4*)(Lt_s + 924);
-    Lb11 = *(const f32x4*)(Lt_s + 928);
-    Lb12 = *(const f32x4*)(Lt_s + 932);
-    Lb13 = *(const f32x4*)(Lt_s + 936);
-    Lb14 = *(const f32x4*)(Lt_s + 940);
-    Lb15 = *(const f32x4*)(Lt_s + 944);
     __builtin_amdgcn_sched_barrier(0);
     { const float xj = X6[0]; const f32x2 xj2 = (f32x2){xj, xj};
       X6 -= (f32x2){La3[0], La3[1]} * xj2;
@@ -1206,22 +904,6 @@
       X13 -= (f32x2){La6[2], La6[3]} * xj2;
       X14 -= (f32x2){La7[0], La7[1]} * xj2;
       X15 -= (f32x2){La7[2], La7[3]} * xj2;
-      X16 -= (f32x2){La8[0], La8[1]} * xj2;
-      X17 -= (f32x2){La8[2], La8[3]} * xj2;
-      X18 -= (f32x2){La9[0], La9[1]} * xj2;
-      X19 -= (f32x2){La9[2], La9[3]} * xj2;
-      X20 -= (f32x2){La10[0], La10[1]} * xj2;
-      X21 -= (f32x2){La10[2], La10[3]} * xj2;
-      X22 -= (f32x2){La11[0], La11[1]} * xj2;
-      X23 -= (f32x2){La11[2], La11[3]} * xj2;
-      X24 -= (f32x2){La12[0], La12[1]} * xj2;
-      X25 -= (f32x2){La12[2], La12[3]} * xj2;
-      X26 -= (f32x2){La13[0], La13[1]} * xj2;
-      X27 -= (f32x2){La13[2], La13[3]} * xj2;
-      X28 -= (f32x2){La14[0], La14[1]} * xj2;
-      X29 -= (f32x2){La14[2], La14[3]} * xj2;
-      X30 -= (f32x2){La15[0], La15[1]} * xj2;
-      X31 -= (f32x2){La15[2], La15[3]} * xj2;
     }
     __builtin_amdgcn_sched_barrier(0);
     La3 = *(const f32x4*)(Lt_s + 964);
@@ -1229,14 +911,6 @@
     La5 = *(const f32x4*)(Lt_s + 972);
     La6 = *(const f32x4*)(Lt_s + 976);
     La7 = *(const f32x4*)(Lt_s + 980);
-    La8 = *(const f32x4*)(Lt_s + 984);
-    La9 = *(const f32x4*)(Lt_s + 988);
-    La10 = *(const f32x4*)(Lt_s + 992);
-    La11 = *(const f32x4*)(Lt_s + 996);
-    La12 = *(const f32x4*)(Lt_s + 1000);
-    La13 = *(const f32x4*)(Lt_s + 1004);
-    La14 = *(const f32x4*)(Lt_s + 1008);
-    La15 = *(const f32x4*)(Lt_s + 1012);
     __builtin_amdgcn_sched_barrier(0);
     { const float xj = X6[1]; const f32x2 xj2 = (f32x2){xj, xj};
       X7 -= (f32x2){Lb3[2], Lb3[3]} * xj2;
@@ -1248,36 +922,12 @@
       X13 -= (f32x2){Lb6[2], Lb6[3]} * xj2;
       X14 -= (f32x2){Lb7[0], Lb7[1]} * xj2;
       X15 -= (f32x2){Lb7[2], Lb7[3]} * xj2;
-      X16 -= (f32x2){Lb8[0], Lb8[1]} * xj2;
-      X17 -= (f32x2){Lb8[2], Lb8[3]} * xj2;
-      X18 -= (f32x2){Lb9[0], Lb9[1]} * xj2;
-      X19 -= (f32x2){Lb9[2], Lb9[3]} * xj2;
-      X20 -= (f32x2){Lb10[0], Lb10[1]} * xj2;
-      X21 -= (f32x2){Lb10[2], Lb10[3]} * xj2;
-      X22 -= (f32x2){Lb11[0], Lb11[1]} * xj2;
-      X23 -= (f32x2){Lb11[2], Lb11[3]} * xj2;
-      X24 -= (f32x2){Lb12[0], Lb12[1]} * xj2;
-      X25 -= (f32x2){Lb12[2], Lb12[3]} * xj2;
-      X26 -= (f32x2){Lb13[0], Lb13[1]} * xj2;
-      X27 -= (f32x2){Lb13[2], Lb13[3]} * xj2;
-      X28 -= (f32x2){Lb14[0], Lb14[1]} * xj2;
-      X29 -= (f32x2){Lb14[2], Lb14[3]} * xj2;
-      X30 -= (f32x2){Lb15[0], Lb15[1]} * xj2;
-      X31 -= (f32x2){Lb15[2], Lb15[3]} * xj2;
     }
     __builtin_amdgcn_sched_barrier(0);
     Lb4 = *(const f32x4*)(Lt_s + 1036);
     Lb5 = *(const f32x4*)(Lt_s + 1040);
     Lb6 = *(const f32x4*)(Lt_s + 1044);
     Lb7 = *(const f32x4*)(Lt_s + 1048);
-    Lb8 = *(const f32x4*)(Lt_s + 1052);
-    Lb9 = *(const f32x4*)(Lt_s + 1056);
-    Lb10 = *(const f32x4*)(Lt_s + 1060);
-    Lb11 = *(const f32x4*)(Lt_s + 1064);
-    Lb12 = *(const f32x4*)(Lt_s + 1068);
-    Lb13 = *(const f32x4*)(Lt_s + 1072);
-    Lb14 = *(const f32x4*)(Lt_s + 1076);
-    Lb15 = *(const f32x4*)(Lt_s + 1080);
     __builtin_amdgcn_sched_barrier(0);
     { const float xj = X7[0]; const f32x2 xj2 = (f32x2){xj, xj};
       X7 -= (f32x2){La3[2], La3[3]} * xj2;
@@ -1289,36 +939,12 @@
       X13 -= (f32x2){La6[2], La6[3]} * xj2;
       X14 -= (f32x2){La7[0], La7[1]} * xj2;
       X15 -= (f32x2){La7[2], La7[3]} * xj2;
-      X16 -= (f32x2){La8[0], La8[1]} * xj2;
-      X17 -= (f32x2){La8[2], La8[3]} * xj2;
-      X18 -= (f32x2){La9[0], La9[1]} * xj2;
-      X19 -= (f32x2){La9[2], La9[3]} * xj2;
-      X20 -= (f32x2){La10[0], La10[1]} * xj2;
-      X21 -= (f32x2){La10[2], La10[3]} * xj2;
-      X22 -= (f32x2){La11[0], La11[1]} * xj2;
-      X23 -= (f32x2){La11[2], La11[3]} * xj2;
-      X24 -= (f32x2){La12[0], La12[1]} * xj2;
-      X25 -= (f32x2){La12[2], La12[3]} * xj2;
-      X26 -= (f32x2){La13[0], La13[1]} * xj2;
-      X27 -= (f32x2){La13[2], La13[3]} * xj2;
-      X28 -= (f32x2){La14[0], La14[1]} * xj2;
-      X29 -= (f32x2){La14[2], La14[3]} * xj2;
-      X30 -= (f32x2){La15[0], La15[1]} * xj2;
-      X31 -= (f32x2){La15[2], La15[3]} * xj2;
     }
     __builtin_amdgcn_sched_barrier(0);
     La4 = *(const f32x4*)(Lt_s + 1104);
     La5 = *(const f32x4*)(Lt_s + 1108);
     La6 = *(const f32x4*)(Lt_s + 1112);
     La7 = *(const f32x4*)(Lt_s + 1116);
-    La8 = *(const f32x4*)(Lt_s + 1120);
-    La9 = *(const f32x4*)(Lt_s + 1124);
-    La10 = *(const f32x4*)(Lt_s + 1128);
-    La11 = *(const f32x4*)(Lt_s + 1132);
-    La12 = *(const f32x4*)(Lt_s + 1136);
-    La13 = *(const f32x4*)(Lt_s + 1140);
-    La14 = *(const f32x4*)(Lt_s + 1144);
-    La15 = *(const f32x4*)(Lt_s + 1148);
     __builtin_amdgcn_sched_barrier(0);
     { const float xj = X7[1]; const f32x2 xj2 = (f32x2){xj, xj};
       X8 -= (f32x2){Lb4[0], Lb4[1]} * xj2;
@@ -1329,36 +955,12 @@
       X13 -= (f32x2){Lb6[2], Lb6[3]} * xj2;
       X14 -= (f32x2){Lb7[0], Lb7[1]} * xj2;
       X15 -= (f32x2){Lb7[2], Lb7[3]} * xj2;
-      X16 -= (f32x2){Lb8[0], Lb8[1]} * xj2;
-      X17 -= (f32x2){Lb8[2], Lb8[3]} * xj2;
-      X18 -= (f32x2){Lb9[0], Lb9[1]} * xj2;
-      X19 -= (f32x2){Lb9[2], Lb9[3]} * xj2;
-      X20 -= (f32x2){Lb10[0], Lb10[1]} * xj2;
-      X21 -= (f32x2){Lb10[2], Lb10[3]} * xj2;
-      X22 -= (f32x2){Lb11[0], Lb11[1]} * xj2;
-      X23 -= (f32x2){Lb11[2], Lb11[3]} * xj2;
-      X24 -= (f32x2){Lb12[0], Lb12[1]} * xj2;
-      X25 -= (f32x2){Lb12[2], Lb12[3]} * xj2;
-      X26 -= (f32x2){Lb13[0], Lb13[1]} * xj2;
-      X27 -= (f32x2){Lb13[2], Lb13[3]} * xj2;
-      X28 -= (f32x2){Lb14[0], Lb14[1]} * xj2;
-      X29 -= (f32x2){Lb14[2], Lb14[3]} * xj2;
-      X30 -= (f32x2){Lb15[0], Lb15[1]} * xj2;
-      X31 -= (f32x2){Lb15[2], Lb15[3]} * xj2;
     }
     __builtin_amdgcn_sched_barrier(0);
     Lb4 = *(const f32x4*)(Lt_s + 1172);
     Lb5 = *(const f32x4*)(Lt_s + 1176);
     Lb6 = *(const f32x4*)(Lt_s + 1180);
     Lb7 = *(const f32x4*)(Lt_s + 1184);
-    Lb8 = *(const f32x4*)(Lt_s + 1188);
-    Lb9 = *(const f32x4*)(Lt_s + 1192);
-    Lb10 = *(const f32x4*)(Lt_s + 1196);
-    Lb11 = *(const f32x4*)(Lt_s + 1200);
-    Lb12 = *(const f32x4*)(Lt_s + 1204);
-    Lb13 = *(const f32x4*)(Lt_s + 1208);
-    Lb14 = *(const f32x4*)(Lt_s + 1212);
-    Lb15 = *(const f32x4*)(Lt_s + 1216);
     __builtin_amdgcn_sched_barrier(0);
     { const float xj = X8[0]; const f32x2 xj2 = (f32x2){xj, xj};
       X8 -= (f32x2){La4[0], La4[1]} * xj2;
@@ -1369,36 +971,12 @@
       X13 -= (f32x2){La6[2], La6[3]} * xj2;
       X14 -= (f32x2){La7[0], La7[1]} * xj2;
       X15 -= (f32x2){La7[2], La7[3]} * xj2;
-      X16 -= (f32x2){La8[0], La8[1]} * xj2;
-      X17 -= (f32x2){La8[2], La8[3]} * xj2;
-      X18 -= (f32x2){La9[0], La9[1]} * xj2;
-      X19 -= (f32x2){La9[2], La9[3]} * xj2;
-      X20 -= (f32x2){La10[0], La10[1]} * xj2;
-      X21 -= (f32x2){La10[2], La10[3]} * xj2;
-      X22 -= (f32x2){La11[0], La11[1]} * xj2;
-      X23 -= (f32x2){La11[2], La11[3]} * xj2;
-      X24 -= (f32x2){La12[0], La12[1]} * xj2;
-      X25 -= (f32x2){La12[2], La12[3]} * xj2;
-      X26 -= (f32x2){La13[0], La13[1]} * xj2;
-      X27 -= (f32x2){La13[2], La13[3]} * xj2;
-      X28 -= (f32x2){La14[0], La14[1]} * xj2;
-      X29 -= (f32x2){La14[2], La14[3]} * xj2;
-      X30 -= (f32x2){La15[0], La15[1]} * xj2;
-      X31 -= (f32x2){La15[2], La15[3]} * xj2;
     }
     __builtin_amdgcn_sched_barrier(0);
     La4 = *(const f32x4*)(Lt_s + 1240);
     La5 = *(const f32x4*)(Lt_s + 1244);
     La6 = *(const f32x4*)(Lt_s + 1248);
     La7 = *(const f32x4*)(Lt_s + 1252);
-    La8 = *(const f32x4*)(Lt_s + 1256);
-    La9 = *(const f32x4*)(Lt_s + 1260);
-    La10 = *(const f32x4*)(Lt_s + 1264);
-    La11 = *(const f32x4*)(Lt_s + 1268);
-    La12 = *(const f32x4*)(Lt_s + 1272);
-    La13 = *(const f32x4*)(Lt_s + 1276);
-    La14 = *(const f32x4*)(Lt_s + 1280);
-    La15 = *(const f32x4*)(Lt_s + 1284);
     __builtin_amdgcn_sched_barrier(0);
     { const float xj = X8[1]; const f32x2 xj2 = (f32x2){xj, xj};
       X9 -= (f32x2){Lb4[2], Lb4[3]} * xj2;
@@ -1408,35 +986,11 @@
       X13 -= (f32x2){Lb6[2], Lb6[3]} * xj2;
       X14 -= (f32x2){Lb7[0], Lb7[1]} * xj2;
       X15 -= (f32x2){Lb7[2], Lb7[3]} * xj2;
-      X16 -= (f32x2){Lb8[0], Lb8[1]} * xj2;
-      X17 -= (f32x2){Lb8[2], Lb8[3]} * xj2;
-      X18 -= (f32x2){Lb9[0], Lb9[1]} * xj2;
-      X19 -= (f32x2){Lb9[2], Lb9[3]} * xj2;
-      X20 -= (f32x2){Lb10[0], Lb10[1]} * xj2;
-      X21 -= (f32x2){Lb10[2], Lb10[3]} * xj2;
-      X22 -= (f32x2){Lb11[0], Lb11[1]} * xj2;
-      X23 -= (f32x2){Lb11[2], Lb11[3]} * xj2;
-      X24 -= (f32x2){Lb12[0], Lb12[1]} * xj2;
-      X25 -= (f32x2){Lb12[2], Lb12[3]} * xj2;
-      X26 -= (f32x2){Lb13[0], Lb13[1]} * xj2;
-      X27 -= (f32x2){Lb13[2], Lb13[3]} * xj2;
-      X28 -= (f32x2){Lb14[0], Lb14[1]} * xj2;
-      X29 -= (f32x2){Lb14[2], Lb14[3]} * xj2;
-      X30 -= (f32x2){Lb15[0], Lb15[1]} * xj2;
-      X31 -= (f32x2){Lb15[2], Lb15[3]} * xj2;
     }
     __builtin_amdgcn_sched_barrier(0);
     Lb5 = *(const f32x4*)(Lt_s + 1312);
     Lb6 = *(const f32x4*)(Lt_s + 1316);
     Lb7 = *(const f32x4*)(Lt_s + 1320);
-    Lb8 = *(const f32x4*)(Lt_s + 1324);
-    Lb9 = *(const f32x4*)(Lt_s + 1328);
-    Lb10 = *(const f32x4*)(Lt_s + 1332);
-    Lb11 = *(const f32x4*)(Lt_s + 1336);
-    Lb12 = *(const f32x4*)(Lt_s + 1340);
-    Lb13 = *(const f32x4*)(Lt_s + 1344);
-    Lb14 = *(const f32x4*)(Lt_s + 1348);
-    Lb15 = *(const f32x4*)(Lt_s + 1352);
     __builtin_amdgcn_sched_barrier(0);
     { const float xj = X9[0]; const f32x2 xj2 = (f32x2){xj, xj};
       X9 -= (f32x2){La4[2], La4[3]} * xj2;
@@ -1446,35 +1000,11 @@
       X13 -= (f32x2){La6[2], La6[3]} * xj2;
       X14 -= (f32x2){La7[0], La7[1]} * xj2;
       X15 -= (f32x2){La7[2], La7[3]} * xj2;
-      X16 -= (f32x2){La8[0], La8[1]} * xj2;
-      X17 -= (f32x2){La8[2], La8[3]} * xj2;
-      X18 -= (f32x2){La9[0], La9[1]} * xj2;
-      X19 -= (f32x2){La9[2], La9[3]} * xj2;
-      X20 -= (f32x2){La10[0], La10[1]} * xj2;
-      X21 -= (f32x2){La10[2], La10[3]} * xj2;
-      X22 -= (f32x2){La11[0], La11[1]} * xj2;
-      X23 -= (f32x2){La11[2], La11[3]} * xj2;
-      X24 -= (f32x2){La12[0], La12[1]} * xj2;
-      X25 -= (f32x2){La12[2], La12[3]} * xj2;
-      X26 -= (f32x2){La13[0], La13[1]} * xj2;
-      X27 -= (f32x2){La13[2], La13[3]} * xj2;
-      X28 -= (f32x2){La14[0], La14[1]} * xj2;
-      X29 -= (f32x2){La14[2], La14[3]} * xj2;
-      X30 -= (f32x2){La15[0], La15[1]} * xj2;
-      X31 -= (f32x2){La15[2], La15[3]} * xj2;
     }
     __builtin_amdgcn_sched_barrier(0);
     La5 = *(const f32x4*)(Lt_s + 1380);
     La6 = *(const f32x4*)(Lt_s + 1384);
     La7 = *(const f32x4*)(Lt_s + 1388);
-    La8 = *(const f32x4*)(Lt_s + 1392);
-    La9 = *(const f32x4*)(Lt_s + 1396);
-    La10 = *(const f32x4*)(Lt_s + 1400);
-    La11 = *(const f32x4*)(Lt_s + 1404);
-    La12 = *(const f32x4*)(Lt_s + 1408);
-    La13 = *(const f32x4*)(Lt_s + 1412);
-    La14 = *(const f32x4*)(Lt_s + 1416);
-    La15 = *(const f32x4*)(Lt_s + 1420);
     __builtin_amdgcn_sched_barrier(0);
     { const float xj = X9[1]; const f32x2 xj2 = (f32x2){xj, xj};
       X10 -= (f32x2){Lb5[0], Lb5[1]} * xj2;
@@ -1483,35 +1013,11 @@
       X13 -= (f32x2){Lb6[2], Lb6[3]} * xj2;
       X14 -= (f32x2){Lb7[0], Lb7[1]} * xj2;
       X15 -= (f32x2){Lb7[2], Lb7[3]} * xj2;
-      X16 -= (f32x2){Lb8[0], Lb8[1]} * xj2;
-      X17 -= (f32x2){Lb8[2], Lb8[3]} * xj2;
-      X18 -= (f32x2){Lb9[0], Lb9[1]} * xj2;
-      X19 -= (f32x2){Lb9[2], Lb9[3]} * xj2;
-      X20 -= (f32x2){Lb10[0], Lb10[1]} * xj2;
-      X21 -= (f32x2){Lb10[2], Lb10[3]} * xj2;
-      X22 -= (f32x2){Lb11[0], Lb11[1]} * xj2;
-      X23 -= (f32x2){Lb11[2], Lb11[3]} * xj2;
-      X24 -= (f32x2){Lb12[0], Lb12[1]} * xj2;
-      X25 -= (f32x2){Lb12[2], Lb12[3]} * xj2;
-      X26 -= (f32x2){Lb13[0], Lb13[1]} * xj2;
-      X27 -= (f32x2){Lb13[2], Lb13[3]} * xj2;
-      X28 -= (f32x2){Lb14[0], Lb14[1]} * xj2;
-      X29 -= (f32x2){Lb14[2], Lb14[3]} * xj2;
-      X30 -= (f32x2){Lb15[0], Lb15[1]} * xj2;
-      X31 -= (f32x2){Lb15[2], Lb15[3]} * xj2;
     }
     __builtin_amdgcn_sched_barrier(0);
     Lb5 = *(const f32x4*)(Lt_s + 1448);
     Lb6 = *(const f32x4*)(Lt_s + 1452);
     Lb7 = *(const f32x4*)(Lt_s + 1456);
-    Lb8 = *(const f32x4*)(Lt_s + 1460);
-    Lb9 = *(const f32x4*)(Lt_s + 1464);
-    Lb10 = *(const f32x4*)(Lt_s + 1468);
-    Lb11 = *(const f32x4*)(Lt_s + 1472);
-    Lb12 = *(const f32x4*)(Lt_s + 1476);
-    Lb13 = *(const f32x4*)(Lt_s + 1480);
-    Lb14 = *(const f32x4*)(Lt_s + 1484);
-    Lb15 = *(const f32x4*)(Lt_s + 1488);
     __builtin_amdgcn_sched_barrier(0);
     { const float xj = X10[0]; const f32x2 xj2 = (f32x2){xj, xj};
       X10 -= (f32x2){La5[0], La5[1]} * xj2;
@@ -1520,35 +1026,11 @@
       X13 -= (f32x2){La6[2], La6[3]} * xj2;
       X14 -= (f32x2){La7[0], La7[1]} * xj2;
       X15 -= (f32x2){La7[2], La7[3]} * xj2;
-      X16 -= (f32x2){La8[0], La8[1]} * xj2;
-      X17 -= (f32x2){La8[2], La8[3]} * xj2;
-      X18 -= (f32x2){La9[0], La9[1]} * xj2;
-      X19 -= (f32x2){La9[2], La9[3]} * xj2;
-      X20 -= (f32x2){La10[0], La10[1]} * xj2;
-      X21 -= (f32x2){La10[2], La10[3]} * xj2;
-      X22 -= (f32x2){La11[0], La11[1]} * xj2;
-      X23 -= (f32x2){La11[2], La11[3]} * xj2;
-      X24 -= (f32x2){La12[0], La12[1]} * xj2;
-      X25 -= (f32x2){La12[2], La12[3]} * xj2;
-      X26 -= (f32x2){La13[0], La13[1]} * xj2;
-      X27 -= (f32x2){La13[2], La13[3]} * xj2;
-      X28 -= (f32x2){La14[0], La14[1]} * xj2;
-      X29 -= (f32x2){La14[2], La14[3]} * xj2;
-      X30 -= (f32x2){La15[0], La15[1]} * xj2;
-      X31 -= (f32x2){La15[2], La15[3]} * xj2;
     }
     __builtin_amdgcn_sched_barrier(0);
     La5 = *(const f32x4*)(Lt_s + 1516);
     La6 = *(const f32x4*)(Lt_s + 1520);
     La7 = *(const f32x4*)(Lt_s + 1524);
-    La8 = *(const f32x4*)(Lt_s + 1528);
-    La9 = *(const f32x4*)(Lt_s + 1532);
-    La10 = *(const f32x4*)(Lt_s + 1536);
-    La11 = *(const f32x4*)(Lt_s + 1540);
-    La12 = *(const f32x4*)(Lt_s + 1544);
-    La13 = *(const f32x4*)(Lt_s + 1548);
-    La14 = *(const f32x4*)(Lt_s + 1552);
-    La15 = *(const f32x4*)(Lt_s + 1556);
     __builtin_amdgcn_sched_barrier(0);
     { const float xj = X10[1]; const f32x2 xj2 = (f32x2){xj, xj};
       X11 -= (f32x2){Lb5[2], Lb5[3]} * xj2;
@@ -1556,34 +1038,10 @@
       X13 -= (f32x2){Lb6[2], Lb6[3]} * xj2;
       X14 -= (f32x2){Lb7[0], Lb7[1]} * xj2;
       X15 -= (f32x2){Lb7[2], Lb7[3]} * xj2;
-      X16 -= (f32x2){Lb8[0], Lb8[1]} * xj2;
-      X17 -= (f32x2){Lb8[2], Lb8[3]} * xj2;
-      X18 -= (f32x2){Lb9[0], Lb9[1]} * xj2;
-      X19 -= (f32x2){Lb9[2], Lb9[3]} * xj2;
-      X20 -= (f32x2){Lb10[0], Lb10[1]} * xj2;
-      X21 -= (f32x2){Lb10[2], Lb10[3]} * xj2;
-      X22 -= (f32x2){Lb11[0], Lb11[1]} * xj2;
-      X23 -= (f32x2){Lb11[2], Lb11[3]} * xj2;
-      X24 -= (f32x2){Lb12[0], Lb12[1]} * xj2;
-      X25 -= (f32x2){Lb12[2], Lb12[3]} * xj2;
-      X26 -= (f32x2){Lb13[0], Lb13[1]} * xj2;
-      X27 -= (f32x2){Lb13[2], Lb13[3]} * xj2;
-      X28 -= (f32x2){Lb14[0], Lb14[1]} * xj2;
-      X29 -= (f32x2){Lb14[2], Lb14[3]} * xj2;
-      X30 -= (f32x2){Lb15[0], Lb15[1]} * xj2;
-      X31 -= (f32x2){Lb15[2], Lb15[3]} * xj2;
     }
     __builtin_amdgcn_sched_barrier(0);
     Lb6 = *(const f32x4*)(Lt_s + 1588);
     Lb7 = *(const f32x4*)(Lt_s + 1592);
-    Lb8 = *(const f32x4*)(Lt_s + 1596);
-    Lb9 = *(const f32x4*)(Lt_s + 1600);
-    Lb10 = *(const f32x4*)(Lt_s + 1604);
-    Lb11 = *(const f32x4*)(Lt_s + 1608);
-    Lb12 = *(const f32x4*)(Lt_s + 1612);
-    Lb13 = *(const f32x4*)(Lt_s + 1616);
-    Lb14 = *(const f32x4*)(Lt_s + 1620);
-    Lb15 = *(const f32x4*)(Lt_s + 1624);
     __builtin_amdgcn_sched_barrier(0);
     { const float xj = X11[0]; const f32x2 xj2 = (f32x2){xj, xj};
       X11 -= (f32x2){La5[2], La5[3]} * xj2;
@@ -1591,278 +1049,113 @@
       X13 -= (f32x2){La6[2], La6[3]} * xj2;
       X14 -= (f32x2){La7[0], La7[1]} * xj2;
       X15 -= (f32x2){La7[2], La7[3]} * xj2;
-      X16 -= (f32x2){La8[0], La8[1]} * xj2;
-      X17 -= (f32x2){La8[2], La8[3]} * xj2;
-      X18 -= (f32x2){La9[0], La9[1]} * xj2;
-      X19 -= (f32x2){La9[2], La9[3]} * xj2;
-      X20 -= (f32x2){La10[0], La10[1]} * xj2;
-      X21 -= (f32x2){La10[2], La10[3]} * xj2;
-      X22 -= (f32x2){La11[0], La11[1]} * xj2;
-      X23 -= (f32x2){La11[2], La11[3]} * xj2;
-      X24 -= (f32x2){La12[0], La12[1]} * xj2;
-      X25 -= (f32x2){La12[2], La12[3]} * xj2;
-      X26 -= (f32x2){La13[0], La13[1]} * xj2;
-      X27 -= (f32x2){La13[2], La13[3]} * xj2;
-      X28 -= (f32x2){La14[0], La14[1]} * xj2;
-      X29 -= (f32x2){La14[2], La14[3]} * xj2;
-      X30 -= (f32x2){La15[0], La15[1]} * xj2;
-      X31 -= (f32x2){La15[2], La15[3]} * xj2;
     }
     __builtin_amdgcn_sched_barrier(0);
     La6 = *(const f32x4*)(Lt_s + 1656);
     La7 = *(const f32x4*)(Lt_s + 1660);
-    La8 = *(const f32x4*)(Lt_s + 1664);
-    La9 = *(const f32x4*)(Lt_s + 1668);
-    La10 = *(const f32x4*)(Lt_s + 1672);
-    La11 = *(const f32x4*)(Lt_s + 1676);
-    La12 = *(const f32x4*)(Lt_s + 1680);
-    La13 = *(const f32x4*)(Lt_s + 1684);
-    La14 = *(const f32x4*)(Lt_s + 1688);
-    La15 = *(const f32x4*)(Lt_s + 1692);
     __builtin_amdgcn_sched_barrier(0);
     { const float xj = X11[1]; const f32x2 xj2 = (f32x2){xj, xj};
       X12 -= (f32x2){Lb6[0], Lb6[1]} * xj2;
       X13 -= (f32x2){Lb6[2], Lb6[3]} * xj2;
       X14 -= (f32x2){Lb7[0], Lb7[1]} * xj2;
       X15 -= (f32x2){Lb7[2], Lb7[3]} * xj2;
-      X16 -= (f32x2){Lb8[0], Lb8[1]} * xj2;
-      X17 -= (f32x2){Lb8[2], Lb8[3]} * xj2;
-      X18 -= (f32x2){Lb9[0], Lb9[1]} * xj2;
-      X19 -= (f32x2){Lb9[2], Lb9[3]} * xj2;
-      X20 -= (f32x2){Lb10[0], Lb10[1]} * xj2;
-      X21 -= (f32x2){Lb10[2], Lb10[3]} * xj2;
-      X22 -= (f32x2){Lb11[0], Lb11[1]} * xj2;
-      X23 -= (f32x2){Lb11[2], Lb11[3]} * xj2;
-      X24 -= (f32x2){Lb12[0], Lb12[1]} * xj2;
-      X25 -= (f32x2){Lb12[2], Lb12[3]} * xj2;
-      X26 -= (f32x2){Lb13[0], Lb13[1]} * xj2;
-      X27 -= (f32x2){Lb13[2], Lb13[3]} * xj2;
-      X28 -= (f32x2){Lb14[0], Lb14[1]} * xj2;
-      X29 -= (f32x2){Lb14[2], Lb14[3]} * xj2;
-      X30 -= (f32x2){Lb15[0], Lb15[1]} * xj2;
-      X31 -= (f32x2){Lb15[2], Lb15[3]} * xj2;
     }
     __builtin_amdgcn_sched_barrier(0);
     Lb6 = *(const f32x4*)(Lt_s + 1724);
     Lb7 = *(const f32x4*)(Lt_s + 1728);
-    Lb8 = *(const f32x4*)(Lt_s + 1732);
-    Lb9 = *(const f32x4*)(Lt_s + 1736);
-    Lb10 = *(const f32x4*)(Lt_s + 1740);
-    Lb11 = *(const f32x4*)(Lt_s + 1744);
-    Lb12 = *(const f32x4*)(Lt_s + 1748);
-    Lb13 = *(const f32x4*)(Lt_s + 1752);
-    Lb14 = *(const f32x4*)(Lt_s + 1756);
-    Lb15 = *(const f32x4*)(Lt_s + 1760);
     __builtin_amdgcn_sched_barrier(0);
     { const float xj = X12[0]; const f32x2 xj2 = (f32x2){xj, xj};
       X12 -= (f32x2){La6[0], La6[1]} * xj2;
       X13 -= (f32x2){La6[2], La6[3]} * xj2;
       X14 -= (f32x2){La7[0], La7[1]} * xj2;
       X15 -= (f32x2){La7[2], La7[3]} * xj2;
-      X16 -= (f32x2){La8[0], La8[1]} * xj2;
-      X17 -= (f32x2){La8[2], La8[3]} * xj2;
-      X18 -= (f32x2){La9[0], La9[1]} * xj2;
-      X19 -= (f32x2){La9[2], La9[3]} * xj2;
-      X20 -= (f32x2){La10[0], La10[1]} * xj2;
-      X21 -= (f32x2){La10[2], La10[3]} * xj2;
-      X22 -= (f32x2){La11[0], La11[1]} * xj2;
-      X23 -= (f32x2){La11[2], La11[3]} * xj2;
-      X24 -= (f32x2){La12[0], La12[1]} * xj2;
-      X25 -= (f32x2){La12[2], La12[3]} * xj2;
-      X26 -= (f32x2){La13[0], La13[1]} * xj2;
-      X27 -= (f32x2){La13[2], La13[3]} * xj2;
-      X28 -= (f32x2){La14[0], La14[1]} * xj2;
-      X29 -= (f32x2){La14[2], La14[3]} * xj2;
-      X30 -= (f32x2){La15[0], La15[1]} * xj2;
-      X31 -= (f32x2){La15[2], La15[3]} * xj2;
     }
     __builtin_amdgcn_sched_barrier(0);
     La6 = *(const f32x4*)(Lt_s + 1792);
     La7 = *(const f32x4*)(Lt_s + 1796);
-    La8 = *(const f32x4*)(Lt_s + 1800);
-    La9 = *(const f32x4*)(Lt_s + 1804);
-    La10 = *(const f32x4*)(Lt_s + 1808);
-    La11 = *(const f32x4*)(Lt_s + 1812);
-    La12 = *(const f32x4*)(Lt_s + 1816);
-    La13 = *(const f32x4*)(Lt_s + 1820);
-    La14 = *(const f32x4*)(Lt_s + 1824);
-    La15 = *(const f32x4*)(Lt_s + 1828);
     __builtin_amdgcn_sched_barrier(0);
     { const float xj = X12[1]; const f32x2 xj2 = (f32x2){xj, xj};
       X13 -= (f32x2){Lb6[2], Lb6[3]} * xj2;
       X14 -= (f32x2){Lb7[0], Lb7[1]} * xj2;
       X15 -= (f32x2){Lb7[2], Lb7[3]} * xj2;
-      X16 -= (f32x2){Lb8[0], Lb8[1]} * xj2;
-      X17 -= (f32x2){Lb8[2], Lb8[3]} * xj2;
-      X18 -= (f32x2){Lb9[0], Lb9[1]} * xj2;
-      X19 -= (f32x2){Lb9[2], Lb9[3]} * xj2;
-      X20 -= (f32x2){Lb10[0], Lb10[1]} * xj2;
-      X21 -= (f32x2){Lb10[2], Lb10[3]} * xj2;
-      X22 -= (f32x2){Lb11[0], Lb11[1]} * xj2;
-      X23 -= (f32x2){Lb11[2], Lb11[3]} * xj2;
-      X24 -= (f32x2){Lb12[0], Lb12[1]} * xj2;
-      X25 -= (f32x2){Lb12[2], Lb12[3]} * xj2;
-      X26 -= (f32x2){Lb13[0], Lb13[1]} * xj2;
-      X27 -= (f32x2){Lb13[2], Lb13[3]} * xj2;
-      X28 -= (f32x2){Lb14[0], Lb14[1]} * xj2;
-      X29 -= (f32x2){Lb14[2], Lb14[3]} * xj2;
-      X30 -= (f32x2){Lb15[0], Lb15[1]} * xj2;
-      X31 -= (f32x2){Lb15[2], Lb15[3]} * xj2;
     }
     __builtin_amdgcn_sched_barrier(0);
     Lb7 = *(const f32x4*)(Lt_s + 1864);
-    Lb8 = *(const f32x4*)(Lt_s + 1868);
-    Lb9 = *(const f32x4*)(Lt_s + 1872);
-    Lb10 = *(const f32x4*)(Lt_s + 1876);
-    Lb11 = *(const f32x4*)(Lt_s + 1880);
-    Lb12 = *(const f32x4*)(Lt_s + 1884);
-    Lb13 = *(const f32x4*)(Lt_s + 1888);
-    Lb14 = *(const f32x4*)(Lt_s + 1892);
-    Lb15 = *(const f32x4*)(Lt_s + 1896);
     __builtin_amdgcn_sched_barrier(0);
     { const float xj = X13[0]; const f32x2 xj2 = (f32x2){xj, xj};
       X13 -= (f32x2){La6[2], La6[3]} * xj2;
       X14 -= (f32x2){La7[0], La7[1]} * xj2;
       X15 -= (f32x2){La7[2], La7[3]} * xj2;
-      X16 -= (f32x2){La8[0], La8[1]} * xj2;
-      X17 -= (f32x2){La8[2], La8[3]} * xj2;
-      X18 -= (f32x2){La9[0], La9[1]} * xj2;
-      X19 -= (f32x2){La9[2], La9[3]} * xj2;
-      X20 -= (f32x2){La10[0], La10[1]} * xj2;
-      X21 -= (f32x2){La10[2], La10[3]} * xj2;
-      X22 -= (f32x2){La11[0], La11[1]} * xj2;
-      X23 -= (f32x2){La11[2], La11[3]} * xj2;
-      X24 -= (f32x2){La12[0], La12[1]} * xj2;
-      X25 -= (f32x2){La12[2], La12[3]} * xj2;
-      X26 -= (f32x2){La13[0], La13[1]} * xj2;
-      X27 -= (f32x2){La13[2], La13[3]} * xj2;
-      X28 -= (f32x2){La14[0], La14[1]} * xj2;
-      X29 -= (f32x2){La14[2], La14[3]} * xj2;
-      X30 -= (f32x2){La15[0], La15[1]} * xj2;
-      X31 -= (f32x2){La15[2], La15[3]} * xj2;
     }
     __builtin_amdgcn_sched_barrier(0);
     La7 = *(const f32x4*)(Lt_s + 1932);
-    La8 = *(const f32x4*)(Lt_s + 1936);
-    La9 = *(const f32x4*)(Lt_s + 1940);
-    La10 = *(const f32x4*)(Lt_s + 1944);
-    La11 = *(const f32x4*)(Lt_s + 1948);
-    La12 = *(const f32x4*)(Lt_s + 1952);
-    La13 = *(const f32x4*)(Lt_s + 1956);
-    La14 = *(const f32x4*)(Lt_s + 1960);
-    La15 = *(const f32x4*)(Lt_s + 1964);
     __builtin_amdgcn_sched_barrier(0);
     { const float xj = X13[1]; const f32x2 xj2 = (f32x2){xj, xj};
       X14 -= (f32x2){Lb7[0], Lb7[1]} * xj2;
       X15 -= (f32x2){Lb7[2], Lb7[3]} * xj2;
-      X16 -= (f32x2){Lb8[0], Lb8[1]} * xj2;
-      X17 -= (f32x2){Lb8[2], Lb8[3]} * xj2;
-      X18 -= (f32x2){Lb9[0], Lb9[1]} * xj2;
-      X19 -= (f32x2){Lb9[2], Lb9[3]} * xj2;
-      X20 -= (f32x2){Lb10[0], Lb10[1]} * xj2;
-      X21 -= (f32x2){Lb10[2], Lb10[3]} * xj2;
-      X22 -= (f32x2){Lb11[0], Lb11[1]} * xj2;
-      X23 -= (f32x2){Lb11[2], Lb11[3]} * xj2;
-      X24 -= (f32x2){Lb12[0], Lb12[1]} * xj2;
-      X25 -= (f32x2){Lb12[2], Lb12[3]} * xj2;
-      X26 -= (f32x2){Lb13[0], Lb13[1]} * xj2;
-      X27 -= (f32x2){Lb13[2], Lb13[3]} * xj2;
-      X28 -= (f32x2){Lb14[0], Lb14[1]} * xj2;
-      X29 -= (f32x2){Lb14[2], Lb14[3]} * xj2;
-      X30 -= (f32x2){Lb15[0], Lb15[1]} * xj2;
-      X31 -= (f32x2){Lb15[2], Lb15[3]} * xj2;
     }
     __builtin_amdgcn_sched_barrier(0);
     Lb7 = *(const f32x4*)(Lt_s + 2000);
-    Lb8 = *(const f32x4*)(Lt_s + 2004);
-    Lb9 = *(const f32x4*)(Lt_s + 2008);
-    Lb10 = *(const f32x4*)(Lt_s + 2012);
-    Lb11 = *(const f32x4*)(Lt_s + 2016);
-    Lb12 = *(const f32x4*)(Lt_s + 2020);
-    Lb13 = *(const f32x4*)(Lt_s + 2024);
-    Lb14 = *(const f32x4*)(Lt_s + 2028);
-    Lb15 = *(const f32x4*)(Lt_s + 2032);
     __builtin_amdgcn_sched_barrier(0);
     { const float xj = X14[0]; const f32x2 xj2 = (f32x2){xj, xj};
       X14 -= (f32x2){La7[0], La7[1]} * xj2;
       X15 -= (f32x2){La7[2], La7[3]} * xj2;
-      X16 -= (f32x2){La8[0], La8[1]} * xj2;
-      X17 -= (f32x2){La8[2], La8[3]} * xj2;
-      X18 -= (f32x2){La9[0], La9[1]} * xj2;
-      X19 -= (f32x2){La9[2], La9[3]} * xj2;
-      X20 -= (f32x2){La10[0], La10[1]} * xj2;
-      X21 -= (f32x2){La10[2], La10[3]} * xj2;
-      X22 -= (f32x2){La11[0], La11[1]} * xj2;
-      X23 -= (f32x2){La11[2], La11[3]} * xj2;
-      X24 -= (f32x2){La12[0], La12[1]} * xj2;
-      X25 -= (f32x2){La12[2], La12[3]} * xj2;
-      X26 -= (f32x2){La13[0], La13[1]} * xj2;
-      X27 -= (f32x2){La13[2], La13[3]} * xj2;
-      X28 -= (f32x2){La14[0], La14[1]} * xj2;
-      X29 -= (f32x2){La14[2], La14[3]} * xj2;
-      X30 -= (f32x2){La15[0], La15[1]} * xj2;
-      X31 -= (f32x2){La15[2], La15[3]} * xj2;
     }
     __builtin_amdgcn_sched_barrier(0);
     La7 = *(const f32x4*)(Lt_s + 2068);
-    La8 = *(const f32x4*)(Lt_s + 2072);
-    La9 = *(const f32x4*)(Lt_s + 2076);
-    La10 = *(const f32x4*)(Lt_s + 2080);
-    La11 = *(const f32x4*)(Lt_s + 2084);
-    La12 = *(const f32x4*)(Lt_s + 2088);
-    La13 = *(const f32x4*)(Lt_s + 2092);
-    La14 = *(const f32x4*)(Lt_s + 2096);
-    La15 = *(const f32x4*)(Lt_s + 2100);
     __builtin_amdgcn_sched_barrier(0);
     { const float xj = X14[1]; const f32x2 xj2 = (f32x2){xj, xj};
       X15 -= (f32x2){Lb7[2], Lb7[3]} * xj2;
-      X16 -= (f32x2){Lb8[0], Lb8[1]} * xj2;
-      X17 -= (f32x2){Lb8[2], Lb8[3]} * xj2;
-      X18 -= (f32x2){Lb9[0], Lb9[1]} * xj2;
-      X19 -= (f32x2){Lb9[2], Lb9[3]} * xj2;
-      X20 -= (f32x2){Lb10[0], Lb10[1]} * xj2;
-      X21 -= (f32x2){Lb10[2], Lb10[3]} * xj2;
-      X22 -= (f32x2){Lb11[0], Lb11[1]} * xj2;
-      X23 -= (f32x2){Lb11[2], Lb11[3]} * xj2;
-      X24 -= (f32x2){Lb12[0], Lb12[1]} * xj2;
-      X25 -= (f32x2){Lb12[2], Lb12[3]} * xj2;
-      X26 -= (f32x2){Lb13[0], Lb13[1]} * xj2;
-      X27 -= (f32x2){Lb13[2], Lb13[3]} * xj2;
-      X28 -= (f32x2){Lb14[0], Lb14[1]} * xj2;
-      X29 -= (f32x2){Lb14[2], Lb14[3]} * xj2;
-      X30 -= (f32x2){Lb15[0], Lb15[1]} * xj2;
-      X31 -= (f32x2){Lb15[2], Lb15[3]} * xj2;
-    }
-    __builtin_amdgcn_sched_barrier(0);
-    Lb8 = *(const f32x4*)(Lt_s + 2140);
-    Lb9 = *(const f32x4*)(Lt_s + 2144);
-    Lb10 = *(const f32x4*)(Lt_s + 2148);
-    Lb11 = *(const f32x4*)(Lt_s + 2152);
-    Lb12 = *(const f32x4*)(Lt_s + 2156);
-    Lb13 = *(const f32x4*)(Lt_s + 2160);
-    Lb14 = *(const f32x4*)(Lt_s + 2164);
-    Lb15 = *(const f32x4*)(Lt_s + 2168);
+    }
+    __builtin_amdgcn_sched_barrier(0);
     __builtin_amdgcn_sched_barrier(0);
     { const float xj = X15[0]; const f32x2 xj2 = (f32x2){xj, xj};
       X15 -= (f32x2){La7[2], La7[3]} * xj2;
-      X16 -= (f32x2){La8[0], La8[1]} * xj2;
-      X17 -= (f32x2){La8[2], La8[3]} * xj2;
-      X18 -= (f32x2){La9[0], La9[1]} * xj2;
-      X19 -= (f32x2){La9[2], La9[3]} * xj2;
-      X20 -= (f32x2){La10[0], La10[1]} * xj2;
-      X21 -= (f32x2){La10[2], La10[3]} * xj2;
-      X22 -= (f32x2){La11[0], La11[1]} * xj2;
-      X23 -= (f32x2){La11[2], La11[3]} * xj2;
-      X24 -= (f32x2){La12[0], La12[1]} * xj2;
-      X25 -= (f32x2){La12[2], La12[3]} * xj2;
-      X26 -= (f32x2){La13[0], La13[1]} * xj2;
-      X27 -= (f32x2){La13[2], La13[3]} * xj2;
-      X28 -= (f32x2){La14[0], La14[1]} * xj2;
-      X29 -= (f32x2){La14[2], La14[3]} * xj2;
-      X30 -= (f32x2){La15[0], La15[1]} * xj2;
-      X31 -= (f32x2){La15[2], La15[3]} * xj2;
-    }
-    __builtin_amdgcn_sched_barrier(0);
+    }
+    __builtin_amdgcn_sched_barrier(0);
+    {
+        bf16_t* xr = XT_s + tid * 32;
+        { u32x4 o = {pack2(X0[0], X0[1]), pack2(X1[0], X1[1]), pack2(X2[0], X2[1]), pack2(X3[0], X3[1])}; *(u32x4*)(xr + 0) = o; }
+        { u32x4 o = {pack2(X4[0], X4[1]), pack2(X5[0], X5[1]), pack2(X6[0], X6[1]), pack2(X7[0], X7[1])}; *(u32x4*)(xr + 8) = o; }
+        { u32x4 o = {pack2(X8[0], X8[1]), pack2(X9[0], X9[1]), pack2(X10[0], X10[1]), pack2(X11[0], X11[1])}; *(u32x4*)(xr + 16) = o; }
+        { u32x4 o = {pack2(X12[0], X12[1]), pack2(X13[0], X13[1]), pack2(X14[0], X14[1]), pack2(X15[0], X15[1])}; *(u32x4*)(xr + 24) = o; }
+        bf16x8 lb0 = *(const bf16x8*)(Lb_s + (0 + l15) * 40 + quad * 8), lb1 = *(const bf16x8*)(Lb_s + (16 + l15) * 40 + quad * 8);
+        f32x4 d[4][2];
+#pragma unroll
+        for (int ct = 0; ct < 4; ++ct) {
+            const bf16x8 xt = *(const bf16x8*)(XT_s + (wv * 64 + ct * 16 + l15) * 32 + quad * 8);
+            d[ct][0] = mfma16(lb0, xt, (f32x4){0.f, 0.f, 0.f, 0.f}); d[ct][1] = mfma16(lb1, xt, (f32x4){0.f, 0.f, 0.f, 0.f});
+        }
+#pragma unroll
+        for (int ct = 0; ct < 4; ++ct)
+#pragma unroll
+            for (int it = 0; it < 2; ++it) { u32x2 o; o.x = pack2(d[ct][it][0], d[ct][it][1]); o.y = pack2(d[ct][it][2], d[ct][it][3]);
+                *(u32x2*)(XT_s + (wv * 64 + ct * 16 + l15) * 32 + it * 16 + quad * 4) = o; }
+        { const u32x4 u = *(const u32x4*)(xr + 0);
+          X16 -= (f32x2){lo16(u[0]), hi16(u[0])};
+          X17 -= (f32x2){lo16(u[1]), hi16(u[1])};
+          X18 -= (f32x2){lo16(u[2]), hi16(u[2])};
+          X19 -= (f32x2){lo16(u[3]), hi16(u[3])};
+        }
+        { const u32x4 u = *(const u32x4*)(xr + 8);
+          X20 -= (f32x2){lo16(u[0]), hi16(u[0])};
+          X21 -= (f32x2){lo16(u[1]), hi16(u[1])};
+          X22 -= (f32x2){lo16(u[2]), hi16(u[2])};
+          X23 -= (f32x2){lo16(u[3]), hi16(u[3])};
+        }
+        { const u32x4 u = *(const u32x4*)(xr + 16);
+          X24 -= (f32x2){lo16(u[0]), hi16(u[0])};
+          X25 -= (f32x2){lo16(u[1]), hi16(u[1])};
+          X26 -= (f32x2){lo16(u[2]), hi16(u[2])};
+          X27 -= (f32x2){lo16(u[3]), hi16(u[3])};
+        }
+        { const u32x4 u = *(const u32x4*)(xr + 24);
+          X28 -= (f32x2){lo16(u[0]), hi16(u[0])};
+          X29 -= (f32x2){lo16(u[1]), hi16(u[1])};
+          X30 -= (f32x2){lo16(u[2]), hi16(u[2])};
+          X31 -= (f32x2){lo16(u[3]), hi16(u[3])};
+        }
+    }
     La8 = *(const f32x4*)(Lt_s + 2208);
     La9 = *(const f32x4*)(Lt_s + 2212);
     La10 = *(const f32x4*)(Lt_s + 2216);
@@ -1871,26 +1164,6 @@
     La13 = *(const f32x4*)(Lt_s + 2228);
     La14 = *(const f32x4*)(Lt_s + 2232);
     La15 = *(const f32x4*)(Lt_s + 2236);
-    __builtin_amdgcn_sched_barrier(0);
-    { const float xj = X15[1]; const f32x2 xj2 = (f32x2){xj, xj};
-      X16 -= (f32x2){Lb8[0], Lb8[1]} * xj2;
-      X17 -= (f32x2){Lb8[2], Lb8[3]} * xj2;
-      X18 -= (f32x2){Lb9[0], Lb9[1]} * xj2;
-      X19 -= (f32x2){Lb9[2], Lb9[3]} * xj2;
-      X20 -= (f32x2){Lb10[0], Lb10[1]} * xj2;
-      X21 -= (f32x2){Lb10[2], Lb10[3]} * xj2;
-      X22 -= (f32x2){Lb11[0], Lb11[1]} * xj2;
-      X23 -= (f32x2){Lb11[2], Lb11[3]} * xj2;
-      X24 -= (f32x2){Lb12[0], Lb12[1]} * xj2;
-      X25 -= (f32x2){Lb12[2], Lb12[3]} * xj2;
-      X26 -= (f32x2){Lb13[0], Lb13[1]} * xj2;
-      X27 -= (f32x2){Lb13[2], Lb13[3]} * xj2;
-      X28 -= (f32x2){Lb14[0], Lb14[1]} * xj2;
-      X29 -= (f32x2){Lb14[2], Lb14[3]} * xj2;
-      X30 -= (f32x2){Lb15[0], Lb15[1]} * xj2;
-      X31 -= (f32x2){Lb15[2], Lb15[3]} * xj2;
-    }
-    __builtin_amdgcn_sched_barrier(0);
     Lb8 = *(const f32x4*)(Lt_s + 2276);
     Lb9 = *(const f32x4*)(Lt_s + 2280);
     Lb10 = *(const f32x4*)(Lt_s + 2284);
@@ -2483,6 +1756,8 @@
     float* eG_s = G_s + 128;
     float* bw_s = G_s + 192;
     float* cw_s = G_s + 256;
+    bf16_t* XT_s = k_s;
+    bf16_t* Lb_s = (bf16_t*)(smem + 140288);
     const int tid = get_tid(), lane = tid & 63, wv = tid >> 6, l15 = lane & 15, quad = lane >> 4;
     const float Aneg = -expf(p.in[I_DNALOG][(l * 2 + dir) * 4 + hh]);
     const float dtb = p.in[I_DNDT][(l * 2 + dir) * 4 + hh];
@@ -2604,10 +1879,14 @@
                     qk_s[i * 72 + jj] = f2bf(qq[j] * dec);
                 }
                 *(f32x4*)(L_s + jj * 68 + wv * 16 + quad * 4) = lv;
+                if (wv >= 2 && nt < 2) {
+#pragma unroll
+                    for (int j = 0; j < 4; ++j) Lb_s[(wv * 16 - 32 + quad * 4 + j) * 40 + jj] = f2bf(lv[j]);
+                }
             }
         }
         __syncthreads();
-        dn_solve(L_s, tid < 128 ? (k_s + tid) : (v_s + (tid - 128)), tid < 128 ? bw_s : beta_s, tid < 128 ? -1.f : 1.f, tid < 128 ? (w_s + tid) : (u_s + (tid - 128)));
+        dn_solve(L_s, tid < 128 ? (k_s + tid) : (v_s + (tid - 128)), tid < 128 ? bw_s : beta_s, tid < 128 ? -1.f : 1.f, tid < 128 ? (w_s + tid) : (u_s + (tid - 128)), XT_s, Lb_s, tid, wv, l15, quad);
         __syncthreads();
         {
             f32x4 vn[8], o1[8];
```

Measured after the change: 7.200 ms. No clear change (-0.5%).
